# Kernel tuning notes

Hardware: AMD Instinct MI355X
Metric: run time of the kernel (lower is better)

The kernel has to match this reference:

```python
"""One inference step of a 4-layer hybrid decoder trunk (Mamba-2 SSD / Griffin RG-LRU interleaved,
squared-ReLU MLP channel mixer, sandwich RMSNorm, 16 Hymba-style meta tokens).

Inputs:
  x_prompt        (BATCH, SEQ, D_MODEL)       new prompt sequences (meta tokens prepended internally)
  x_sample        (DEC_BATCH, DEC_SEQ, D_MODEL) new tokens of running sequences at positions PAST_LEN..
  state_ssd_conv  (N_SSD_LAYERS, DEC_BATCH, CONV_WIDTH-1, SSD_CONV_DIM)  last 3 pre-conv x/B/C rows
  state_ssd_h     (N_SSD_LAYERS, DEC_BATCH, SSD_HEADS, SSD_HEAD_DIM, SSD_STATE)  SSD recurrent state
  state_lru_conv  (N_LRU_LAYERS, DEC_BATCH, CONV_WIDTH-1, D_RNN)  last 3 pre-conv recurrent-branch rows
  state_lru_h     (N_LRU_LAYERS, DEC_BATCH, D_RNN)  RG-LRU hidden state
  followed by meta tokens and all weights.
Output tuple:
  (y_prompt (BATCH, SEQ, D_MODEL), y_sample (DEC_BATCH, DEC_SEQ, D_MODEL),
   prompt_ssd_conv (N_SSD_LAYERS, BATCH, 3, SSD_CONV_DIM), prompt_ssd_h (N_SSD_LAYERS, BATCH, H, P, N),
   prompt_lru_conv (N_LRU_LAYERS, BATCH, 3, D_RNN), prompt_lru_h (N_LRU_LAYERS, BATCH, D_RNN),
   sample_ssd_conv, sample_ssd_h, sample_lru_conv, sample_lru_h  (same layouts, leading dim DEC_BATCH))
"""
import math
import jax, jax.numpy as jnp
from jax import lax

D_MODEL = 1024
BATCH = 8
SEQ = 2048
DEPTH = 4
DEC_BATCH = 128
DEC_SEQ = 1

N_META = 16
N_MIXERS = 2
N_SSD_LAYERS = (DEPTH + 1) // 2
N_LRU_LAYERS = DEPTH // 2
CONV_WIDTH = 4
EPS = 1e-6
SSD_EXPAND = 2
D_INNER = SSD_EXPAND * D_MODEL
SSD_HEAD_DIM = 64
SSD_HEADS = D_INNER // SSD_HEAD_DIM
SSD_GROUPS = 8
SSD_HPG = SSD_HEADS // SSD_GROUPS
SSD_STATE = 128
SSD_CHUNK = 128
SSD_CONV_DIM = D_INNER + 2 * SSD_GROUPS * SSD_STATE
SSD_IN_DIM = D_INNER + SSD_CONV_DIM + SSD_HEADS
D_RNN = D_MODEL
LRU_BLOCKS = 8
LRU_BLOCK_W = D_RNN // LRU_BLOCKS
LRU_C = 8.0
D_FF = 4 * D_MODEL


def rms_norm(x, g):
    xf = x.astype(jnp.float32)
    y = xf * lax.rsqrt(jnp.mean(xf * xf, axis=-1, keepdims=True) + EPS)
    return (y * g.astype(jnp.float32)).astype(x.dtype)


def causal_conv(x, prev, w, b):
    L = x.shape[1]
    xp = jnp.concatenate([prev.astype(x.dtype), x], axis=1)
    out = b + sum(xp[:, k:k + L] * w[k] for k in range(CONV_WIDTH))
    return out, xp[:, -(CONV_WIDTH - 1):]


def segsum_exp(cs):
    Q = cs.shape[-1]
    diff = cs[..., :, None] - cs[..., None, :]
    mask = jnp.tril(jnp.ones((Q, Q), dtype=bool))
    return jnp.where(mask, jnp.exp(jnp.where(mask, diff, 0.0)), 0.0)


def ssd_chunked(xdt, a, Bm, Cm, h0, chunk):
    b, l = xdt.shape[:2]
    nc = l // chunk
    f32 = jnp.float32
    x = xdt.astype(f32).reshape(b, nc, chunk, SSD_GROUPS, SSD_HPG, SSD_HEAD_DIM)
    Bc = Bm.astype(f32).reshape(b, nc, chunk, SSD_GROUPS, SSD_STATE)
    Cc = Cm.astype(f32).reshape(b, nc, chunk, SSD_GROUPS, SSD_STATE)
    ac = a.astype(f32).reshape(b, nc, chunk, SSD_GROUPS, SSD_HPG)
    cs = jnp.cumsum(ac, axis=2)
    Lmat = segsum_exp(jnp.moveaxis(cs, 2, -1))
    cb = jnp.einsum("bclgn,bcsgn->bcgls", Cc, Bc)
    scores = cb[:, :, :, None] * Lmat
    y_diag = jnp.einsum("bcgrls,bcsgrp->bclgrp", scores, x)
    decay_to_end = jnp.exp(cs[:, :, -1:] - cs)
    chunk_states = jnp.einsum("bcsgn,bcsgrp->bcgrpn", Bc, x * decay_to_end[..., None])
    chunk_decay = jnp.exp(cs[:, :, -1])

    def step(h, inp):
        dec, st = inp
        return h * dec[..., None, None] + st, h

    h_init = h0.astype(f32).reshape(b, SSD_GROUPS, SSD_HPG, SSD_HEAD_DIM, SSD_STATE)
    h_final, h_prev = lax.scan(step, h_init, (jnp.moveaxis(chunk_decay, 1, 0), jnp.moveaxis(chunk_states, 1, 0)))
    h_prev = jnp.moveaxis(h_prev, 0, 1)
    y_off = jnp.einsum("bclgn,bcgrpn->bclgrp", Cc, h_prev) * jnp.exp(cs)[..., None]
    y = (y_diag + y_off).reshape(b, l, SSD_HEADS, SSD_HEAD_DIM)
    return y, h_final.reshape(b, SSD_HEADS, SSD_HEAD_DIM, SSD_STATE).astype(h0.dtype)


def ssd_mixer(u, conv_prev, h0, w_in, conv_w, conv_b, dt_bias, a_log, d_skip, norm_g, w_out, n_lead, chunk):
    b, l, _ = u.shape
    proj = u @ w_in
    z = proj[..., :D_INNER]
    xbc = proj[..., D_INNER:D_INNER + SSD_CONV_DIM]
    dt = proj[..., D_INNER + SSD_CONV_DIM:]
    xbc, conv_new = causal_conv(xbc, conv_prev, conv_w, conv_b)
    xbc = jax.nn.silu(xbc)
    xs = xbc[..., :D_INNER].reshape(b, l, SSD_HEADS, SSD_HEAD_DIM)
    Bm = xbc[..., D_INNER:D_INNER + SSD_GROUPS * SSD_STATE].reshape(b, l, SSD_GROUPS, SSD_STATE)
    Cm = xbc[..., D_INNER + SSD_GROUPS * SSD_STATE:].reshape(b, l, SSD_GROUPS, SSD_STATE)
    dt = jax.nn.softplus(dt.astype(jnp.float32) + dt_bias.astype(jnp.float32))
    a = dt * (-jnp.exp(a_log.astype(jnp.float32)))
    xdt = xs.astype(jnp.float32) * dt[..., None]
    if n_lead > 0:
        y1, h = ssd_chunked(xdt[:, :n_lead], a[:, :n_lead], Bm[:, :n_lead], Cm[:, :n_lead], h0, n_lead)
        y2, h = ssd_chunked(xdt[:, n_lead:], a[:, n_lead:], Bm[:, n_lead:], Cm[:, n_lead:], h, chunk)
        y = jnp.concatenate([y1, y2], axis=1)
    else:
        y, h = ssd_chunked(xdt, a, Bm, Cm, h0, chunk)
    y = y + xs.astype(jnp.float32) * d_skip.astype(jnp.float32)[:, None]
    y = y.reshape(b, l, D_INNER) * jax.nn.silu(z.astype(jnp.float32))
    yg = y.reshape(b, l, SSD_GROUPS, D_INNER // SSD_GROUPS)
    yg = yg * lax.rsqrt(jnp.mean(yg * yg, axis=-1, keepdims=True) + EPS)
    y = yg.reshape(b, l, D_INNER) * norm_g.astype(jnp.float32)
    return y.astype(u.dtype) @ w_out, conv_new, h


def rglru_mixer(u, conv_prev, h0, w_in, b_in, conv_w, conv_b, w_a, b_a, w_x, b_x, lam, w_out, b_out):
    b, l, _ = u.shape
    proj = u @ w_in + b_in
    gate = jax.nn.gelu(proj[..., :D_RNN], approximate=True)
    xr, conv_new = causal_conv(proj[..., D_RNN:], conv_prev, conv_w, conv_b)
    xb = xr.reshape(b, l, LRU_BLOCKS, LRU_BLOCK_W)
    r = jax.nn.sigmoid((jnp.einsum("blkc,kcd->blkd", xb, w_a).reshape(b, l, D_RNN) + b_a).astype(jnp.float32))
    i = jax.nn.sigmoid((jnp.einsum("blkc,kcd->blkd", xb, w_x).reshape(b, l, D_RNN) + b_x).astype(jnp.float32))
    log_a = -LRU_C * r * jax.nn.softplus(-lam.astype(jnp.float32))
    a = jnp.exp(log_a)
    mult = jnp.sqrt(-jnp.expm1(2.0 * log_a))
    bterm = mult * i * xr.astype(jnp.float32)
    bterm = bterm.at[:, 0].add(a[:, 0] * h0.astype(jnp.float32))

    def combine(c1, c2):
        a1, b1 = c1
        a2, b2 = c2
        return a1 * a2, a2 * b1 + b2

    _, h = lax.associative_scan(combine, (a, bterm), axis=1)
    y = (h * gate.astype(jnp.float32)).astype(u.dtype)
    return y @ w_out + b_out, conv_new, h[:, -1].astype(h0.dtype)


def sq_relu_mlp(x, w1, w2):
    h = jax.nn.relu(x @ w1)
    return (h * h) @ w2


def trunk(x, ssd_conv, ssd_h, lru_conv, lru_h, n_lead, chunk, p):
    n_ssd_conv, n_ssd_h, n_lru_conv, n_lru_h = [], [], [], []
    for i in range(DEPTH):
        h = rms_norm(x, p["norm_mix_pre"][i])
        j = i // N_MIXERS
        if i % N_MIXERS == 0:
            m, c_new, s_new = ssd_mixer(h, ssd_conv[j], ssd_h[j], p["ssd_w_in"][j], p["ssd_conv_w"][j],
                                        p["ssd_conv_b"][j], p["ssd_dt_bias"][j], p["ssd_a_log"][j],
                                        p["ssd_d"][j], p["ssd_norm"][j], p["ssd_w_out"][j], n_lead, chunk)
            n_ssd_conv.append(c_new)
            n_ssd_h.append(s_new)
        else:
            m, c_new, s_new = rglru_mixer(h, lru_conv[j], lru_h[j], p["lru_w_in"][j], p["lru_b_in"][j],
                                          p["lru_conv_w"][j], p["lru_conv_b"][j], p["lru_w_a"][j],
                                          p["lru_b_a"][j], p["lru_w_x"][j], p["lru_b_x"][j],
                                          p["lru_lambda"][j], p["lru_w_out"][j], p["lru_b_out"][j])
            n_lru_conv.append(c_new)
            n_lru_h.append(s_new)
        x = x + rms_norm(m, p["norm_mix_post"][i])
        h = rms_norm(x, p["norm_ffn_pre"][i])
        x = x + rms_norm(sq_relu_mlp(h, p["ffn_w1"][i], p["ffn_w2"][i]), p["norm_ffn_post"][i])
    return x, jnp.stack(n_ssd_conv), jnp.stack(n_ssd_h), jnp.stack(n_lru_conv), jnp.stack(n_lru_h)


def setup_inputs(seed: int = 0) -> dict:
    key = jax.random.key(seed)
    ks = jax.random.split(key, 40)
    nrm = jax.random.normal
    NA, NB = N_SSD_LAYERS, N_LRU_LAYERS
    dt0 = jnp.exp(jax.random.uniform(ks[10], (NA, SSD_HEADS), minval=math.log(1e-3), maxval=math.log(1e-1)))
    a_pow = jax.random.uniform(ks[20], (NB, D_RNN), minval=0.9, maxval=0.999)
    s = a_pow ** (1.0 / LRU_C)
    return {
        "x_prompt": nrm(ks[0], (BATCH, SEQ, D_MODEL), jnp.float32),
        "x_sample": nrm(ks[1], (DEC_BATCH, DEC_SEQ, D_MODEL), jnp.float32),
        "state_ssd_conv": nrm(ks[2], (NA, DEC_BATCH, CONV_WIDTH - 1, SSD_CONV_DIM), jnp.float32),
        "state_ssd_h": 0.1 * nrm(ks[3], (NA, DEC_BATCH, SSD_HEADS, SSD_HEAD_DIM, SSD_STATE), jnp.float32),
        "state_lru_conv": nrm(ks[4], (NB, DEC_BATCH, CONV_WIDTH - 1, D_RNN), jnp.float32),
        "state_lru_h": 0.5 * nrm(ks[5], (NB, DEC_BATCH, D_RNN), jnp.float32),
        "meta_tokens": nrm(ks[6], (N_META, D_MODEL), jnp.float32),
        "norm_mix_pre": 1.0 + 0.05 * nrm(ks[30], (DEPTH, D_MODEL), jnp.float32),
        "norm_mix_post": 1.0 + 0.05 * nrm(ks[31], (DEPTH, D_MODEL), jnp.float32),
        "norm_ffn_pre": 1.0 + 0.05 * nrm(ks[32], (DEPTH, D_MODEL), jnp.float32),
        "norm_ffn_post": 1.0 + 0.05 * nrm(ks[33], (DEPTH, D_MODEL), jnp.float32),
        "ssd_w_in": nrm(ks[7], (NA, D_MODEL, SSD_IN_DIM), jnp.float32) * D_MODEL ** -0.5,
        "ssd_conv_w": nrm(ks[8], (NA, CONV_WIDTH, SSD_CONV_DIM), jnp.float32) * CONV_WIDTH ** -0.5,
        "ssd_conv_b": 0.02 * nrm(ks[9], (NA, SSD_CONV_DIM), jnp.float32),
        "ssd_dt_bias": dt0 + jnp.log(-jnp.expm1(-dt0)),
        "ssd_a_log": jnp.log(jax.random.uniform(ks[11], (NA, SSD_HEADS), minval=1.0, maxval=16.0)),
        "ssd_d": 1.0 + 0.1 * nrm(ks[12], (NA, SSD_HEADS), jnp.float32),
        "ssd_norm": 1.0 + 0.05 * nrm(ks[13], (NA, D_INNER), jnp.float32),
        "ssd_w_out": nrm(ks[14], (NA, D_INNER, D_MODEL), jnp.float32) * D_INNER ** -0.5,
        "lru_w_in": nrm(ks[15], (NB, D_MODEL, 2 * D_RNN), jnp.float32) * D_MODEL ** -0.5,
        "lru_b_in": 0.02 * nrm(ks[16], (NB, 2 * D_RNN), jnp.float32),
        "lru_conv_w": nrm(ks[17], (NB, CONV_WIDTH, D_RNN), jnp.float32) * CONV_WIDTH ** -0.5,
        "lru_conv_b": 0.02 * nrm(ks[18], (NB, D_RNN), jnp.float32),
        "lru_w_a": nrm(ks[19], (NB, LRU_BLOCKS, LRU_BLOCK_W, LRU_BLOCK_W), jnp.float32) * LRU_BLOCK_W ** -0.5,
        "lru_b_a": 0.02 * nrm(ks[21], (NB, D_RNN), jnp.float32),
        "lru_w_x": nrm(ks[22], (NB, LRU_BLOCKS, LRU_BLOCK_W, LRU_BLOCK_W), jnp.float32) * LRU_BLOCK_W ** -0.5,
        "lru_b_x": 0.02 * nrm(ks[23], (NB, D_RNN), jnp.float32),
        "lru_lambda": jnp.log(s / (1.0 - s)),
        "lru_w_out": nrm(ks[24], (NB, D_RNN, D_MODEL), jnp.float32) * D_RNN ** -0.5,
        "lru_b_out": 0.02 * nrm(ks[25], (NB, D_MODEL), jnp.float32),
        "ffn_w1": nrm(ks[26], (DEPTH, D_MODEL, D_FF), jnp.float32) * D_MODEL ** -0.5,
        "ffn_w2": nrm(ks[27], (DEPTH, D_FF, D_MODEL), jnp.float32) * D_FF ** -0.5,
    }


def reference(x_prompt, x_sample, state_ssd_conv, state_ssd_h, state_lru_conv, state_lru_h, meta_tokens,
              norm_mix_pre, norm_mix_post, norm_ffn_pre, norm_ffn_post,
              ssd_w_in, ssd_conv_w, ssd_conv_b, ssd_dt_bias, ssd_a_log, ssd_d, ssd_norm, ssd_w_out,
              lru_w_in, lru_b_in, lru_conv_w, lru_conv_b, lru_w_a, lru_b_a, lru_w_x, lru_b_x, lru_lambda,
              lru_w_out, lru_b_out, ffn_w1, ffn_w2):
    p = dict(norm_mix_pre=norm_mix_pre, norm_mix_post=norm_mix_post, norm_ffn_pre=norm_ffn_pre,
             norm_ffn_post=norm_ffn_post, ssd_w_in=ssd_w_in, ssd_conv_w=ssd_conv_w, ssd_conv_b=ssd_conv_b,
             ssd_dt_bias=ssd_dt_bias, ssd_a_log=ssd_a_log, ssd_d=ssd_d, ssd_norm=ssd_norm, ssd_w_out=ssd_w_out,
             lru_w_in=lru_w_in, lru_b_in=lru_b_in, lru_conv_w=lru_conv_w, lru_conv_b=lru_conv_b,
             lru_w_a=lru_w_a, lru_b_a=lru_b_a, lru_w_x=lru_w_x, lru_b_x=lru_b_x, lru_lambda=lru_lambda,
             lru_w_out=lru_w_out, lru_b_out=lru_b_out, ffn_w1=ffn_w1, ffn_w2=ffn_w2)
    dt = x_prompt.dtype
    meta = jnp.broadcast_to(meta_tokens.astype(dt)[None], (BATCH, N_META, D_MODEL))
    xp = jnp.concatenate([meta, x_prompt], axis=1)
    z_ssd_conv = jnp.zeros((N_SSD_LAYERS, BATCH, CONV_WIDTH - 1, SSD_CONV_DIM), dt)
    z_ssd_h = jnp.zeros((N_SSD_LAYERS, BATCH, SSD_HEADS, SSD_HEAD_DIM, SSD_STATE), dt)
    z_lru_conv = jnp.zeros((N_LRU_LAYERS, BATCH, CONV_WIDTH - 1, D_RNN), dt)
    z_lru_h = jnp.zeros((N_LRU_LAYERS, BATCH, D_RNN), dt)
    yp, p_ssd_conv, p_ssd_h, p_lru_conv, p_lru_h = trunk(xp, z_ssd_conv, z_ssd_h, z_lru_conv, z_lru_h,
                                                         N_META, SSD_CHUNK, p)
    y_prompt = yp[:, N_META:]
    y_sample, s_ssd_conv, s_ssd_h, s_lru_conv, s_lru_h = trunk(x_sample, state_ssd_conv, state_ssd_h,
                                                               state_lru_conv, state_lru_h, 0, DEC_SEQ, p)
    return (y_prompt, y_sample, p_ssd_conv, p_ssd_h, p_lru_conv, p_lru_h,
            s_ssd_conv, s_ssd_h, s_lru_conv, s_lru_h)
```

## Files before the change

kernel.hip:

```cpp
#include <hip/hip_runtime.h>
#include <hip/hip_cooperative_groups.h>
#include <cstdio>
#include <cstdint>
namespace cg = cooperative_groups;

constexpr int DM = 1024, NB = 8, SEQ = 2048, NMETA = 16, LP = SEQ + NMETA  , NS = 128;
constexpr int TP = NB * LP  , T = TP + NS  ;
constexpr int DI = 2048, HD = 64, NH = 32, NG = 8, NST = 128, CONVD = 4096, INDIM = 6176, DFF = 4096, DR = 1024;
constexpr int ZXW = 6144;
constexpr int NPAD_SSD = 6400;
constexpr int NSEQ = NB + NS;
constexpr float EPS = 1e-6f;

constexpr size_t O_YP = 0, O_YS = O_YP + (size_t)NB * SEQ * DM, O_PSC = O_YS + (size_t)NS * DM, O_PSH = O_PSC + (size_t)2 * NB * 3 * CONVD,
                 O_PLC = O_PSH + (size_t)2 * NB * NH * HD * NST, O_PLH = O_PLC + (size_t)2 * NB * 3 * DR, O_SSC = O_PLH + (size_t)2 * NB * DR,
                 O_SSH = O_SSC + (size_t)2 * NS * 3 * CONVD, O_SLC = O_SSH + (size_t)2 * NS * NH * HD * NST, O_SLH = O_SLC + (size_t)2 * NS * 3 * DR,
                 O_END = O_SLH + (size_t)2 * NS * DR;

enum { I_XP = 0, I_XS, I_SSC, I_SSH, I_SLC, I_SLH, I_META, I_NMPRE, I_NMPOST, I_NFPRE, I_NFPOST, I_SWIN, I_SCW, I_SCB, I_SDTB, I_SALOG, I_SD, I_SNORM, I_SWOUT,
       I_LWIN, I_LBIN, I_LCW, I_LCB, I_LWA, I_LBA, I_LWX, I_LBX, I_LLAM, I_LWOUT, I_LBOUT, I_W1, I_W2, N_IN };

#ifndef SUBREP
#define SUBREP 0
#endif
typedef unsigned short bf16;

constexpr size_t MiB = 1u << 20;
constexpr size_t WS_CTL = 0, CTL_ZERO_BYTES = 32768;
constexpr size_t WS_LCF = 512 * 1024;
constexpr size_t WE_SIN = 0, WE_SOUT = WE_SIN + (size_t)NPAD_SSD * DM, WE_SEND = WE_SOUT + (size_t)DM * DI;
constexpr size_t WE_LIN = 0, WE_LAX = WE_LIN + (size_t)2048 * DM, WE_LOUT = WE_LAX + (size_t)8 * 256 * 128, WE_LEND = WE_LOUT + (size_t)DM * DR;
constexpr size_t WE_F1 = 0, WE_F2 = WE_F1 + (size_t)DFF * DM, WE_FEND = WE_F2 + (size_t)DM * DFF;
constexpr size_t WE_SSD0 = 0, WE_LRU0 = WE_SSD0 + 2 * WE_SEND, WE_FFN0 = WE_LRU0 + 2 * WE_LEND, WE_TOTAL = WE_FFN0 + 4 * WE_FEND;
constexpr size_t WS_W = 1 * MiB;
constexpr size_t WS_X = 121 * MiB;
constexpr size_t WS_XB = WS_X + 65 * MiB;
constexpr size_t WS_RS = WS_XB + 33 * MiB;
constexpr size_t WS_M = WS_RS + 1 * MiB;
constexpr size_t WS_ZX = WS_M + 65 * MiB;
constexpr size_t WS_DT = WS_ZX + 195 * MiB;
constexpr size_t WS_YN = WS_DT + 3 * MiB;
constexpr size_t WS_SCR = WS_YN + 65 * MiB;
constexpr size_t WS_END = WS_SCR + 400 * MiB;
static_assert(WE_TOTAL * 2 <= 120 * MiB, "weight region");
static_assert(WS_END <= 1024 * MiB, "d_ws map");

#define GAS __attribute__((address_space(1)))
#define LAS __attribute__((address_space(3)))
typedef unsigned v4u __attribute__((ext_vector_type(4)));
typedef unsigned v2u __attribute__((ext_vector_type(2)));
typedef float v4f __attribute__((ext_vector_type(4)));
typedef float v2f __attribute__((ext_vector_type(2)));
#define LDS_WAIT() asm volatile("s_waitcnt lgkmcnt(0)" ::: "memory")
#define VM_WAIT() asm volatile("s_waitcnt vmcnt(0)" ::: "memory")

__device__ __forceinline__ float silu_f(float x) { return x * __builtin_amdgcn_rcpf(1.f + __expf(-x)); }
__device__ __forceinline__ float sigmoid_f(float x) { return __builtin_amdgcn_rcpf(1.f + __expf(-x)); }
__device__ __forceinline__ float neg_expm1_f(float x) { const float p = x * (1.f + x * (0.5f + x * (0.16666667f + x * (0.041666668f + x * (0.0083333338f + x * 0.0013888889f)))));
    return x > -0.35f ? -p : 1.f - __expf(x); }
__device__ __forceinline__ float softplus_f(float x) { return fmaxf(x, 0.f) + log1pf(__expf(-fabsf(x))); }
__device__ __forceinline__ float one_minus_exp2x(float x, float e) { const float t = 2.f * x;
    const float p = t * (1.f + t * (0.5f + t * (0.16666667f + t * (0.041666668f + t * (0.0083333338f + t * 0.0013888889f)))));
    return t > -0.35f ? -p : 1.f - e * e; }
__device__ __forceinline__ void lru_gate2(v2f ga, v2f gx, float bav, float bxv, float cfac, v2f xr, v2f& av, v2f& bt, v2f& la) {
    const v2f ta = ga + bav, tx = gx + bxv;
    v2f ea, ex; ea.x = __expf(-ta.x); ea.y = __expf(-ta.y); ex.x = __expf(-tx.x); ex.y = __expf(-tx.y);
    ea = ea + 1.0f; ex = ex + 1.0f;
    v2f rg, ig; rg.x = __builtin_amdgcn_rcpf(ea.x); rg.y = __builtin_amdgcn_rcpf(ea.y); ig.x = __builtin_amdgcn_rcpf(ex.x); ig.y = __builtin_amdgcn_rcpf(ex.y);
    la = rg * (-cfac);
    av.x = __expf(la.x); av.y = __expf(la.y);
    const v2f t = la * 2.0f;
    const v2f p = t * (1.0f + t * (0.5f + t * (0.16666667f + t * (0.041666668f + t * (0.0083333338f + t * 0.0013888889f)))));
    const v2f q = 1.0f - av * av;
    v2f om; om.x = t.x > -0.35f ? -p.x : q.x; om.y = t.y > -0.35f ? -p.y : q.y;
    v2f mu; mu.x = __builtin_amdgcn_sqrtf(om.x); mu.y = __builtin_amdgcn_sqrtf(om.y);
    bt = mu * ig * xr;
}
__device__ __forceinline__ float gelu_tanh_f(float x) { const float u = 0.7978845608028654f * (x + 0.044715f * x * x * x); return x * __builtin_amdgcn_rcpf(1.f + __expf(-2.f * u)); }
__device__ __forceinline__ float dpp_add(float v, float w) { return v + w; }
#define WS_DPP(v, ctrl, rmask) ((v) + __builtin_bit_cast(float, __builtin_amdgcn_update_dpp(0, __builtin_bit_cast(int, (v)), (ctrl), (rmask), 0xf, true)))
__device__ __forceinline__ float wave_sum(float v) {
    v = WS_DPP(v, 0xB1, 0xf);
    v = WS_DPP(v, 0x4E, 0xf);
    v = WS_DPP(v, 0x141, 0xf);
    v = WS_DPP(v, 0x140, 0xf);
    v = WS_DPP(v, 0x142, 0xa);
    v = WS_DPP(v, 0x143, 0xc);
    return __builtin_bit_cast(float, __builtin_amdgcn_readlane(__builtin_bit_cast(int, v), 63));
}
__device__ __forceinline__ float xor32_f(float x, int lane) { const unsigned u = __builtin_bit_cast(unsigned, x); const auto r = __builtin_amdgcn_permlane32_swap(u, u, false, false);
    return __builtin_bit_cast(float, lane < 32 ? r[1] : r[0]); }
__device__ __forceinline__ float xor16_f(float x, int lane) { const unsigned u = __builtin_bit_cast(unsigned, x); const auto r = __builtin_amdgcn_permlane16_swap(u, u, false, false);
    return __builtin_bit_cast(float, (lane & 16) ? r[0] : r[1]); }
typedef __bf16 bf16x2_hw __attribute__((ext_vector_type(2)));
__device__ __forceinline__ unsigned pk2(float lo, float hi) { const v2f v = {lo, hi}; return __builtin_bit_cast(unsigned, __builtin_convertvector(v, bf16x2_hw)); }
__device__ __forceinline__ unsigned f2bf(float f) { return pk2(f, 0.f) & 0xffffu; }
__device__ __forceinline__ float bf2f(bf16 b) { return __builtin_bit_cast(float, (unsigned)b << 16); }
__device__ __forceinline__ float bflo(unsigned w) { return __builtin_bit_cast(float, w << 16); }
__device__ __forceinline__ float bfhi(unsigned w) { return __builtin_bit_cast(float, w & 0xffff0000u); }
__device__ __forceinline__ int seq_row0(int q) { return q < NB ? q * LP : TP + (q - NB); }
__device__ __forceinline__ int seq_len(int q) { return q < NB ? LP : 1; }

namespace pg8 {
#define PG8_LAS __attribute__((address_space(3)))
typedef unsigned short bf16_t;
typedef short bf16x8 __attribute__((ext_vector_type(8)));
typedef float f32x4 __attribute__((ext_vector_type(4)));
typedef unsigned u32x4 __attribute__((ext_vector_type(4)));
constexpr int BM = 256, BK = 64, HALF = 128, HTB = HALF * BK * 2  , STAGE_BYTES = 8 * HTB, NXCD = 8, WGM = 4;

__host__ __device__ __forceinline__ int lds_byte(int r, int c) { const int st = (r >> 4) * 2 + (c >> 5), rr = r & 15, cc = c & 31, ob = rr * 64 + cc * 2; return st * 1024 + (ob ^ (((ob >> 9) & 1) << 5)); }
__host__ __device__ __forceinline__ void stage_rc(int b, int& R, int& C) { const int st = b / 1024, sb = b % 1024, swz = sb ^ (((sb >> 9) & 1) << 5); R = (st >> 1) * 16 + swz / 64; C = (st & 1) * 32 + (swz % 64) / 2; }
__host__ __device__ __forceinline__ int perm32(int rho) { const int n = rho >> 4, i = rho & 15; return 8 * (i >> 2) + 4 * n + (i & 3); }

struct Unit { int pm, pn; };
struct Gemm { const bf16_t* A; const bf16_t* Bt; int M, N, K; };

struct StaticOrder {
    int nM, nN, nwg, G, c;
    __host__ __device__ void init(int M, int N, int G_, int c_) { nM = M / BM; nN = N / BM; nwg = nM * nN; G = G_; c = c_; }
    __host__ __device__ bool next(int i, Unit& u) const {
        const long L = (long)i * G + c; if (L >= nwg) return false;
        int wgid = (int)L; { const int q = nwg / NXCD, r = nwg % NXCD, xcd = wgid % NXCD, off = wgid / NXCD; wgid = (xcd < r ? xcd * (q + 1) : r * (q + 1) + (xcd - r) * q) + off; }
        const int nig = WGM * nN, gid = wgid / nig, fm = gid * WGM, gsz = (nM - fm) < WGM ? (nM - fm) : WGM;
        u.pm = fm + ((wgid % nig) % gsz); u.pn = (wgid % nig) / gsz; return true;
    }
    __device__ __forceinline__ void a_ready(const Unit&) const {}
    __device__ __forceinline__ void done(const Unit&) const {}
};
__device__ __forceinline__ unsigned cvt_pk_bf16(float lo, float hi) { return ::pk2(lo, hi); }

template <class Epi, class Sched, bool ALIGN_EPI = false, bool SP2 = false>
__device__ __forceinline__ void gemm_phase(PG8_LAS unsigned char* lds, const Gemm g, const Sched& S, const Epi& E) {
    int tid_ = threadIdx.x; asm volatile("" : "+v"(tid_));
    const int tid = tid_, wid = __builtin_amdgcn_readfirstlane(tid >> 6), lane = tid & 63, wr = wid >> 2, wc = wid & 3, fr = lane & 15, fq = lane >> 4;
    const int K = g.K, nt = K / BK;
    unsigned voffA[2], voffB[2];
#pragma unroll
    for (int i = 0; i < 2; ++i) { int R, C; stage_rc(tid * 16 + i * 8192, R, C); const int Rb = Epi::PERM ? ((R & ~31) + perm32(R & 31)) : R;
        voffA[i] = (unsigned)(R * K + C) * 2u; voffB[i] = (unsigned)(Rb * K + C) * 2u; }
    const size_t kstep = (size_t)(BK * 2);
    const size_t hstep = (size_t)HALF * K * 2;
    const size_t tstep = 2 * hstep;
    const unsigned ldsw = (unsigned)wid * 1024u;
    const int aoff = lds_byte(wr * 64 + fr, fq * 8), boff = lds_byte(wc * 32 + fr, fq * 8);
#define PG8_SA(b, h) (((b) * 2 + (h)) * HTB)
#define PG8_SB(b, h) ((4 + (b) * 2 + (h)) * HTB)
#define PG8_STAGE(bufoff, gbase, voff) do { _Pragma("unroll") for (int _i = 0; _i < 2; ++_i) \
        __builtin_amdgcn_global_load_lds((const unsigned*)((const char*)(gbase) + (voff)[_i]), (PG8_LAS unsigned*)(lds + (bufoff) + ldsw + _i * 8192), 16, 0, 0); } while (0)
#define PG8_LDA(dst, b, h) do { _Pragma("unroll") for (int m = 0; m < 4; ++m) _Pragma("unroll") for (int k = 0; k < 2; ++k) dst[m][k] = *(const PG8_LAS bf16x8*)(lds + PG8_SA(b, h) + aoff + m * 2048 + k * 1024); } while (0)
#define PG8_LDB(dst, b, h) do { _Pragma("unroll") for (int n = 0; n < 2; ++n) _Pragma("unroll") for (int k = 0; k < 2; ++k) dst[n][k] = *(const PG8_LAS bf16x8*)(lds + PG8_SB(b, h) + boff + n * 2048 + k * 1024); } while (0)
#define PG8_MMA(ai, bj, At, Bt) do { __builtin_amdgcn_s_setprio(1); _Pragma("unroll") for (int m = 0; m < 4; ++m) _Pragma("unroll") for (int n = 0; n < 2; ++n) _Pragma("unroll") for (int k = 0; k < 2; ++k) \
        acc[ai][bj][m][n] = __builtin_amdgcn_mfma_f32_16x16x32_bf16(Bt[n][k], At[m][k], acc[ai][bj][m][n], 0, 0, 0); __builtin_amdgcn_s_setprio(0); } while (0)
#define PG8_WAIT_V(n) asm volatile("s_waitcnt vmcnt(" #n ")" ::: "memory")
#define PG8_WAIT_L(n) asm volatile("s_waitcnt lgkmcnt(" #n ")" ::: "memory")
#define PG8_BAR __builtin_amdgcn_s_barrier()
#define PG8_SCHED __builtin_amdgcn_sched_barrier(0)
    Unit cur, nxt; int ui = 0;
    if (!S.next(0, cur)) return;
    f32x4 acc[2][2][4][2];
#pragma unroll
    for (int a = 0; a < 2; ++a)
#pragma unroll
        for (int b = 0; b < 2; ++b)
#pragma unroll
            for (int m = 0; m < 4; ++m)
#pragma unroll
                for (int n = 0; n < 2; ++n) acc[a][b][m][n] = (f32x4){0.f, 0.f, 0.f, 0.f};
    bf16x8 At[4][2], B0[2][2], B1[2][2];
    const char* cA = (const char*)g.A + (size_t)cur.pm * tstep; const char* cB = (const char*)g.Bt + (size_t)cur.pn * tstep;
    S.a_ready(cur);
    if constexpr (SP2) {
        PG8_STAGE(PG8_SB(0, 0), cB, voffB); PG8_STAGE(PG8_SB(0, 1), cB + hstep, voffB); PG8_STAGE(PG8_SA(0, 0), cA, voffA); PG8_STAGE(PG8_SA(0, 1), cA + hstep, voffA);
        if (wr == 1) PG8_BAR;
        PG8_WAIT_V(2); PG8_BAR;
        PG8_STAGE(PG8_SB(1, 0), cB + kstep, voffB); PG8_STAGE(PG8_SA(1, 0), cA + kstep, voffA); PG8_STAGE(PG8_SB(1, 1), cB + hstep + kstep, voffB);
        PG8_WAIT_V(6); PG8_BAR;
    } else {
        PG8_STAGE(PG8_SB(0, 0), cB, voffB); PG8_STAGE(PG8_SA(0, 0), cA, voffA); PG8_STAGE(PG8_SB(0, 1), cB + hstep, voffB); PG8_STAGE(PG8_SA(0, 1), cA + hstep, voffA);
        if (wr == 1) PG8_BAR;
        PG8_WAIT_V(4); PG8_BAR;
        PG8_STAGE(PG8_SB(1, 0), cB + kstep, voffB); PG8_STAGE(PG8_SA(1, 0), cA + kstep, voffA); PG8_STAGE(PG8_SB(1, 1), cB + hstep + kstep, voffB);
        PG8_WAIT_V(6); PG8_BAR;
    }
    for (;;) {
        const bool has_next = S.next(ui + 1, nxt);
        const char* nA = has_next ? (const char*)g.A + (size_t)nxt.pm * tstep : cA; const char* nB = has_next ? (const char*)g.Bt + (size_t)nxt.pn * tstep : cB;
        for (int t = 0; t < nt; t += 2) {
            const bool last = (t == nt - 2);
            const char* a1 = cA + (size_t)(t + 1) * kstep;
            const char* a2 = last ? nA : cA + (size_t)(t + 2) * kstep; const char* b2 = last ? nB : cB + (size_t)(t + 2) * kstep;
            const char* a3 = a2 + kstep; const char* b3 = b2 + kstep;
            if (last && has_next) S.a_ready(nxt);
            if constexpr (SP2) {
            PG8_LDB(B0, 0, 0); PG8_LDB(B1, 0, 1); PG8_SCHED; PG8_LDA(At, 0, 0); PG8_STAGE(PG8_SA(1, 1), a1 + hstep, voffA);
            PG8_WAIT_V(8); PG8_WAIT_L(0); PG8_BAR; PG8_MMA(0, 0, At, B0); PG8_MMA(0, 1, At, B1); PG8_BAR; PG8_SCHED;
            PG8_LDA(At, 0, 1); PG8_STAGE(PG8_SB(0, 0), b2, voffB); PG8_STAGE(PG8_SB(0, 1), b2 + hstep, voffB); PG8_STAGE(PG8_SA(0, 0), a2, voffA);
            PG8_WAIT_V(8); PG8_WAIT_L(0); PG8_BAR; PG8_MMA(1, 0, At, B0); PG8_MMA(1, 1, At, B1); PG8_BAR; PG8_SCHED;
            PG8_LDB(B0, 1, 0); PG8_LDB(B1, 1, 1); PG8_SCHED; PG8_LDA(At, 1, 0); PG8_STAGE(PG8_SA(0, 1), a2 + hstep, voffA);
            PG8_WAIT_V(8); PG8_WAIT_L(0); PG8_BAR; PG8_MMA(0, 0, At, B0); PG8_MMA(0, 1, At, B1); PG8_BAR; PG8_SCHED;
            PG8_LDA(At, 1, 1); PG8_STAGE(PG8_SB(1, 0), b3, voffB); PG8_STAGE(PG8_SB(1, 1), b3 + hstep, voffB); PG8_STAGE(PG8_SA(1, 0), a3, voffA);
            PG8_WAIT_V(8); PG8_WAIT_L(0); PG8_BAR; PG8_MMA(1, 0, At, B0); PG8_MMA(1, 1, At, B1); PG8_BAR; PG8_SCHED;
            } else {
            PG8_LDB(B0, 0, 0); PG8_SCHED; PG8_LDA(At, 0, 0); PG8_STAGE(PG8_SA(1, 1), a1 + hstep, voffA);
            PG8_WAIT_L(8); PG8_BAR; PG8_WAIT_L(0); PG8_MMA(0, 0, At, B0); PG8_BAR; PG8_SCHED;
            PG8_LDB(B1, 0, 1); PG8_STAGE(PG8_SB(0, 0), b2, voffB);
            PG8_BAR; PG8_WAIT_L(0); PG8_MMA(0, 1, At, B1); PG8_BAR;
            PG8_LDA(At, 0, 1); PG8_STAGE(PG8_SA(0, 0), a2, voffA);
            PG8_BAR; PG8_WAIT_L(0); PG8_MMA(1, 0, At, B0); PG8_BAR; PG8_SCHED;
            PG8_STAGE(PG8_SB(0, 1), b2 + hstep, voffB);
            PG8_WAIT_V(6); PG8_BAR; PG8_MMA(1, 1, At, B1); PG8_BAR;
            PG8_LDB(B0, 1, 0); PG8_SCHED; PG8_LDA(At, 1, 0); PG8_STAGE(PG8_SA(0, 1), a2 + hstep, voffA);
            PG8_WAIT_L(8); PG8_BAR; PG8_WAIT_L(0); PG8_MMA(0, 0, At, B0); PG8_BAR; PG8_SCHED;
            PG8_LDB(B1, 1, 1); PG8_STAGE(PG8_SB(1, 0), b3, voffB);
            PG8_BAR; PG8_WAIT_L(0); PG8_MMA(0, 1, At, B1); PG8_BAR;
            PG8_LDA(At, 1, 1); PG8_STAGE(PG8_SA(1, 0), a3, voffA);
            PG8_BAR; PG8_WAIT_L(0); PG8_MMA(1, 0, At, B0); PG8_BAR; PG8_SCHED;
            PG8_STAGE(PG8_SB(1, 1), b3 + hstep, voffB);
            PG8_WAIT_V(6); PG8_BAR; PG8_MMA(1, 1, At, B1); PG8_BAR;
            }
        }
        if constexpr (ALIGN_EPI) { if (wr == 0) PG8_BAR; }
        if constexpr (!Epi::AFTER_DRAIN) { E(acc, cur, wr, wc, fr, fq); if (SUBREP & 2048) asm volatile("s_waitcnt vmcnt(0)" ::: "memory"); if (SUBREP & 1024) { asm volatile("" ::: "memory"); E(acc, cur, wr, wc, fr, fq); } S.done(cur); }
        if (!has_next) break;
#pragma unroll
        for (int a = 0; a < 2; ++a)
#pragma unroll
            for (int b = 0; b < 2; ++b)
#pragma unroll
                for (int m = 0; m < 4; ++m)
#pragma unroll
                    for (int n = 0; n < 2; ++n) acc[a][b][m][n] = (f32x4){0.f, 0.f, 0.f, 0.f};
        cur = nxt; cA = nA; cB = nB; ++ui;
        if constexpr (ALIGN_EPI) { if (wr == 1) PG8_BAR; }
    }
    PG8_WAIT_V(0);
    if constexpr (!ALIGN_EPI) { if (wr == 0) PG8_BAR; }
    PG8_BAR;
    if constexpr (Epi::AFTER_DRAIN) { E.fused(acc, cur, wr, wc, fr, fq, lds, wid, lane); S.done(cur); }
#undef PG8_SA
#undef PG8_SB
#undef PG8_STAGE
#undef PG8_LDA
#undef PG8_LDB
#undef PG8_MMA
#undef PG8_WAIT_V
#undef PG8_WAIT_L
#undef PG8_BAR
#undef PG8_SCHED
}
}

namespace pg8 {
#define EPI_STORE16(p, v) (*(u32x4*)(p) = (v))
struct EpiSsdIn {
    static constexpr bool PERM = true, AFTER_DRAIN = false;
    bf16_t* ZX; float* DT; const float* rs;
    __device__ __forceinline__ void elem(int r, int c, float v) const { if (c < ZXW) ZX[(size_t)r * ZXW + c] = (bf16_t)f2bf(v); else DT[(size_t)r * 32 + (c - ZXW)] = v; }
    __device__ __forceinline__ void operator()(const f32x4 (&acc)[2][2][4][2], const Unit& u, int wr, int wc, int fr, int fq) const {
        const int row0 = u.pm * BM + wr * 64 + fr;
        if (u.pn < 24) {
            const int col0 = u.pn * BM + wc * 32 + 8 * fq;
#pragma unroll
            for (int ai = 0; ai < 2; ++ai)
#pragma unroll
                for (int m = 0; m < 4; ++m) { const int r = row0 + ai * HALF + m * 16; bf16_t* rowp = ZX + (size_t)r * ZXW + col0;
#pragma unroll
                    for (int bj = 0; bj < 2; ++bj) { const f32x4 v0 = acc[ai][bj][m][0], v1 = acc[ai][bj][m][1];
                        u32x4 w; w.x = cvt_pk_bf16(v0[0], v0[1]); w.y = cvt_pk_bf16(v0[2], v0[3]); w.z = cvt_pk_bf16(v1[0], v1[1]); w.w = cvt_pk_bf16(v1[2], v1[3]);
                        EPI_STORE16(rowp + bj * HALF, w); } }
        } else if (wc == 0) {
#pragma unroll
            for (int ai = 0; ai < 2; ++ai)
#pragma unroll
                for (int m = 0; m < 4; ++m) { const int r = row0 + ai * HALF + m * 16; float* p = DT + (size_t)r * 32 + 8 * fq;
                    *(f32x4*)p = acc[ai][0][m][0]; *(f32x4*)(p + 4) = acc[ai][0][m][1]; }
        }
    }
};
struct EpiLruIn {
    static constexpr bool PERM = true, AFTER_DRAIN = false;
    bf16_t* G; bf16_t* XRAW; const float* rs; const float* bias;
    __device__ __forceinline__ void elem(int r, int c, float v) const { v = v + bias[c]; if (c < DR) G[(size_t)r * DR + c] = (bf16_t)f2bf(gelu_tanh_f(v)); else XRAW[(size_t)r * DR + (c - DR)] = (bf16_t)f2bf(v); }
    __device__ __forceinline__ void operator()(const f32x4 (&acc)[2][2][4][2], const Unit& u, int wr, int wc, int fr, int fq) const {
        const int row0 = u.pm * BM + wr * 64 + fr, bcol0 = u.pn * BM + wc * 32 + 8 * fq; const bool gate = u.pn < 4;
        bf16_t* base = gate ? G : XRAW; const int col0 = (gate ? bcol0 : bcol0 - DR);
        f32x4 bv[2][2];
#pragma unroll
        for (int bj = 0; bj < 2; ++bj)
#pragma unroll
            for (int n = 0; n < 2; ++n) bv[bj][n] = *(const f32x4*)(bias + bcol0 + bj * HALF + 4 * n);
#pragma unroll
        for (int ai = 0; ai < 2; ++ai)
#pragma unroll
            for (int m = 0; m < 4; ++m) { const int r = row0 + ai * HALF + m * 16; bf16_t* rowp = base + (size_t)r * DR + col0;
#pragma unroll
                for (int bj = 0; bj < 2; ++bj) { f32x4 v0 = acc[ai][bj][m][0] + bv[bj][0], v1 = acc[ai][bj][m][1] + bv[bj][1];
                    if (gate) {
#pragma unroll
                        for (int j = 0; j < 4; ++j) { v0[j] = gelu_tanh_f(v0[j]); v1[j] = gelu_tanh_f(v1[j]); } }
                    u32x4 w; w.x = cvt_pk_bf16(v0[0], v0[1]); w.y = cvt_pk_bf16(v0[2], v0[3]); w.z = cvt_pk_bf16(v1[0], v1[1]); w.w = cvt_pk_bf16(v1[2], v1[3]);
                    EPI_STORE16(rowp + bj * HALF, w); } }
    }
};
struct EpiFfn1 {
    static constexpr bool PERM = true, AFTER_DRAIN = false;
    bf16_t* H1; const float* rs;
    __device__ __forceinline__ void elem(int r, int c, float v) const { v = fmaxf(v, 0.f); H1[(size_t)r * DFF + c] = (bf16_t)f2bf(v * v); }
    __device__ __forceinline__ void operator()(const f32x4 (&acc)[2][2][4][2], const Unit& u, int wr, int wc, int fr, int fq) const {
        const int row0 = u.pm * BM + wr * 64 + fr, col0 = u.pn * BM + wc * 32 + 8 * fq;
#pragma unroll
        for (int ai = 0; ai < 2; ++ai)
#pragma unroll
            for (int m = 0; m < 4; ++m) { const int r = row0 + ai * HALF + m * 16; bf16_t* rowp = H1 + (size_t)r * DFF + col0;
#pragma unroll
                for (int bj = 0; bj < 2; ++bj) { f32x4 v0 = acc[ai][bj][m][0], v1 = acc[ai][bj][m][1];
#pragma unroll
                    for (int j = 0; j < 4; ++j) { v0[j] = fmaxf(v0[j], 0.f); v0[j] *= v0[j]; v1[j] = fmaxf(v1[j], 0.f); v1[j] *= v1[j]; }
                    u32x4 w; w.x = cvt_pk_bf16(v0[0], v0[1]); w.y = cvt_pk_bf16(v0[2], v0[3]); w.z = cvt_pk_bf16(v1[0], v1[1]); w.w = cvt_pk_bf16(v1[2], v1[3]);
                    EPI_STORE16(rowp + bj * HALF, w); } }
    }
};
struct EpiM {
    static constexpr bool PERM = true, AFTER_DRAIN = false;
    bf16_t* C; const float* bias;
    __device__ __forceinline__ void elem(int r, int c, float v) const { C[(size_t)r * DM + c] = (bf16_t)f2bf(v + (bias ? bias[c] : 0.f)); }
    __device__ __forceinline__ void operator()(const f32x4 (&acc)[2][2][4][2], const Unit& u, int wr, int wc, int fr, int fq) const {
        const int row0 = u.pm * BM + wr * 64 + fr, col0 = u.pn * BM + wc * 32 + 8 * fq;
        f32x4 bv[2][2];
#pragma unroll
        for (int bj = 0; bj < 2; ++bj)
#pragma unroll
            for (int n = 0; n < 2; ++n) bv[bj][n] = bias ? *(const f32x4*)(bias + col0 + bj * HALF + 4 * n) : (f32x4){0.f, 0.f, 0.f, 0.f};
#pragma unroll
        for (int ai = 0; ai < 2; ++ai)
#pragma unroll
            for (int m = 0; m < 4; ++m) { bf16_t* rowp = C + (size_t)(row0 + ai * HALF + m * 16) * DM + col0;
#pragma unroll
                for (int bj = 0; bj < 2; ++bj) { const f32x4 v0 = acc[ai][bj][m][0] + bv[bj][0], v1 = acc[ai][bj][m][1] + bv[bj][1];
                    u32x4 w; w.x = cvt_pk_bf16(v0[0], v0[1]); w.y = cvt_pk_bf16(v0[2], v0[3]); w.z = cvt_pk_bf16(v1[0], v1[1]); w.w = cvt_pk_bf16(v1[2], v1[3]);
                    EPI_STORE16(rowp + bj * HALF, w); } }
    }
};
}

constexpr int NWAVES = 8, NTHR = 512;
constexpr int RING_BYTES = 131072, LDS_BYTES = 153600;
constexpr int LDS_MISC_OFF = 152576;
constexpr int CW_BAR = 4096;
#ifndef TOUCH_W
#define TOUCH_W 0
#endif
#ifndef REP_MASK
#define REP_MASK 0
#endif
constexpr int PL = 9, NPH = 1 + 4 * PL;

struct Args { const float* in[N_IN]; float* out; unsigned char* ws; int ph_lo, ph_hi; };
__device__ __forceinline__ const float* arg_in(int k) {
    const auto ka = __builtin_amdgcn_kernarg_segment_ptr();
    unsigned long long p;
    asm volatile("s_load_dwordx2 %0, %1, %2\n\ts_waitcnt lgkmcnt(0)" : "=s"(p) : "s"(ka), "s"(k * 8) : "memory");
    return (const float*)p;
}

constexpr int TP_PITCH = 68, TP_WAVE_BYTES = 64 * TP_PITCH * 4;
__device__ __forceinline__ void p0_transpose_item(const float* W, int ldw, int N, int nblk, bf16* WT, int ldt, int row_off, const float* scale, LAS float* scr, int item, int lane) {
    const int kb = item / nblk, nb = item % nblk, k0 = 64 * kb, n0 = 64 * nb, c4 = 4 * (lane & 15), rq = lane >> 4;
    v4f v[16];
#pragma unroll
    for (int i = 0; i < 16; ++i) v[i] = (n0 + c4 < N) ? *(const GAS v4f*)(W + (size_t)(k0 + 4 * i + rq) * ldw + n0 + c4) : (v4f){0.f, 0.f, 0.f, 0.f};
#pragma unroll
    for (int i = 0; i < 16; ++i) { const float sc = scale ? scale[k0 + 4 * i + rq] : 1.f; *(LAS v4f*)(scr + (4 * i + rq) * TP_PITCH + c4) = v[i] * sc; }
    LDS_WAIT(); asm volatile("" ::: "memory");
    const int c = lane & 7;
#pragma unroll
    for (int jj = 0; jj < 8; ++jj) { const int n = (lane >> 3) + 8 * jj; const LAS float* sp = scr + (8 * c) * TP_PITCH + n;
        v4u o; o.x = pk2(sp[0 * TP_PITCH], sp[1 * TP_PITCH]); o.y = pk2(sp[2 * TP_PITCH], sp[3 * TP_PITCH]); o.z = pk2(sp[4 * TP_PITCH], sp[5 * TP_PITCH]); o.w = pk2(sp[6 * TP_PITCH], sp[7 * TP_PITCH]);
        if (n0 + n < N) *(GAS v4u*)(WT + (size_t)(row_off + n0 + n) * ldt + k0 + 8 * c) = o; }
    LDS_WAIT(); asm volatile("" ::: "memory");
}
constexpr int IT_SIN = (DM / 64) * ((INDIM + 63) / 64), IT_SOUT = (DI / 64) * (DM / 64), IT_LIN = (DM / 64) * (2048 / 64), IT_LAX = 8 * 2 * 4, IT_LOUT = (DR / 64) * (DM / 64),
              IT_F1 = (DM / 64) * (DFF / 64), IT_F2 = (DFF / 64) * (DM / 64), IT_PAIR = IT_SIN + IT_SOUT + IT_LIN + IT_LAX + IT_LOUT + 2 * (IT_F1 + IT_F2);

__device__ __forceinline__ void p0_prologue(const Args& a, LAS unsigned char* lds, int gw, int NGW, int wave, int lane) {
    bf16* WB = (bf16*)(a.ws + WS_W);
    LAS float* scr = (LAS float*)(lds + wave * TP_WAVE_BYTES);
    for (int it = gw; it < 2 * IT_PAIR; it += NGW) {
        const int j = it / IT_PAIR; int r = it % IT_PAIR;
        bf16* ws_ssd = WB + WE_SSD0 + (size_t)j * WE_SEND; bf16* ws_lru = WB + WE_LRU0 + (size_t)j * WE_LEND;
        if (r < IT_SIN) { p0_transpose_item(arg_in(I_SWIN) + (size_t)j * DM * INDIM, INDIM, INDIM, (INDIM + 63) / 64, ws_ssd + WE_SIN, DM, 0, arg_in(I_NMPRE) + (size_t)(2 * j) * DM, scr, r, lane); continue; } r -= IT_SIN;
        if (r < IT_SOUT) { p0_transpose_item(arg_in(I_SWOUT) + (size_t)j * DI * DM, DM, DM, DM / 64, ws_ssd + WE_SOUT, DI, 0, arg_in(I_SNORM) + (size_t)j * DI, scr, r, lane); continue; } r -= IT_SOUT;
        if (r < IT_LIN) { p0_transpose_item(arg_in(I_LWIN) + (size_t)j * DM * 2048, 2048, 2048, 2048 / 64, ws_lru + WE_LIN, DM, 0, arg_in(I_NMPRE) + (size_t)(2 * j + 1) * DM, scr, r, lane); continue; } r -= IT_LIN;
        if (r < IT_LAX) { const int blk = r >> 3, mat = (r >> 2) & 1, sub = r & 3;
            p0_transpose_item(arg_in(mat ? I_LWX : I_LWA) + ((size_t)j * 8 + blk) * 128 * 128, 128, 128, 2, ws_lru + WE_LAX + (size_t)blk * 256 * 128, 128, mat * 128, nullptr, scr, sub, lane); continue; } r -= IT_LAX;
        if (r < IT_LOUT) { p0_transpose_item(arg_in(I_LWOUT) + (size_t)j * DR * DM, DM, DM, DM / 64, ws_lru + WE_LOUT, DR, 0, nullptr, scr, r, lane); continue; } r -= IT_LOUT;
        const int f = r / (IT_F1 + IT_F2), i = 2 * j + f; r -= f * (IT_F1 + IT_F2);
        bf16* ws_ffn = WB + WE_FFN0 + (size_t)i * WE_FEND;
        if (r < IT_F1) { p0_transpose_item(arg_in(I_W1) + (size_t)i * DM * DFF, DFF, DFF, DFF / 64, ws_ffn + WE_F1, DM, 0, arg_in(I_NFPRE) + (size_t)i * DM, scr, r, lane); continue; } r -= IT_F1;
        p0_transpose_item(arg_in(I_W2) + (size_t)i * DFF * DM, DM, DM, DM / 64, ws_ffn + WE_F2, DFF, 0, nullptr, scr, r, lane);
    }
    for (int idx = gw * 64 + lane; idx < 2 * (NPAD_SSD - INDIM) * DM / 8; idx += NGW * 64) { const int j = idx / ((NPAD_SSD - INDIM) * DM / 8), o = idx % ((NPAD_SSD - INDIM) * DM / 8);
        ((GAS v4u*)(WB + WE_SSD0 + (size_t)j * WE_SEND + WE_SIN + (size_t)INDIM * DM))[o] = (v4u){0u, 0u, 0u, 0u}; }
    for (int idx = gw * 64 + lane; idx < 2 * DR; idx += NGW * 64) ((float*)(a.ws + WS_LCF))[idx] = 8.0f * softplus_f(-arg_in(I_LLAM)[idx]);
    float* X = (float*)(a.ws + WS_X); bf16* XB = (bf16*)(a.ws + WS_XB); float* RS = (float*)(a.ws + WS_RS);
    for (int r = gw; r < T; r += NGW) {
        const float* src;
        if (r < TP) { const int b = r / LP, t = r % LP; src = t < NMETA ? arg_in(I_META) + (size_t)t * DM : arg_in(I_XP) + ((size_t)b * SEQ + (t - NMETA)) * DM; }
        else src = arg_in(I_XS) + (size_t)(r - TP) * DM;
        v4f v[4]; float s = 0.f;
#pragma unroll
        for (int j = 0; j < 4; ++j) { v[j] = ((const GAS v4f*)src)[lane + 64 * j]; s += (v[j].x * v[j].x + v[j].y * v[j].y) + (v[j].z * v[j].z + v[j].w * v[j].w); }
        const float msx = wave_sum(s) * (1.f / DM) + EPS, rsx = rsqrtf(msx);
        if (lane == 0) RS[r] = sqrtf(msx);
#pragma unroll
        for (int j = 0; j < 4; ++j) {
            ((GAS v2u*)(XB + (size_t)r * DM))[lane + 64 * j] = (v2u){pk2(v[j].x * rsx, v[j].y * rsx), pk2(v[j].z * rsx, v[j].w * rsx)}; }
    }
}
__device__ __forceinline__ void resid_phase(const Args& a, const float* g, bool last, int gw, int NGW, int lane) {
    bf16* XB = (bf16*)(a.ws + WS_XB); float* RS = (float*)(a.ws + WS_RS); const bf16* Mb = (const bf16*)(a.ws + WS_M);
    v4f gg[4];
#pragma unroll
    for (int j = 0; j < 4; ++j) gg[j] = ((const GAS v4f*)g)[lane + 64 * j];
    v2u mwn[4], xwn[4]; float invn = 0.f;
    if (gw < T) { invn = RS[gw];
#pragma unroll
        for (int j = 0; j < 4; ++j) { mwn[j] = ((const GAS v2u*)(Mb + (size_t)gw * DM))[lane + 64 * j]; xwn[j] = ((const GAS v2u*)(XB + (size_t)gw * DM))[lane + 64 * j]; } }
    for (int r = gw; r < T; r += NGW) {
        v4f m[4], x[4]; float s = 0.f; const float inv = invn;
#pragma unroll
        for (int j = 0; j < 4; ++j) { m[j] = (v4f){bflo(mwn[j].x), bfhi(mwn[j].x), bflo(mwn[j].y), bfhi(mwn[j].y)};
            x[j] = (v4f){bflo(xwn[j].x), bfhi(xwn[j].x), bflo(xwn[j].y), bfhi(xwn[j].y)} * inv;
            s += (m[j].x * m[j].x + m[j].y * m[j].y) + (m[j].z * m[j].z + m[j].w * m[j].w); }
        if (r + NGW < T) { invn = RS[r + NGW];
#pragma unroll
            for (int j = 0; j < 4; ++j) { mwn[j] = ((const GAS v2u*)(Mb + (size_t)(r + NGW) * DM))[lane + 64 * j]; xwn[j] = ((const GAS v2u*)(XB + (size_t)(r + NGW) * DM))[lane + 64 * j]; } }
        const float rm = rsqrtf(wave_sum(s) * (1.f / DM) + EPS); float s2 = 0.f;
#pragma unroll
        for (int j = 0; j < 4; ++j) { x[j] = x[j] + m[j] * rm * gg[j]; s2 += (x[j].x * x[j].x + x[j].y * x[j].y) + (x[j].z * x[j].z + x[j].w * x[j].w); }
        s2 = wave_sum(s2);
        if (!last) {
            const float msx = s2 * (1.f / DM) + EPS, rsx = rsqrtf(msx);
            if (lane == 0) RS[r] = sqrtf(msx);
#pragma unroll
            for (int j = 0; j < 4; ++j) ((GAS v2u*)(XB + (size_t)r * DM))[lane + 64 * j] = (v2u){pk2(x[j].x * rsx, x[j].y * rsx), pk2(x[j].z * rsx, x[j].w * rsx)};
        } else {
            float* dst = nullptr;
            if (r < TP) { const int b = r / LP, t = r % LP; if (t >= NMETA) dst = a.out + O_YP + ((size_t)b * SEQ + (t - NMETA)) * DM; }
            else dst = a.out + O_YS + (size_t)(r - TP) * DM;
            if (dst) {
#pragma unroll
                for (int j = 0; j < 4; ++j) ((GAS v4f*)dst)[lane + 64 * j] = x[j]; }
        }
    }
}


#ifndef SUBREP
#define SUBREP 0
#endif
typedef short bf16x8 __attribute__((ext_vector_type(8)));
typedef short bf16x4 __attribute__((ext_vector_type(4)));
constexpr int NCH = 17, N_CITEMS = NB * NCH * NG;
constexpr int YSP = 264;
constexpr int XS = 136;
constexpr size_t SC_CST = 0;
constexpr size_t SC_HPREV = SC_CST + (size_t)NB * NCH * NH * HD * NST * 2;
constexpr size_t SC_DEC = SC_HPREV + (size_t)NB * NCH * NH * HD * NST * 2;
constexpr size_t SC_XC = SC_DEC + 65536;
constexpr size_t SC_BC = SC_XC + (size_t)N_CITEMS * 256 * 128 * 2;
constexpr size_t SC_END = SC_BC + (size_t)N_CITEMS * 2 * 128 * 128 * 2;
static_assert(SC_END <= 400 * MiB, "ssd scratch");

struct SsdItem { int b, c, g, Q, row0; };
__device__ __forceinline__ SsdItem ssd_item(int item) { SsdItem it; it.g = item % NG;
    if (item < NB * 16 * NG) { it.c = 1 + (item / NG) % 16; it.b = item / (NG * 16); } else { it.c = 0; it.b = (item - NB * 16 * NG) / NG; }
    it.Q = it.c == 0 ? NMETA : 128; it.row0 = it.b * LP + (it.c == 0 ? 0 : NMETA + 128 * (it.c - 1)); return it; }

struct DtRaw { float r0, r1; };
__device__ __forceinline__ DtRaw ssd_dt_load(const float* DT, int row0, int Q, int h, int lane) { DtRaw d; d.r0 = 0.f; d.r1 = 0.f;
    if (lane < Q) d.r0 = DT[(size_t)(row0 + lane) * 32 + h];
    if (lane + 64 < Q) d.r1 = DT[(size_t)(row0 + lane + 64) * 32 + h];
    return d; }
__device__ __forceinline__ float ssd_dt_finish(const DtRaw dr, int Q, float dtb, float Aneg, LAS float* dtl, LAS float* csl, int lane) {
    float d0 = 0.f, d1 = 0.f;
    if (lane < Q) d0 = softplus_f(dr.r0 + dtb);
    if (lane + 64 < Q) d1 = softplus_f(dr.r1 + dtb);
    float a0 = d0 * Aneg, a1 = d1 * Aneg;
#pragma unroll
    for (int o = 1; o < 64; o <<= 1) { const float t0 = __shfl_up(a0, o), t1 = __shfl_up(a1, o); if (lane >= o) { a0 += t0; a1 += t1; } }
    const float tot0 = __shfl(a0, 63); a1 += tot0;
    const float tot = __shfl(a1, 63);
    dtl[lane] = d0; dtl[lane + 64] = d1; csl[lane] = a0; csl[lane + 64] = a1;
    return tot;
}
__device__ __forceinline__ float ssd_dt_cs(const float* DT, int row0, int Q, int h, float dtb, float Aneg, LAS float* dtl, LAS float* csl, int lane) {
    return ssd_dt_finish(ssd_dt_load(DT, row0, Q, h, lane), Q, dtb, Aneg, dtl, csl, lane); }


__device__ __forceinline__ float bf_elem(const v4u& w, int k) { const unsigned x = k < 2 ? w.x : k < 4 ? w.y : k < 6 ? w.z : w.w; return (k & 1) ? bfhi(x) : bflo(x); }
#define XT_SWZ(row) (((row) >> 4) & 7)
template <bool ROWMAJOR>
__device__ __forceinline__ void ssd_conv_lane(const bf16* src  , bool hasprev, const float* cw, const float* cb, int cc, LAS bf16* dst, int s0, int swz, float* cso  , int Q) {
    v4u raw[19];
#pragma unroll
    for (int i = 0; i < 3; ++i) { const v4u t = *(const GAS v4u*)(src + (ptrdiff_t)(hasprev ? i - 3 : 0) * ZXW); raw[i] = hasprev ? t : (v4u){0u, 0u, 0u, 0u}; }
#pragma unroll
    for (int i = 0; i < 16; ++i) raw[3 + i] = *(const GAS v4u*)(src + (size_t)i * ZXW);
    v4f wv[4][2], bv[2];
#pragma unroll
    for (int t = 0; t < 4; ++t) { wv[t][0] = *(const GAS v4f*)(cw + (size_t)t * CONVD + cc); wv[t][1] = *(const GAS v4f*)(cw + (size_t)t * CONVD + cc + 4); }
    bv[0] = *(const GAS v4f*)(cb + cc); bv[1] = *(const GAS v4f*)(cb + cc + 4);
    if (cso) {
#pragma unroll
        for (int i = 0; i < 3; ++i) { float* o = cso + (size_t)i * CONVD + cc; const v4u w = raw[16 + i];
            *(GAS v4f*)o = (v4f){bflo(w.x), bfhi(w.x), bflo(w.y), bfhi(w.y)}; *(GAS v4f*)(o + 4) = (v4f){bflo(w.z), bfhi(w.z), bflo(w.w), bfhi(w.w)}; } }
#define RAW2(i) ((v2f){bf_elem(raw[i], k), bf_elem(raw[i], k + 1)})
#define CW2(t) ((v2f){wv[t][k >> 2][k & 3], wv[t][k >> 2][(k & 3) + 1]})
    if (!ROWMAJOR) {
        const int c0 = s0 >> 3;
#pragma unroll
        for (int kp = 0; kp < 4; ++kp) { const int k = 2 * kp;
            const v2f w0 = CW2(0), w1 = CW2(1), w2 = CW2(2), w3 = CW2(3), bb = (v2f){bv[k >> 2][k & 3], bv[k >> 2][(k & 3) + 1]};
            v2f x0 = RAW2(0), x1 = RAW2(1), x2 = RAW2(2);
            unsigned pa[4], pb[4]; v2f pv = (v2f){0.f, 0.f}; LAS bf16* d0 = dst + k * XS; LAS bf16* d1 = d0 + XS;
#pragma unroll
            for (int i = 0; i < 16; ++i) { const v2f x3 = RAW2(3 + i);
                const v2f t = bb + w0 * x0 + w1 * x1 + w2 * x2 + w3 * x3;
                v2f e; e.x = __expf(-t.x); e.y = __expf(-t.y); e = e + 1.0f;
                v2f rr; rr.x = __builtin_amdgcn_rcpf(e.x); rr.y = __builtin_amdgcn_rcpf(e.y);
                const v2f v = t * rr;
                if (i & 1) { pa[(i >> 1) & 3] = pg8::cvt_pk_bf16(pv.x, v.x); pb[(i >> 1) & 3] = pg8::cvt_pk_bf16(pv.y, v.y);
                    if ((i & 7) == 7) { const int co = 8 * ((c0 + (i >> 3)) ^ swz); *(LAS v4u*)(d0 + co) = (v4u){pa[0], pa[1], pa[2], pa[3]}; *(LAS v4u*)(d1 + co) = (v4u){pb[0], pb[1], pb[2], pb[3]}; } } else pv = v;
                x0 = x1; x1 = x2; x2 = x3; }
            if (Q < 32) { const int z0 = 8 * ((c0 + 2) ^ swz), z1 = 8 * ((c0 + 3) ^ swz);
                *(LAS v4u*)(d0 + z0) = (v4u){0u, 0u, 0u, 0u}; *(LAS v4u*)(d0 + z1) = (v4u){0u, 0u, 0u, 0u}; *(LAS v4u*)(d1 + z0) = (v4u){0u, 0u, 0u, 0u}; *(LAS v4u*)(d1 + z1) = (v4u){0u, 0u, 0u, 0u}; }
            __builtin_amdgcn_sched_barrier(0); }
    } else {
        v2f xa[4], xb[4], xc[4];
#pragma unroll
        for (int kp = 0; kp < 4; ++kp) { const int k = 2 * kp; xa[kp] = RAW2(0); xb[kp] = RAW2(1); xc[kp] = RAW2(2); }
#pragma unroll
        for (int i = 0; i < 16; ++i) { unsigned o[4];
#pragma unroll
            for (int kp = 0; kp < 4; ++kp) { const int k = 2 * kp; const v2f x3 = RAW2(3 + i);
                const v2f t = (v2f){bv[k >> 2][k & 3], bv[k >> 2][(k & 3) + 1]} + CW2(0) * xa[kp] + CW2(1) * xb[kp] + CW2(2) * xc[kp] + CW2(3) * x3;
                v2f e; e.x = __expf(-t.x); e.y = __expf(-t.y); e = e + 1.0f;
                v2f rr; rr.x = __builtin_amdgcn_rcpf(e.x); rr.y = __builtin_amdgcn_rcpf(e.y);
                const v2f v = t * rr; o[kp] = pg8::cvt_pk_bf16(v.x, v.y);
                xa[kp] = xb[kp]; xb[kp] = xc[kp]; xc[kp] = x3; }
            *(LAS v4u*)(dst + i * XS) = (v4u){o[0], o[1], o[2], o[3]};
            if ((i & 3) == 3) __builtin_amdgcn_sched_barrier(0); }
    }
#undef CW2
#undef RAW2
}
__device__ __forceinline__ void ssd_conv_lane_bc(const bf16* src, bool hasprev, const float* cw, const float* cb, int cc, bf16* gdst  , bool toT,
                                                 LAS bf16* dstT  , int s0, int swz, float* cso  , int Q) {
    v4u raw[19];
#pragma unroll
    for (int i = 0; i < 3; ++i) { const v4u t = *(const GAS v4u*)(src + (ptrdiff_t)(hasprev ? i - 3 : 0) * ZXW); raw[i] = hasprev ? t : (v4u){0u, 0u, 0u, 0u}; }
#pragma unroll
    for (int i = 0; i < 16; ++i) raw[3 + i] = *(const GAS v4u*)(src + (size_t)i * ZXW);
    v4f wv[4][2], bv[2];
#pragma unroll
    for (int t = 0; t < 4; ++t) { wv[t][0] = *(const GAS v4f*)(cw + (size_t)t * CONVD + cc); wv[t][1] = *(const GAS v4f*)(cw + (size_t)t * CONVD + cc + 4); }
    bv[0] = *(const GAS v4f*)(cb + cc); bv[1] = *(const GAS v4f*)(cb + cc + 4);
    if (cso) {
#pragma unroll
        for (int i = 0; i < 3; ++i) { float* o = cso + (size_t)i * CONVD + cc; const v4u w = raw[16 + i];
            *(GAS v4f*)o = (v4f){bflo(w.x), bfhi(w.x), bflo(w.y), bfhi(w.y)}; *(GAS v4f*)(o + 4) = (v4f){bflo(w.z), bfhi(w.z), bflo(w.w), bfhi(w.w)}; } }
#define RAW2(i) ((v2f){bf_elem(raw[i], k), bf_elem(raw[i], k + 1)})
#define CW2(t) ((v2f){wv[t][k >> 2][k & 3], wv[t][k >> 2][(k & 3) + 1]})
    const int c0 = s0 >> 3;
    v2f xa[4], xb[4], xc[4], pv[4];
    unsigned pw[8][4];
#pragma unroll
    for (int kp = 0; kp < 4; ++kp) { const int k = 2 * kp; xa[kp] = RAW2(0); xb[kp] = RAW2(1); xc[kp] = RAW2(2); pv[kp] = (v2f){0.f, 0.f}; }
#pragma unroll
    for (int i = 0; i < 16; ++i) { unsigned o[4];
#pragma unroll
        for (int kp = 0; kp < 4; ++kp) { const int k = 2 * kp; const v2f x3 = RAW2(3 + i);
            const v2f t = (v2f){bv[k >> 2][k & 3], bv[k >> 2][(k & 3) + 1]} + CW2(0) * xa[kp] + CW2(1) * xb[kp] + CW2(2) * xc[kp] + CW2(3) * x3;
            v2f e; e.x = __expf(-t.x); e.y = __expf(-t.y); e = e + 1.0f;
            v2f rr; rr.x = __builtin_amdgcn_rcpf(e.x); rr.y = __builtin_amdgcn_rcpf(e.y);
            const v2f v = t * rr; o[kp] = pg8::cvt_pk_bf16(v.x, v.y);
            if (i & 1) { pw[k][(i >> 1) & 3] = pg8::cvt_pk_bf16(pv[kp].x, v.x); pw[k + 1][(i >> 1) & 3] = pg8::cvt_pk_bf16(pv[kp].y, v.y); } else pv[kp] = v;
            xa[kp] = xb[kp]; xb[kp] = xc[kp]; xc[kp] = x3; }
        *(GAS v4u*)(gdst + (size_t)i * 128) = (v4u){o[0], o[1], o[2], o[3]};
        if ((i & 7) == 7 && toT) { const int co = 8 * ((c0 + (i >> 3)) ^ swz);
#pragma unroll
            for (int ch = 0; ch < 8; ++ch) *(LAS v4u*)(dstT + ch * XS + co) = (v4u){pw[ch][0], pw[ch][1], pw[ch][2], pw[ch][3]}; }
        if ((i & 3) == 3) __builtin_amdgcn_sched_barrier(0); }
    if (Q < 32 && toT) { const int z0 = 8 * ((c0 + 2) ^ swz), z1 = 8 * ((c0 + 3) ^ swz);
#pragma unroll
        for (int ch = 0; ch < 8; ++ch) { *(LAS v4u*)(dstT + ch * XS + z0) = (v4u){0u, 0u, 0u, 0u}; *(LAS v4u*)(dstT + ch * XS + z1) = (v4u){0u, 0u, 0u, 0u}; } }
#undef CW2
#undef RAW2
}
__device__ __forceinline__ void ssd_conv_tile_a(const bf16* ZX, int row0, int g, int Q, bool hasprev, const float* cw, const float* cb, LAS bf16* XT, LAS bf16* BT, bf16* gBC,
                                                float* cso_base, int lane, int wave) {
    const int cg = lane & 31, rh = lane >> 5, wq = wave & 3, s0 = 32 * wq + 16 * rh; const bool isx = wave < 4;
    const bool active = s0 < Q;
    const int cc = isx ? 256 * g + 8 * cg : (cg < 16 ? DI + 128 * g + 8 * cg : DI + NG * NST + 128 * g + 8 * (cg - 16));
    const bf16* src = ZX + (size_t)(row0 + s0) * ZXW + DI + cc;
    float* cso = (cso_base && s0 + 16 == Q) ? cso_base : nullptr;
    if (isx) { if (active) ssd_conv_lane<false>(src, hasprev || s0 > 0, cw, cb, cc, XT + (8 * cg) * XS, s0, XT_SWZ(8 * cg), cso, Q); }
    else { if (active) ssd_conv_lane_bc(src, hasprev || s0 > 0, cw, cb, cc, gBC + (cg < 16 ? 0 : 128 * 128) + (size_t)s0 * 128 + 8 * (cg & 15), cg < 16, BT + (8 * (cg & 15)) * XS, s0, XT_SWZ(8 * (cg & 15)), cso, Q); }
}

__device__ __forceinline__ void ssd_phase_a(unsigned char* ws, float* out, LAS unsigned char* lds, int j, int tid, int lane, int wave) {
    const bf16* ZX = (const bf16*)(ws + WS_ZX); const float* DT = (const float*)(ws + WS_DT); bf16* YN = (bf16*)(ws + WS_YN);
    bf16* CST = (bf16*)(ws + WS_SCR + SC_CST); float* DEC = (float*)(ws + WS_SCR + SC_DEC); bf16* XC = (bf16*)(ws + WS_SCR + SC_XC); bf16* BC = (bf16*)(ws + WS_SCR + SC_BC);
    const float* cw = arg_in(I_SCW) + (size_t)j * 4 * CONVD; const float* cb = arg_in(I_SCB) + (size_t)j * CONVD;
    const float* dtbias = arg_in(I_SDTB) + j * NH; const float* alog = arg_in(I_SALOG) + j * NH; const float* dsk = arg_in(I_SD) + j * NH;
    LAS bf16* XWT = (LAS bf16*)lds;
    LAS bf16* BT = XWT + 256 * XS;
    LAS float* DTL = (LAS float*)(BT + 128 * XS);
    LAS float* CSL = DTL + 512;
    LAS float* WL = CSL + 512;
    const int tid0 = tid;
    const int n_all = N_CITEMS + NS * NG, n_ext = (SUBREP & 4) ? n_all + NS * NG : (SUBREP & 32) ? n_all + 1024 : n_all;
    for (int item_ = blockIdx.x; item_ < n_ext; item_ += gridDim.x) {
        const int item = item_ < n_all ? item_ : (SUBREP & 32) ? item_ - n_all : item_ - NS * NG;
        int tid = tid0; asm volatile("" : "+v"(tid));
        const int lane = tid & 63, fr = lane & 15, fq = lane >> 4;
        __syncthreads();
        if (item < N_CITEMS) {
            const SsdItem it = ssd_item(item); const int Q = it.Q;
            { float* cso = (it.c == NCH - 1) ? out + O_PSC + (((size_t)j * NB + it.b) * 3) * CONVD : nullptr;
              ssd_conv_tile_a(ZX, it.row0, it.g, Q, it.c > 0, cw, cb, XWT, BT, BC + (size_t)item * 2 * 128 * 128, cso, lane, wave); }
            if (wave >= 4) { const int hh = wave - 4, h = 4 * it.g + hh;
                const float tot = ssd_dt_cs(DT, it.row0, Q, h, dtbias[h], -__expf(alog[h]), DTL + hh * 128, CSL + hh * 128, lane);
                LDS_WAIT();
                WL[hh * 128 + lane] = DTL[hh * 128 + lane] * __expf(tot - CSL[hh * 128 + lane]);
                WL[hh * 128 + lane + 64] = DTL[hh * 128 + lane + 64] * __expf(tot - CSL[hh * 128 + lane + 64]);
                if (lane == 0) DEC[(it.b * NCH + it.c) * NH + h] = __expf(tot); }
            __syncthreads();
            { bf16* xg = XC + (size_t)item * 256 * 128 + (size_t)(32 * wave) * 128;
#pragma unroll
              for (int i = 0; i < 8; ++i) { const int rr = 4 * i + (lane >> 4), c16 = lane & 15;
                  *(GAS v4u*)(xg + rr * 128 + 8 * c16) = *(const LAS v4u*)(XWT + (32 * wave + rr) * XS + 8 * c16); } }
            for (int rep_ = 0; rep_ < ((SUBREP & 2) ? 2 : 1); ++rep_) { asm volatile("" ::: "memory");
            pg8::f32x4 acc[2][8];
#pragma unroll
            for (int mi = 0; mi < 2; ++mi)
#pragma unroll
                for (int ni = 0; ni < 8; ++ni) acc[mi][ni] = (pg8::f32x4){0.f, 0.f, 0.f, 0.f};
            const int nkb = Q < 32 ? 1 : Q / 32;
            for (int kb = 0; kb < nkb; ++kb) {
                bf16x8 a[2], bq[8];
#pragma unroll
                for (int mi = 0; mi < 2; ++mi) a[mi] = *(const LAS bf16x8*)(XWT + (32 * wave + 16 * mi + fr) * XS + 8 * ((4 * kb + fq) ^ XT_SWZ(32 * wave + 16 * mi)));
                { const LAS float* wlp = WL + (wave >> 1) * 128 + 32 * kb + 8 * fq;
                  const v4f wa = *(const LAS v4f*)wlp, wb = *(const LAS v4f*)(wlp + 4);
#pragma unroll
                  for (int mi = 0; mi < 2; ++mi) { const v4u xa = __builtin_bit_cast(v4u, a[mi]);
                      a[mi] = __builtin_bit_cast(bf16x8, (v4u){pg8::cvt_pk_bf16(bflo(xa.x) * wa.x, bfhi(xa.x) * wa.y), pg8::cvt_pk_bf16(bflo(xa.y) * wa.z, bfhi(xa.y) * wa.w),
                                                               pg8::cvt_pk_bf16(bflo(xa.z) * wb.x, bfhi(xa.z) * wb.y), pg8::cvt_pk_bf16(bflo(xa.w) * wb.z, bfhi(xa.w) * wb.w)}); } }
#pragma unroll
                for (int ni = 0; ni < 8; ++ni) bq[ni] = *(const LAS bf16x8*)(BT + (16 * ni + fr) * XS + 8 * ((4 * kb + fq) ^ XT_SWZ(16 * ni)));
#pragma unroll
                for (int mi = 0; mi < 2; ++mi)
#pragma unroll
                    for (int ni = 0; ni < 8; ++ni) acc[mi][ni] = __builtin_amdgcn_mfma_f32_16x16x32_bf16(bq[ni], a[mi], acc[mi][ni], 0, 0, 0);
            }
            { LAS bf16* stg = XWT + (32 * wave) * XS;
#pragma unroll
              for (int mi = 0; mi < 2; ++mi)
#pragma unroll
                for (int ni = 0; ni < 8; ++ni) *(LAS v2u*)(stg + (16 * mi + fr) * XS + 16 * ni + 4 * fq) = (v2u){pg8::cvt_pk_bf16(acc[mi][ni][0], acc[mi][ni][1]), pg8::cvt_pk_bf16(acc[mi][ni][2], acc[mi][ni][3])};
              const int hp0 = 32 * wave, h = 4 * it.g + (hp0 >> 6), p0 = hp0 & 63;
              bf16* dstb = CST + ((((size_t)(it.b * NCH + it.c) * NH + h) * HD + p0) * NST);
#pragma unroll
              for (int i = 0; i < 8; ++i) { const int rr = 4 * i + (lane >> 4), c16 = lane & 15;
                  *(GAS v4u*)(dstb + rr * NST + 8 * c16) = *(const LAS v4u*)(stg + rr * XS + 8 * c16); } }
            }
        } else {
            const int si = (item - N_CITEMS) / NG, g = (item - N_CITEMS) % NG, row = TP + si;
            LAS float* xs = (LAS float*)lds; LAS float* Bsm = xs + 256; LAS float* Csm = Bsm + 128; LAS float* dtv = Csm + 128; LAS float* dAv = dtv + 4; LAS float* yv = dAv + 4;
            { const int cc = tid < 256 ? 256 * g + tid : (tid < 384 ? DI + 128 * g + (tid - 256) : DI + NG * NST + 128 * g + (tid - 384));
              const float* sp = arg_in(I_SSC) + (((size_t)j * NS + si) * 3) * CONVD + cc;
              const float s0 = sp[0], s1 = sp[CONVD], s2 = sp[2 * CONVD], x3 = bf2f(ZX[(size_t)row * ZXW + DI + cc]);
              const float v = silu_f(cb[cc] + cw[cc] * s0 + cw[CONVD + cc] * s1 + cw[2 * CONVD + cc] * s2 + cw[3 * CONVD + cc] * x3);
              xs[tid] = v;
              float* op = out + O_SSC + (((size_t)j * NS + si) * 3) * CONVD + cc; op[0] = s1; op[CONVD] = s2; op[2 * CONVD] = x3; }
            if (tid < 4) { const int h = 4 * g + tid; const float d = softplus_f(DT[(size_t)row * 32 + h] + dtbias[h]); dtv[tid] = d; dAv[tid] = __expf(-d * __expf(alog[h])); }
            __syncthreads();
            v2u zz_ = (v2u){0u, 0u}; if (wave == 0) zz_ = *(const GAS v2u*)(ZX + (size_t)row * ZXW + 256 * g + 4 * lane);
            { const int r = wave >> 1, h = 4 * g + r; const float d = dtv[r], dA = dAv[r], Dh = dsk[h];
              const v2f Bv = *(const LAS v2f*)(Bsm + 2 * lane), Cv = *(const LAS v2f*)(Csm + 2 * lane);
              const float* h0 = arg_in(I_SSH) + ((((size_t)j * NS + si) * NH + h) * HD + 32 * (wave & 1)) * NST; float* ho = out + O_SSH + ((((size_t)j * NS + si) * NH + h) * HD + 32 * (wave & 1)) * NST;
              LAS float* PR = (LAS float*)(lds + 8192) + wave * (32 * 65);
              v2f hv[32];
#pragma unroll
              for (int pp = 0; pp < 32; ++pp) hv[pp] = *(const GAS v2f*)(h0 + (size_t)pp * NST + 2 * lane);
#pragma unroll
              for (int pp = 0; pp < 32; ++pp) { const float xdt = xs[64 * r + 32 * (wave & 1) + pp] * d;
                  hv[pp].x = fmaf(hv[pp].x, dA, xdt * Bv.x); hv[pp].y = fmaf(hv[pp].y, dA, xdt * Bv.y);
                  *(GAS v2f*)(ho + (size_t)pp * NST + 2 * lane) = hv[pp];
                  PR[pp * 65 + lane] = Cv.x * hv[pp].x + Cv.y * hv[pp].y; }
              LDS_WAIT();
              if (lane < 32) { float y = 0.f;
#pragma unroll 16
                  for (int k = 0; k < 64; ++k) y += PR[lane * 65 + k];
                  const int p = 32 * (wave & 1) + lane; yv[64 * r + p] = y + Dh * xs[64 * r + p]; } }
            __syncthreads();
            if (wave == 0) { const int c0 = 256 * g + 4 * lane; const v2u zz = zz_;
                const v4f y = *(const LAS v4f*)(yv + 4 * lane);
                const float v0 = y.x * silu_f(bflo(zz.x)), v1 = y.y * silu_f(bfhi(zz.x)), v2 = y.z * silu_f(bflo(zz.y)), v3 = y.w * silu_f(bfhi(zz.y));
                const float rs = rsqrtf(wave_sum(v0 * v0 + v1 * v1 + v2 * v2 + v3 * v3) * (1.f / 256.f) + EPS);
                *(GAS v2u*)(YN + (size_t)row * DI + c0) = (v2u){pk2(v0 * rs, v1 * rs), pk2(v2 * rs, v3 * rs)}; }
        }
    }
}

__device__ __forceinline__ void ssd_phase_b(unsigned char* ws, float* out, int j, int tid) {
    const bf16* CST = (const bf16*)(ws + WS_SCR + SC_CST); const float* DEC = (const float*)(ws + WS_SCR + SC_DEC); bf16* HPREV = (bf16*)(ws + WS_SCR + SC_HPREV);
    constexpr int PER_B = NH * HD * NST / 8;
    for (int idx = blockIdx.x * NTHR + tid; idx < NB * PER_B; idx += gridDim.x * NTHR) {
        const int b = idx / PER_B, e = (idx % PER_B) * 8, h = e / (HD * NST);
        v4f H0 = (v4f){0.f, 0.f, 0.f, 0.f}, H1 = H0;
#pragma unroll 4
        for (int c = 0; c < NCH; ++c) {
            const size_t off = (size_t)(b * NCH + c) * (NH * HD * NST) + e;
            if (c > 0) *(GAS v4u*)(HPREV + off) = (v4u){pk2(H0.x, H0.y), pk2(H0.z, H0.w), pk2(H1.x, H1.y), pk2(H1.z, H1.w)};
            const float dec = DEC[(b * NCH + c) * NH + h];
            const v4u sw = *(const GAS v4u*)(CST + off); const v4f s0 = (v4f){bflo(sw.x), bfhi(sw.x), bflo(sw.y), bfhi(sw.y)}, s1 = (v4f){bflo(sw.z), bfhi(sw.z), bflo(sw.w), bfhi(sw.w)};
            H0 = H0 * dec + s0; H1 = H1 * dec + s1;
        }
        float* op = out + O_PSH + ((size_t)j * NB + b) * (NH * HD * NST) + e;
        *(GAS v4f*)op = H0; *(GAS v4f*)(op + 4) = H1;
    }
}

__device__ __forceinline__ void ssd_phase_c(unsigned char* ws, float* out, LAS unsigned char* lds, int j, int tid0, int, int wave) {
    const bf16* ZX = (const bf16*)(ws + WS_ZX); const float* DT = (const float*)(ws + WS_DT); bf16* YN = (bf16*)(ws + WS_YN);
    const bf16* HPREV = (const bf16*)(ws + WS_SCR + SC_HPREV); const bf16* XC = (const bf16*)(ws + WS_SCR + SC_XC); const bf16* BC = (const bf16*)(ws + WS_SCR + SC_BC);
    const float* dtbias = arg_in(I_SDTB) + j * NH; const float* alog = arg_in(I_SALOG) + j * NH; const float* dsk = arg_in(I_SD) + j * NH;
    LAS bf16* XT = (LAS bf16*)lds;
    LAS bf16* Bs = XT + 256 * XS;
    LAS bf16* Cs = Bs + 128 * XS;
    LAS float* DTL = (LAS float*)(Cs + 128 * XS);
    LAS float* CSL = DTL + 512;
    for (int item = blockIdx.x; item < N_CITEMS; item += gridDim.x) {
        const SsdItem it = ssd_item(item); const int Q = it.Q;
        int tid = tid0; asm volatile("" : "+v"(tid));
        const int lane = tid & 63, fr = lane & 15, fq = lane >> 4;
        __syncthreads();
        { const bf16* xg = XC + (size_t)item * 256 * 128; const bf16* bg = BC + (size_t)item * 2 * 128 * 128;
          DtRaw dr; dr.r0 = 0.f; dr.r1 = 0.f; const int hq = 4 * it.g + (wave & 3);
          if (wave < 4) dr = ssd_dt_load(DT, it.row0, Q, hq, lane);
          const int lr = tid >> 4, lc = tid & 15;
          v4u tx[8], tb[4], tc[4];
#pragma unroll
          for (int i = 0; i < 8; ++i) tx[i] = *(const GAS v4u*)(xg + (size_t)(32 * i + lr) * 128 + 8 * lc);
#pragma unroll
          for (int i = 0; i < 4; ++i) { const int r = 32 * i + lr; const bool ok = r < Q; const size_t ro = (size_t)(ok ? r : 0) * 128 + 8 * lc;
              const v4u b_ = *(const GAS v4u*)(bg + ro), c_ = *(const GAS v4u*)(bg + 128 * 128 + ro);
              tb[i] = ok ? b_ : (v4u){0u, 0u, 0u, 0u}; tc[i] = ok ? c_ : (v4u){0u, 0u, 0u, 0u}; }
          if (wave < 4) (void)ssd_dt_finish(dr, Q, dtbias[hq], -__expf(alog[hq]), DTL + wave * 128, CSL + wave * 128, lane);
#pragma unroll
          for (int i = 0; i < 8; ++i) *(LAS v4u*)(XT + (32 * i + lr) * XS + 8 * lc) = tx[i];
#pragma unroll
          for (int i = 0; i < 4; ++i) { *(LAS v4u*)(Bs + (32 * i + lr) * XS + 8 * lc) = tb[i]; *(LAS v4u*)(Cs + (32 * i + lr) * XS + 8 * lc) = tc[i]; } }
        __syncthreads();
        const int l0 = 16 * wave, nlt = Q / 16;
        pg8::f32x4 ST[8];
        if (l0 < Q) {
            bf16x8 cf[4];
#pragma unroll
            for (int kb = 0; kb < 4; ++kb) cf[kb] = *(const LAS bf16x8*)(Cs + (l0 + fr) * XS + 32 * kb + 8 * fq);
#pragma unroll
            for (int t = 0; t < 8; ++t) { ST[t] = (pg8::f32x4){0.f, 0.f, 0.f, 0.f};
                if (t <= wave) {
#pragma unroll
                    for (int kb = 0; kb < 4; ++kb) { const bf16x8 bfrag = *(const LAS bf16x8*)(Bs + (16 * t + fr) * XS + 32 * kb + 8 * fq);
                        ST[t] = __builtin_amdgcn_mfma_f32_16x16x32_bf16(bfrag, cf[kb], ST[t], 0, 0, 0); } } }
        }
        __syncthreads();
        LAS bf16* CBL = Bs;
        if (l0 < Q) {
#pragma unroll
            for (int t = 0; t < 8; ++t) if (t <= wave) *(LAS v2u*)(CBL + (l0 + fr) * XS + 16 * t + 4 * fq) = (v2u){pk2(ST[t][0], ST[t][1]), pk2(ST[t][2], ST[t][3])};
        }
        const int r = wave >> 1, ph = wave & 1, h = 4 * it.g + r, hp0 = 64 * r + 32 * ph;
        const bool hasprev = it.c > 0;
        bf16x8 hf[2][4];
        if (hasprev) { const bf16* hpb = HPREV + ((((size_t)(it.b * NCH + it.c) * NH + h) * HD) + 32 * ph + fr) * NST + 8 * fq;
#pragma unroll
            for (int pt = 0; pt < 2; ++pt)
#pragma unroll
                for (int kb = 0; kb < 4; ++kb) hf[pt][kb] = *(const GAS bf16x8*)(hpb + (size_t)(16 * pt) * NST + 32 * kb); }
        __syncthreads();
        const LAS float* csr = CSL + r * 128; const LAS float* dtr = DTL + r * 128; const float Dh = dsk[h];
        float csl[8];
#pragma unroll
        for (int u = 0; u < 8; ++u) csl[u] = csr[(16 * u + fr) & 127];
        pg8::f32x4 ay[2][8];
#pragma unroll
        for (int u = 0; u < 8; ++u) { ay[0][u] = (pg8::f32x4){0.f, 0.f, 0.f, 0.f}; ay[1][u] = ay[0][u]; }
        const int zl = lane >> 2, zck = lane & 3;
        const bf16* zb = ZX + (size_t)(it.row0 + zl) * ZXW + 256 * it.g + hp0 + 8 * zck;
        LAS unsigned char* stg = (LAS unsigned char*)(XT + hp0 * XS);
        const int stg_lin = zl * 64 + 16 * (zck ^ ((zl >> 2) & 3));
        const int stg_acc = fr * 64 + 8 * (fq & 1);
        const int stg_x = (fr >> 2) & 3, stg_c = fq >> 1;
#pragma unroll
        for (int kb = 0; kb < 4; ++kb) if (32 * kb < Q) {
            bf16x8 xf[2];
#pragma unroll
            for (int pt = 0; pt < 2; ++pt) xf[pt] = *(const LAS bf16x8*)(XT + (hp0 + 16 * pt + fr) * XS + 8 * ((4 * kb + fq) ^ XT_SWZ(hp0 + 16 * pt)));
            const v4f c0 = *(const LAS v4f*)(csr + 32 * kb + 8 * fq), c1 = *(const LAS v4f*)(csr + 32 * kb + 8 * fq + 4);
            const v4f d0 = *(const LAS v4f*)(dtr + 32 * kb + 8 * fq), d1 = *(const LAS v4f*)(dtr + 32 * kb + 8 * fq + 4);
            const float csv[8] = {c0.x, c0.y, c0.z, c0.w, c1.x, c1.y, c1.z, c1.w}, dtv[8] = {d0.x, d0.y, d0.z, d0.w, d1.x, d1.y, d1.z, d1.w};
#pragma unroll
            for (int u = 2 * kb; u < 8; ++u) if (u < nlt) {
                const v4u raw = *(const LAS v4u*)(CBL + (16 * u + fr) * XS + 32 * kb + 8 * fq);
                const float cbv[8] = {bflo(raw.x), bfhi(raw.x), bflo(raw.y), bfhi(raw.y), bflo(raw.z), bfhi(raw.z), bflo(raw.w), bfhi(raw.w)};
                const int lrow = 16 * u + fr; float e[8];
#pragma unroll
                for (int jj = 0; jj < 8; ++jj) { const int sidx = 32 * kb + 8 * fq + jj; e[jj] = (sidx <= lrow && sidx < Q) ? cbv[jj] * __expf(csl[u] - csv[jj]) * dtv[jj] : 0.f;
                    if (sidx == lrow) e[jj] += Dh; }
                const bf16x8 sf = __builtin_bit_cast(bf16x8, (v4u){pk2(e[0], e[1]), pk2(e[2], e[3]), pk2(e[4], e[5]), pk2(e[6], e[7])});
#pragma unroll
                for (int pt = 0; pt < 2; ++pt) ay[pt][u] = __builtin_amdgcn_mfma_f32_16x16x32_bf16(xf[pt], sf, ay[pt][u], 0, 0, 0);
            }
            __builtin_amdgcn_sched_barrier(0);
        }
        if (hasprev) {
#pragma unroll
            for (int u = 0; u < 8; ++u) { const float ecs = __expf(csl[u]); pg8::f32x4 ao0 = (pg8::f32x4){0.f, 0.f, 0.f, 0.f}, ao1 = ao0;
#pragma unroll
                for (int kb = 0; kb < 4; ++kb) { const bf16x8 cfr = *(const LAS bf16x8*)(Cs + (16 * u + fr) * XS + 32 * kb + 8 * fq);
                    ao0 = __builtin_amdgcn_mfma_f32_16x16x32_bf16(hf[0][kb], cfr, ao0, 0, 0, 0); ao1 = __builtin_amdgcn_mfma_f32_16x16x32_bf16(hf[1][kb], cfr, ao1, 0, 0, 0); }
                ay[0][u] = ay[0][u] + ao0 * ecs; ay[1][u] = ay[1][u] + ao1 * ecs; } }
        __builtin_amdgcn_sched_barrier(0);
        v2u zz[2][8];
        { v4u zr[8];
#pragma unroll
          for (int i = 0; i < 8; ++i) zr[i] = *(const GAS v4u*)(zb + (size_t)(16 * (i < nlt ? i : 0)) * ZXW);
#pragma unroll
          for (int i = 0; i < 8; ++i) *(LAS v4u*)(stg + 1024 * i + stg_lin) = zr[i]; }
#pragma unroll
        for (int u = 0; u < 8; ++u)
#pragma unroll
            for (int pt = 0; pt < 2; ++pt) zz[pt][u] = *(const LAS v2u*)(stg + 1024 * u + stg_acc + 16 * ((2 * pt + stg_c) ^ stg_x));
        float ssq[8];
#pragma unroll
        for (int u = 0; u < 8; ++u) { ssq[u] = 0.f; if (u < nlt) {
#pragma unroll
            for (int pt = 0; pt < 2; ++pt) { const v2u zw = zz[pt][u]; const float zf[4] = {bflo(zw.x), bfhi(zw.x), bflo(zw.y), bfhi(zw.y)};
#pragma unroll
                for (int q = 0; q < 4; ++q) { const float y = ay[pt][u][q] * silu_f(zf[q]); ay[pt][u][q] = y; ssq[u] += y * y; } }
            ssq[u] += xor16_f(ssq[u], lane); ssq[u] += xor32_f(ssq[u], lane); } }
        LAS float* SSQ = CSL + 512;
        if (fq == 0) {
#pragma unroll
            for (int u = 0; u < 8; ++u) if (u < nlt) SSQ[wave * 128 + 16 * u + fr] = ssq[u]; }
        __syncthreads();
        {
#pragma unroll
            for (int u = 0; u < 8; ++u) if (u < nlt) { float tsum = SSQ[(2 * fq) * 128 + 16 * u + fr] + SSQ[(2 * fq + 1) * 128 + 16 * u + fr];
                tsum += xor16_f(tsum, lane); tsum += xor32_f(tsum, lane);
                const float rs = rsqrtf(tsum * (1.f / 256.f) + EPS);
#pragma unroll
                for (int pt = 0; pt < 2; ++pt) *(LAS v2u*)(stg + 1024 * u + stg_acc + 16 * ((2 * pt + stg_c) ^ stg_x)) = (v2u){pk2(ay[pt][u][0] * rs, ay[pt][u][1] * rs), pk2(ay[pt][u][2] * rs, ay[pt][u][3] * rs)}; }
            bf16* yb = YN + (size_t)(it.row0 + zl) * DI + 256 * it.g + hp0 + 8 * zck;
#pragma unroll
            for (int i = 0; i < 8; ++i) if (i < nlt) *(GAS v4u*)(yb + (size_t)(16 * i) * DI) = *(const LAS v4u*)(stg + 1024 * i + stg_lin); }
    }
}


constexpr size_t SC_LSUM = 0;
constexpr size_t SC_LSUB = SC_LSUM + (size_t)NB * NCH * DR * 2 * 4;
constexpr size_t SC_LAB = SC_LSUB + (size_t)NB * NCH * 8 * DR * 2 * 4;
template <bool FINAL>
__device__ __forceinline__ void lru_phase(unsigned char* ws, float* out, LAS unsigned char* lds, int j, int tid0, int, int wave) {
    const bf16* G = (const bf16*)(ws + WS_ZX); const bf16* XRAW = G + (size_t)T * DR; bf16* YL = (bf16*)(ws + WS_YN);
    const bf16* WAX = (const bf16*)(ws + WS_W) + WE_LRU0 + (size_t)j * WE_LEND + WE_LAX;
    float* LSUM = (float*)(ws + WS_SCR + SC_LSUM); float* LSUB = (float*)(ws + WS_SCR + SC_LSUB); unsigned* LAB = (unsigned*)(ws + WS_SCR + SC_LAB); const float* LCF = (const float*)(ws + WS_LCF) + (size_t)j * DR;
    const float* cw = arg_in(I_LCW) + (size_t)j * 4 * DR; const float* cb = arg_in(I_LCB) + (size_t)j * DR;
    const float* ba = arg_in(I_LBA) + (size_t)j * DR; const float* bx = arg_in(I_LBX) + (size_t)j * DR;
    LAS bf16* WL = (LAS bf16*)lds;
    LAS bf16* XR = WL + 256 * XS;
    LAS bf16* GL = XR + 128 * XS;
    LAS float* WSUM = (LAS float*)(GL + 128 * XS);
    LAS float* CHC = WSUM + 8 * 128 * 2;
    const int nitems = FINAL ? N_CITEMS + 8 : N_CITEMS;
    int kb_staged = -1;
    bool srep_ = false;
    for (int item = blockIdx.x; item < nitems; item += gridDim.x) {
        int tid = tid0; asm volatile("" : "+v"(tid));
        const int lane = tid & 63, fr = lane & 15, fq = lane >> 4;
        const bool samp = item >= N_CITEMS;
        int b = 0, c = -1, kb, Q = 128, row0 = TP;
        if (!samp) { const SsdItem it = ssd_item(item); kb = it.g; c = it.c; b = it.b; Q = it.Q; row0 = it.row0; }
        else kb = item - N_CITEMS;
        if (FINAL && !samp) {
            const int c4 = tid & 31, rg = tid >> 5, nrg = Q / 8, r0 = 8 * rg, dg4 = kb * 128 + 4 * c4;
            LAS float* QS = (LAS float*)lds;
            LAS float* HINL = QS + 16 * 128 * 2;
            __syncthreads();
            v4u ab[8]; v2u gq[8];
            v2f cs_[NCH - 1];
            if (tid < 128) { const int dg = kb * 128 + tid;
#pragma unroll
                for (int cp = 0; cp < NCH - 1; ++cp) { const v2f t = *(const GAS v2f*)(LSUM + ((size_t)(b * NCH + (cp < c ? cp : 0)) * DR + dg) * 2); const float mk = cp < c ? 1.f : 0.f;
                    cs_[cp].x = 1.f + mk * (t.x - 1.f); cs_[cp].y = mk * t.y; } }
            { const int rr = rg < nrg ? r0 : 0;
              const unsigned* labp = LAB + (size_t)(row0 + rr) * DR + dg4; const bf16* gp = G + (size_t)(row0 + rr) * DR + dg4;
#pragma unroll
              for (int i = 0; i < 8; ++i) { ab[i] = *(const GAS v4u*)(labp + (size_t)i * DR); gq[i] = *(const GAS v2u*)(gp + (size_t)i * DR); } }
            if (tid < 128) { float h = 0.f;
#pragma unroll
                for (int cp = 0; cp < NCH - 1; ++cp) h = cs_[cp].x * h + cs_[cp].y;
                HINL[tid] = h; }
            float av[8][4]; v4f A4 = (v4f){1.f, 1.f, 1.f, 1.f}, H4 = (v4f){0.f, 0.f, 0.f, 0.f};
#pragma unroll
            for (int i = 0; i < 8; ++i) { const v4u w = ab[i];
                av[i][0] = __expf(bflo(w.x)); av[i][1] = __expf(bflo(w.y)); av[i][2] = __expf(bflo(w.z)); av[i][3] = __expf(bflo(w.w));
                const v4f a4 = (v4f){av[i][0], av[i][1], av[i][2], av[i][3]}, b4 = (v4f){bfhi(w.x), bfhi(w.y), bfhi(w.z), bfhi(w.w)};
                H4 = a4 * H4 + b4; A4 = A4 * a4; }
            if (rg < nrg) { *(LAS v4f*)(QS + (rg * 128 + 4 * c4) * 2) = (v4f){A4.x, H4.x, A4.y, H4.y}; *(LAS v4f*)(QS + (rg * 128 + 4 * c4) * 2 + 4) = (v4f){A4.z, H4.z, A4.w, H4.w}; }
            __syncthreads();
            if (rg < nrg) {
                v4f h4 = *(const LAS v4f*)(HINL + 4 * c4);
                for (int qq = 0; qq < rg; ++qq) { const v4f s0 = *(const LAS v4f*)(QS + (qq * 128 + 4 * c4) * 2), s1 = *(const LAS v4f*)(QS + (qq * 128 + 4 * c4) * 2 + 4);
                    h4 = (v4f){s0.x * h4.x + s0.y, s0.z * h4.y + s0.w, s1.x * h4.z + s1.y, s1.z * h4.w + s1.w}; }
                bf16* yp = YL + (size_t)(row0 + r0) * DR + dg4;
#pragma unroll
                for (int i = 0; i < 8; ++i) { const v4u w = ab[i]; const v4f a4 = (v4f){av[i][0], av[i][1], av[i][2], av[i][3]}, b4 = (v4f){bfhi(w.x), bfhi(w.y), bfhi(w.z), bfhi(w.w)};
                    h4 = a4 * h4 + b4;
                    const v4f g4 = (v4f){bflo(gq[i].x), bfhi(gq[i].x), bflo(gq[i].y), bfhi(gq[i].y)}, y4 = h4 * g4;
                    *(GAS v2u*)(yp + (size_t)i * DR) = (v2u){pk2(y4.x, y4.y), pk2(y4.z, y4.w)}; }
                if (c == NCH - 1 && rg == nrg - 1) *(GAS v4f*)(out + O_PLH + ((size_t)j * NB + b) * DR + dg4) = h4;
            }
            continue;
        }
        __syncthreads();
        if (kb != kb_staged) { const GAS v4u* src = (const GAS v4u*)(WAX + (size_t)kb * 256 * 128); v4u wv[8];
#pragma unroll
          for (int i = 0; i < 8; ++i) wv[i] = src[tid + NTHR * i];
#pragma unroll
          for (int i = 0; i < 8; ++i) { const int e = tid + NTHR * i; *(LAS v4u*)(WL + (e >> 4) * XS + 8 * (e & 15)) = wv[i]; }
          if (tid < 128) { CHC[tid] = LCF[kb * 128 + tid]; CHC[128 + tid] = ba[kb * 128 + tid]; CHC[256 + tid] = bx[kb * 128 + tid]; }
          kb_staged = kb; }
        v2f cs_[NCH - 1], ws_[7];
        const bool do_hin = FINAL && !samp && tid < 128;
        if (do_hin) {
#pragma unroll
            for (int cp = 0; cp < NCH - 1; ++cp) cs_[cp] = cp < c ? *(const GAS v2f*)(LSUM + ((size_t)(b * NCH + cp) * DR + kb * 128 + tid) * 2) : (v2f){1.f, 0.f};
#pragma unroll
            for (int ww = 0; ww < 7; ++ww) ws_[ww] = *(const GAS v2f*)(LSUB + (((size_t)(b * NCH + c) * 8 + ww) * DR + kb * 128 + tid) * 2); }
        v4u gv[4];
        if (FINAL) {
#pragma unroll
            for (int i = 0; i < 4; ++i) { const int e = tid + NTHR * i; if (e < Q * 16) gv[i] = *(const GAS v4u*)(G + (size_t)(row0 + (e >> 4)) * DR + kb * 128 + 8 * (e & 15)); } }
        for (int rp_ = 0; rp_ < ((!FINAL && (SUBREP & 64)) ? 2 : 1); ++rp_) { asm volatile("" ::: "memory");
        if (!samp) {
            const int c8 = tid & 15, rg = tid >> 4, s0 = 4 * rg, cc = kb * 128 + 8 * c8;
            if (s0 < Q) {
                const bf16* src = XRAW + (size_t)(row0 + s0) * DR + cc; const int tfirst = row0 - b * LP + s0;
                v4u raw[7];
#pragma unroll
                for (int i = 0; i < 3; ++i) { const bool ok = tfirst >= 3 - i; const v4u t = *(const GAS v4u*)(src + (ptrdiff_t)(ok ? i - 3 : 0) * DR); raw[i] = ok ? t : (v4u){0u, 0u, 0u, 0u}; }
#pragma unroll
                for (int i = 0; i < 4; ++i) raw[3 + i] = *(const GAS v4u*)(src + (size_t)i * DR);
                v4f wv[4][2], bv[2];
#pragma unroll
                for (int t = 0; t < 4; ++t) { wv[t][0] = *(const GAS v4f*)(cw + (size_t)t * DR + cc); wv[t][1] = *(const GAS v4f*)(cw + (size_t)t * DR + cc + 4); }
                bv[0] = *(const GAS v4f*)(cb + cc); bv[1] = *(const GAS v4f*)(cb + cc + 4);
                if (!FINAL && c == NCH - 1 && s0 + 4 == Q) { float* cso = out + O_PLC + (((size_t)j * NB + b) * 3) * DR + cc;
#pragma unroll
                    for (int i = 0; i < 3; ++i) { const v4u w = raw[4 + i]; float* o = cso + (size_t)i * DR;
                        *(GAS v4f*)o = (v4f){bflo(w.x), bfhi(w.x), bflo(w.y), bfhi(w.y)}; *(GAS v4f*)(o + 4) = (v4f){bflo(w.z), bfhi(w.z), bflo(w.w), bfhi(w.w)}; } }
                unsigned ow[4][4];
#pragma unroll
                for (int kp = 0; kp < 4; ++kp) { const int k = 2 * kp;
                    const v2f w0 = (v2f){wv[0][k >> 2][k & 3], wv[0][k >> 2][(k & 3) + 1]}, w1 = (v2f){wv[1][k >> 2][k & 3], wv[1][k >> 2][(k & 3) + 1]},
                              w2 = (v2f){wv[2][k >> 2][k & 3], wv[2][k >> 2][(k & 3) + 1]}, w3 = (v2f){wv[3][k >> 2][k & 3], wv[3][k >> 2][(k & 3) + 1]}, bb = (v2f){bv[k >> 2][k & 3], bv[k >> 2][(k & 3) + 1]};
#define RAW2(i) ((v2f){bf_elem(raw[i], k), bf_elem(raw[i], k + 1)})
                    v2f x0 = RAW2(0), x1 = RAW2(1), x2 = RAW2(2);
#pragma unroll
                    for (int i = 0; i < 4; ++i) { const v2f x3 = RAW2(3 + i); const v2f t = bb + w0 * x0 + w1 * x1 + w2 * x2 + w3 * x3; ow[i][kp] = pk2(t.x, t.y); x0 = x1; x1 = x2; x2 = x3; }
#undef RAW2
                }
#pragma unroll
                for (int i = 0; i < 4; ++i) *(LAS v4u*)(XR + (s0 + i) * XS + 8 * c8) = (v4u){ow[i][0], ow[i][1], ow[i][2], ow[i][3]};
            }
        } else {
            const int ch = tid & 127, sub = tid >> 7, cc = kb * 128 + ch, nr = Q / 4, s0 = sub * nr;
            const float w0 = cw[cc], w1 = cw[DR + cc], w2 = cw[2 * DR + cc], w3 = cw[3 * DR + cc], bias = cb[cc];
            {
                const float* spb = arg_in(I_SLC) + ((size_t)j * NS * 3) * DR + cc; float* opb = out + O_SLC + ((size_t)j * NS * 3) * DR + cc;
#pragma unroll 8
                for (int s = s0; s < s0 + nr; ++s) { const float* sp = spb + (size_t)s * 3 * DR;
                    const float q0 = sp[0], q1 = sp[DR], q2 = sp[2 * DR], x3 = bf2f(XRAW[(size_t)(TP + s) * DR + cc]);
                    XR[s * XS + ch] = (bf16)f2bf(bias + w0 * q0 + w1 * q1 + w2 * q2 + w3 * x3);
                    float* op = opb + (size_t)s * 3 * DR; op[0] = q1; op[DR] = q2; op[2 * DR] = x3; }
            }
        }
        }
        if (FINAL) {
#pragma unroll
            for (int i = 0; i < 4; ++i) { const int e = tid + NTHR * i; if (e < Q * 16) *(LAS v4u*)(GL + (e >> 4) * XS + 8 * (e & 15)) = gv[i]; } }
        if (do_hin) { float h = 0.f;
#pragma unroll
            for (int cp = 0; cp < NCH - 1; ++cp) h = cs_[cp].x * h + cs_[cp].y;
            WSUM[tid] = h;
#pragma unroll
            for (int ww = 0; ww < 7; ++ww) { h = ws_[ww].x * h + ws_[ww].y; WSUM[(ww + 1) * 128 + tid] = h; } }
        __syncthreads();
        const bool act = 16 * wave < Q; const int l0 = 16 * wave;
        if (act) {
            pg8::f32x4 acc[16];
            for (int rm_ = 0; rm_ < ((SUBREP & 128) ? 2 : 1); ++rm_) { asm volatile("" ::: "memory");
#pragma unroll
            for (int nt = 0; nt < 16; ++nt) acc[nt] = (pg8::f32x4){0.f, 0.f, 0.f, 0.f};
#pragma unroll
            for (int kk = 0; kk < 4; ++kk) { const bf16x8 af = *(const LAS bf16x8*)(XR + (l0 + fr) * XS + 32 * kk + 8 * fq);
#pragma unroll
                for (int nt = 0; nt < 16; ++nt) { const bf16x8 wf = *(const LAS bf16x8*)(WL + (16 * nt + fr) * XS + 32 * kk + 8 * fq);
                    acc[nt] = __builtin_amdgcn_mfma_f32_16x16x32_bf16(af, wf, acc[nt], 0, 0, 0); }
                __builtin_amdgcn_sched_barrier(0); }
            }
            if (samp) {
                if (FINAL) { const float* h0p = arg_in(I_SLH) + (size_t)j * NS * DR; float* hop = out + O_SLH + (size_t)j * NS * DR;
#pragma unroll 1
                    for (int nt = 0; nt < 8; ++nt) { const int d = 16 * nt + fr, dg = kb * 128 + d; const float cfac = CHC[d], bav = CHC[128 + d], bxv = CHC[256 + d];
                        const pg8::f32x4 ga = nt == 0 ? acc[0] : nt == 1 ? acc[1] : nt == 2 ? acc[2] : nt == 3 ? acc[3] : nt == 4 ? acc[4] : nt == 5 ? acc[5] : nt == 6 ? acc[6] : acc[7];
                        const pg8::f32x4 gx = nt == 0 ? acc[8] : nt == 1 ? acc[9] : nt == 2 ? acc[10] : nt == 3 ? acc[11] : nt == 4 ? acc[12] : nt == 5 ? acc[13] : nt == 6 ? acc[14] : acc[15];
#pragma unroll
                        for (int q = 0; q < 4; ++q) { const int l = l0 + 4 * fq + q;
                            const float rg = sigmoid_f(ga[q] + bav), ig = sigmoid_f(gx[q] + bxv), la = -cfac * rg, av = __expf(la), mult = __builtin_amdgcn_sqrtf(one_minus_exp2x(la, av));
                            const float bt = mult * ig * bf2f(XR[l * XS + d]);
                            const float h = av * h0p[(size_t)l * DR + dg] + bt; hop[(size_t)l * DR + dg] = h;
                            GL[l * XS + d] = (bf16)f2bf(h * bf2f(GL[l * XS + d])); } } }
            } else {
                for (int rg_ = 0; rg_ < ((!FINAL && (SUBREP & 256)) ? 2 : 1); ++rg_) { asm volatile("" ::: "memory");
#pragma unroll
                for (int nt = 0; nt < 8; ++nt) { const int d = 16 * nt + fr, dg = kb * 128 + d; const float cfac = CHC[d], bav = CHC[128 + d], bxv = CHC[256 + d];
                    float aq[4], bq[4], A = 1.f, H = 0.f;
#pragma unroll
                    for (int q = 0; q < 4; q += 2) { const int l = l0 + 4 * fq + q; v2f av2, bt2, la2;
                        lru_gate2((v2f){acc[nt][q], acc[nt][q + 1]}, (v2f){acc[nt + 8][q], acc[nt + 8][q + 1]}, bav, bxv, cfac, (v2f){bf2f(XR[l * XS + d]), bf2f(XR[(l + 1) * XS + d])}, av2, bt2, la2);
                        aq[q] = av2.x; aq[q + 1] = av2.y; bq[q] = bt2.x; bq[q + 1] = bt2.y;
                        H = av2.x * H + bt2.x; H = av2.y * H + bt2.y; A *= av2.x * av2.y;
                        if (!FINAL) { LAB[(size_t)(row0 + l) * DR + dg] = pk2(la2.x, bt2.x); LAB[(size_t)(row0 + l + 1) * DR + dg] = pk2(la2.y, bt2.y); } }
                    const float Ap = xor16_f(A, lane), Hp = xor16_f(H, lane);
                    const bool odd = (fq & 1) != 0;
                    const float AT = A * Ap, HT = odd ? A * Hp + H : Ap * H + Hp;
                    const float A01 = xor32_f(AT, lane), H01 = xor32_f(HT, lane);
                    const float Aex = fq == 0 ? 1.f : fq == 1 ? Ap : fq == 2 ? A01 : Ap * A01, Hex = fq == 0 ? 0.f : fq == 1 ? Hp : fq == 2 ? H01 : Ap * H01 + Hp;
                    if (!FINAL) { if (fq == 3) { const v2f tot = (v2f){A01 * AT, AT * H01 + HT};
                            *(LAS v2f*)(WSUM + (wave * 128 + d) * 2) = tot; } }
                    else { float h = Aex * WSUM[wave * 128 + d] + Hex;
#pragma unroll
                        for (int q = 0; q < 4; ++q) { const int l = l0 + 4 * fq + q; h = aq[q] * h + bq[q];
                            GL[l * XS + d] = (bf16)f2bf(h * bf2f(GL[l * XS + d]));
                            if (c == NCH - 1 && l == Q - 1) out[O_PLH + ((size_t)j * NB + b) * DR + dg] = h; } }
                    __builtin_amdgcn_sched_barrier(0); }
                }
            }
        }
        if (!FINAL) { __syncthreads();
            if (tid < 128) { float A = 1.f, H = 0.f; const int nw = Q / 16;
                for (int ww = 0; ww < nw; ++ww) { const v2f sm = *(const LAS v2f*)(WSUM + (ww * 128 + tid) * 2); H = sm.x * H + sm.y; A *= sm.x; }
                *(GAS v2f*)(LSUM + ((size_t)(b * NCH + c) * DR + kb * 128 + tid) * 2) = (v2f){A, H}; } }
        if (FINAL && act) { LDS_WAIT();
#pragma unroll
            for (int k = 0; k < 4; ++k) { const int ci = lane + 64 * k, rr = l0 + (ci >> 4), c16 = ci & 15;
                *(GAS v4u*)(YL + (size_t)(row0 + rr) * DR + kb * 128 + 8 * c16) = *(const LAS v4u*)(GL + rr * XS + 8 * c16); } }
        if (FINAL && (SUBREP & 16) && samp && !srep_) { srep_ = true; item -= gridDim.x; }
    }
}

__device__ __forceinline__ void lru_sample_item(unsigned char* ws, float* out, LAS unsigned char* lds, int j, int kb, int rgp, int tid, int wave) {
    const bf16* G = (const bf16*)(ws + WS_ZX); const bf16* XRAW = G + (size_t)T * DR; bf16* YL = (bf16*)(ws + WS_YN);
    const bf16* WAX = (const bf16*)(ws + WS_W) + WE_LRU0 + (size_t)j * WE_LEND + WE_LAX + (size_t)kb * 256 * 128;
    const float* LCF = (const float*)(ws + WS_LCF) + (size_t)j * DR;
    const float* cw = arg_in(I_LCW) + (size_t)j * 4 * DR; const float* cb = arg_in(I_LCB) + (size_t)j * DR;
    const float* ba = arg_in(I_LBA) + (size_t)j * DR; const float* bx = arg_in(I_LBX) + (size_t)j * DR;
    LAS bf16* XR = (LAS bf16*)(lds + 32768);
    LAS bf16* GLs = XR + 16 * XS;
    const int lane = tid & 63, fr = lane & 15, fq = lane >> 4, s0 = 16 * rgp, d = 16 * wave + fr, dg = kb * 128 + d;
    float h0v[4];
    { const float* h0p = arg_in(I_SLH) + (size_t)j * NS * DR;
#pragma unroll
      for (int q = 0; q < 4; ++q) h0v[q] = h0p[(size_t)(s0 + 4 * fq + q) * DR + dg]; }
    const float cfac = LCF[dg], bav = ba[dg], bxv = bx[dg];
    bf16x8 wa[4], wx[4];
#pragma unroll
    for (int kk = 0; kk < 4; ++kk) { wa[kk] = *(const GAS bf16x8*)(WAX + (size_t)(16 * wave + fr) * 128 + 32 * kk + 8 * fq); wx[kk] = *(const GAS bf16x8*)(WAX + (size_t)(128 + 16 * wave + fr) * 128 + 32 * kk + 8 * fq); }
    __syncthreads();
    { const int rr = tid >> 5, c4 = tid & 31, cc = kb * 128 + 4 * c4, s = s0 + rr;
      const float* sp = arg_in(I_SLC) + (((size_t)j * NS + s) * 3) * DR + cc; float* op = out + O_SLC + (((size_t)j * NS + s) * 3) * DR + cc;
      const v4f q0 = *(const GAS v4f*)sp, q1 = *(const GAS v4f*)(sp + DR), q2 = *(const GAS v4f*)(sp + 2 * DR);
      const v2u xr = *(const GAS v2u*)(XRAW + (size_t)(TP + s) * DR + cc), gg = *(const GAS v2u*)(G + (size_t)(TP + s) * DR + cc);
      const v4f w0 = *(const GAS v4f*)(cw + cc), w1 = *(const GAS v4f*)(cw + DR + cc), w2 = *(const GAS v4f*)(cw + 2 * DR + cc), w3 = *(const GAS v4f*)(cw + 3 * DR + cc), bb = *(const GAS v4f*)(cb + cc);
      const v4f x3 = (v4f){bflo(xr.x), bfhi(xr.x), bflo(xr.y), bfhi(xr.y)};
      const v4f t = bb + w0 * q0 + w1 * q1 + w2 * q2 + w3 * x3;
      *(GAS v4f*)op = q1; *(GAS v4f*)(op + DR) = q2; *(GAS v4f*)(op + 2 * DR) = x3;
      *(LAS v2u*)(XR + rr * XS + 4 * c4) = (v2u){pk2(t.x, t.y), pk2(t.z, t.w)};
      *(LAS v2u*)(GLs + rr * XS + 4 * c4) = gg; }
    __syncthreads();
    pg8::f32x4 aa = (pg8::f32x4){0.f, 0.f, 0.f, 0.f}, ax = aa;
#pragma unroll
    for (int kk = 0; kk < 4; ++kk) { const bf16x8 af = *(const LAS bf16x8*)(XR + fr * XS + 32 * kk + 8 * fq);
        aa = __builtin_amdgcn_mfma_f32_16x16x32_bf16(af, wa[kk], aa, 0, 0, 0); ax = __builtin_amdgcn_mfma_f32_16x16x32_bf16(af, wx[kk], ax, 0, 0, 0); }
    float* hop = out + O_SLH + (size_t)j * NS * DR;
#pragma unroll
    for (int q = 0; q < 4; ++q) { const int l = 4 * fq + q;
        const float rgt = sigmoid_f(aa[q] + bav), ig = sigmoid_f(ax[q] + bxv), la = -cfac * rgt, av = __expf(la), mult = __builtin_amdgcn_sqrtf(one_minus_exp2x(la, av));
        const float bt = mult * ig * bf2f(XR[l * XS + d]);
        const float h = av * h0v[q] + bt; hop[(size_t)(s0 + l) * DR + dg] = h;
        YL[(size_t)(TP + s0 + l) * DR + dg] = (bf16)f2bf(h * bf2f(GLs[l * XS + d])); }
}

__device__ __forceinline__ void lru_phase_b(unsigned char* ws, float* out, LAS unsigned char* lds, int j, int tid0, int wave) {
    const bf16* G = (const bf16*)(ws + WS_ZX); bf16* YL = (bf16*)(ws + WS_YN);
    const float* LSUM = (const float*)(ws + WS_SCR + SC_LSUM); const unsigned* LAB = (const unsigned*)(ws + WS_SCR + SC_LAB);
    int tid = tid0; asm volatile("" : "+v"(tid));
    const int c4 = tid & 31, rg = tid >> 5;
    LAS float* QS = (LAS float*)lds;
    LAS float* HINL = QS + 16 * 128 * 2;
    v4u abn[8]; v2u gqn[8];
#define LB_ISSUE(item_) { const SsdItem it_ = ssd_item(item_); const int rr_ = rg < it_.Q / 8 ? 8 * rg : 0; \
        const unsigned* labp_ = LAB + (size_t)(it_.row0 + rr_) * DR + it_.g * 128 + 4 * c4; const bf16* gp_ = G + (size_t)(it_.row0 + rr_) * DR + it_.g * 128 + 4 * c4; \
        _Pragma("unroll") for (int i = 0; i < 8; ++i) { abn[i] = *(const GAS v4u*)(labp_ + (size_t)i * DR); gqn[i] = *(const GAS v2u*)(gp_ + (size_t)i * DR); } }
    int item = blockIdx.x;
    if (item < N_CITEMS) LB_ISSUE(item)
    for (; item < N_CITEMS; item += gridDim.x) {
        const SsdItem it = ssd_item(item); const int b = it.b, c = it.c, kb = it.g, Q = it.Q, row0 = it.row0;
        const int nrg = Q / 8, r0 = 8 * rg, dg4 = kb * 128 + 4 * c4;
        v2f cs_[NCH - 1];
        if (tid < 128) { const int dg = kb * 128 + tid;
#pragma unroll
            for (int cp = 0; cp < NCH - 1; ++cp) { const v2f t = *(const GAS v2f*)(LSUM + ((size_t)(b * NCH + (cp < c ? cp : 0)) * DR + dg) * 2); const float mk = cp < c ? 1.f : 0.f;
                cs_[cp].x = 1.f + mk * (t.x - 1.f); cs_[cp].y = mk * t.y; } }
        v4u ab[8]; v2u gq[8];
#pragma unroll
        for (int i = 0; i < 8; ++i) { ab[i] = abn[i]; gq[i] = gqn[i]; }
        if (item + (int)gridDim.x < N_CITEMS) LB_ISSUE(item + (int)gridDim.x)
        __syncthreads();
        if (tid < 128) { float h = 0.f;
#pragma unroll
            for (int cp = 0; cp < NCH - 1; ++cp) h = cs_[cp].x * h + cs_[cp].y;
            HINL[tid] = h; }
        float av[8][4]; v4f A4 = (v4f){1.f, 1.f, 1.f, 1.f}, H4 = (v4f){0.f, 0.f, 0.f, 0.f};
#pragma unroll
        for (int i = 0; i < 8; ++i) { const v4u w = ab[i];
            av[i][0] = __expf(bflo(w.x)); av[i][1] = __expf(bflo(w.y)); av[i][2] = __expf(bflo(w.z)); av[i][3] = __expf(bflo(w.w));
            const v4f a4 = (v4f){av[i][0], av[i][1], av[i][2], av[i][3]}, b4 = (v4f){bfhi(w.x), bfhi(w.y), bfhi(w.z), bfhi(w.w)};
            H4 = a4 * H4 + b4; A4 = A4 * a4; }
        if (rg < nrg) { *(LAS v4f*)(QS + (rg * 128 + 4 * c4) * 2) = (v4f){A4.x, H4.x, A4.y, H4.y}; *(LAS v4f*)(QS + (rg * 128 + 4 * c4) * 2 + 4) = (v4f){A4.z, H4.z, A4.w, H4.w}; }
        __syncthreads();
        if (rg < nrg) {
            v4f h4 = *(const LAS v4f*)(HINL + 4 * c4);
            for (int qq = 0; qq < rg; ++qq) { const v4f s0 = *(const LAS v4f*)(QS + (qq * 128 + 4 * c4) * 2), s1 = *(const LAS v4f*)(QS + (qq * 128 + 4 * c4) * 2 + 4);
                h4 = (v4f){s0.x * h4.x + s0.y, s0.z * h4.y + s0.w, s1.x * h4.z + s1.y, s1.z * h4.w + s1.w}; }
            bf16* yp = YL + (size_t)(row0 + r0) * DR + dg4;
#pragma unroll
            for (int i = 0; i < 8; ++i) { const v4u w = ab[i]; const v4f a4 = (v4f){av[i][0], av[i][1], av[i][2], av[i][3]}, b4 = (v4f){bfhi(w.x), bfhi(w.y), bfhi(w.z), bfhi(w.w)};
                h4 = a4 * h4 + b4;
                const v4f g4 = (v4f){bflo(gq[i].x), bfhi(gq[i].x), bflo(gq[i].y), bfhi(gq[i].y)}, y4 = h4 * g4;
                *(GAS v2u*)(yp + (size_t)i * DR) = (v2u){pk2(y4.x, y4.y), pk2(y4.z, y4.w)}; }
            if (c == NCH - 1 && rg == nrg - 1) *(GAS v4f*)(out + O_PLH + ((size_t)j * NB + b) * DR + dg4) = h4;
        }
    }
#undef LB_ISSUE
    for (; item < N_CITEMS + 64; item += gridDim.x) { const int si = item - N_CITEMS; lru_sample_item(ws, out, lds, j, si & 7, si >> 3, tid, wave); }
}
#define RLX_AGENT __ATOMIC_RELAXED, __HIP_MEMORY_SCOPE_AGENT
#define XB_TMO      128
#define XB_XCNT(j)  (256  + 64 * (j))
#define XB_XSUB(j)  (1280 + 64 * (j))
#define XB_XGEN(j)  (2304 + 64 * (j))
#define XB_TOP      3328
#define XB_TOPGEN   3392
#define XCD_BAR_WORDS 3456
#define XB_SPIN_CAP (1u << 18)

__device__ __forceinline__ unsigned xb_ld(unsigned* p)              { return __hip_atomic_load(p, __ATOMIC_RELAXED, __HIP_MEMORY_SCOPE_AGENT); }
__device__ __forceinline__ unsigned xb_add(unsigned* p, unsigned v) { return __hip_atomic_fetch_add(p, v, __ATOMIC_RELAXED, __HIP_MEMORY_SCOPE_AGENT); }
__device__ __forceinline__ unsigned xb_xcc_id() { return (unsigned)__builtin_amdgcn_s_getreg((3 << 11) | 20) & 0xFu; }
#define XB_SPIN(cond, bar) do { unsigned _sp = 0; while (cond) { __builtin_amdgcn_s_sleep(1); \
    if ((++_sp & 255u) == 0u) { if (xb_ld(&(bar)[XB_TMO])) break; if (_sp > XB_SPIN_CAP) { atomicAdd(&(bar)[XB_TMO], 1u); break; } } } } while (0)

struct XcdBarrier {
    unsigned* bar; unsigned x;
    volatile LAS unsigned* st;
};

__device__ __forceinline__ XcdBarrier xcd_barrier_post(unsigned* bar, volatile LAS unsigned* st) {
    XcdBarrier b; b.bar = bar; b.x = xb_xcc_id(); b.st = st;
    if (threadIdx.x == 0) (void)xb_add(&bar[XB_XCNT(b.x)], 1u);
    return b;
}
__device__ __forceinline__ void xcd_barrier_complete(unsigned* bar, unsigned x, unsigned& nloc, unsigned& nx) {
    const unsigned G = gridDim.x * gridDim.y * gridDim.z;
    unsigned sum, cnt, mine, sp = 0u;
    for (;;) {
        sum = 0u; cnt = 0u; mine = 0u;
#pragma unroll
        for (unsigned j = 0; j < 16; ++j) { const unsigned c = xb_ld(&bar[XB_XCNT(j)]); sum += c; cnt += (c > 0u) ? 1u : 0u; mine = (j == x) ? c : mine; }
        if (sum == G) break;
        __builtin_amdgcn_s_sleep(1);
        if ((++sp & 255u) == 0u) { if (xb_ld(&bar[XB_TMO])) break; if (sp > XB_SPIN_CAP) { atomicAdd(&bar[XB_TMO], 1u); break; } }
    }
    nloc = mine > 0u ? mine : 1u; nx = cnt > 0u ? cnt : 1u;
}

__device__ __forceinline__ void xcd_barrier(const XcdBarrier& b) {
    asm volatile("s_waitcnt vmcnt(0)" ::: "memory");
    __syncthreads();
    if (threadIdx.x == 0) {
        unsigned* bar = b.bar;
        __builtin_amdgcn_s_waitcnt(0);
        unsigned nloc = b.st[0], nx = b.st[1];
        if (nloc == 0u) { xcd_barrier_complete(bar, b.x, nloc, nx); b.st[0] = nloc; b.st[1] = nx; }
        const unsigned old = xb_add(&bar[XB_XSUB(b.x)], 1u);
        const unsigned gen = old / nloc;
        if (old + 1u == (gen + 1u) * nloc) {
            __builtin_amdgcn_fence(__ATOMIC_RELEASE, "agent");
            asm volatile("s_waitcnt vmcnt(0)" ::: "memory");
            const unsigned og = xb_add(&bar[XB_TOP], 1u);
            const unsigned tg = og / nx;
            if (og + 1u == (tg + 1u) * nx) xb_add(&bar[XB_TOPGEN], 1u);
            else XB_SPIN(xb_ld(&bar[XB_TOPGEN]) == tg, bar);
            __builtin_amdgcn_fence(__ATOMIC_ACQUIRE, "agent");
            xb_add(&bar[XB_XGEN(b.x)], 1u);
            asm volatile("s_waitcnt vmcnt(0)" ::: "memory");
        } else {
            XB_SPIN(xb_ld(&bar[XB_XGEN(b.x)]) == gen, bar);
            __builtin_amdgcn_fence(__ATOMIC_ACQUIRE, "agent");
            asm volatile("s_waitcnt vmcnt(0)" ::: "memory");
        }
    }
    __syncthreads();
}

typedef float f32x16 __attribute__((ext_vector_type(16)));
constexpr int SG_SP = 136, SG_WREG = 2 * 32 * SG_SP * 2;
template <int K, int RT, class Epi>
__device__ __forceinline__ void small_gemm(LAS unsigned char* lds, const bf16* A, const bf16* Bt, int rt0, int nrt, int ct0, int nct, const Epi& E) {
    static_assert(RT == 1 && K % 1024 == 0, "small_gemm shape");
    int tid_ = threadIdx.x; asm volatile("" : "+v"(tid_));
    const int tid = tid_, lane = tid & 63, wave = __builtin_amdgcn_readfirstlane(tid >> 6), r = lane & 31, hh = lane >> 5, c16 = lane & 15, rs = lane >> 4;
    constexpr int KW = K / 8, NBAT = KW / 128;
    LAS bf16* As = (LAS bf16*)(lds + wave * SG_WREG); LAS bf16* Bs = As + 32 * SG_SP;
    LAS float* Pw = (LAS float*)(lds + wave * SG_WREG);
    const int ntiles = nrt * nct;
    v4u sa[8], sb[8];
#define SG_ISSUE(tile_, b_) { const bf16* ap_ = A + (size_t)(32 * (rt0 + (tile_) / nct) + rs) * K + wave * KW + 128 * (b_) + 8 * c16; \
        const bf16* bp_ = Bt + (size_t)(32 * (ct0 + (tile_) % nct) + rs) * K + wave * KW + 128 * (b_) + 8 * c16; \
        _Pragma("unroll") for (int i = 0; i < 8; ++i) { sa[i] = *(const GAS v4u*)(ap_ + (size_t)(4 * i) * K); sb[i] = *(const GAS v4u*)(bp_ + (size_t)(4 * i) * K); } }
    int tile = blockIdx.x;
    if (tile < ntiles) SG_ISSUE(tile, 0)
    for (; tile < ntiles; tile += gridDim.x) {
        const int row0 = 32 * (rt0 + tile / nct), col0 = 32 * (ct0 + tile % nct);
        f32x16 acc;
#pragma unroll
        for (int i = 0; i < 16; ++i) acc[i] = 0.f;
        __syncthreads();
#pragma unroll 1
        for (int b = 0; b < NBAT; ++b) {
#pragma unroll
            for (int i = 0; i < 8; ++i) { *(LAS v4u*)(As + (4 * i + rs) * SG_SP + 8 * c16) = sa[i]; *(LAS v4u*)(Bs + (4 * i + rs) * SG_SP + 8 * c16) = sb[i]; }
            bf16x8 af[8], bfr[8];
#pragma unroll
            for (int i = 0; i < 8; ++i) { af[i] = *(const LAS bf16x8*)(As + r * SG_SP + 16 * i + 8 * hh); bfr[i] = *(const LAS bf16x8*)(Bs + r * SG_SP + 16 * i + 8 * hh); }
            if (b + 1 < NBAT) SG_ISSUE(tile, b + 1)
            else if (tile + (int)gridDim.x < ntiles) SG_ISSUE(tile + (int)gridDim.x, 0)
#pragma unroll
            for (int i = 0; i < 8; ++i) acc = __builtin_amdgcn_mfma_f32_32x32x16_bf16(af[i], bfr[i], acc, 0, 0, 0);
        }
#pragma unroll
        for (int i = 0; i < 16; ++i) Pw[((i & 3) + 8 * (i >> 2) + 4 * hh) * 33 + r] = acc[i];
        __syncthreads();
#pragma unroll
        for (int e = 0; e < 2; ++e) { const int idx = tid + 512 * e, rr = idx >> 5, cc = idx & 31; float v = 0.f;
#pragma unroll
            for (int w = 0; w < 8; ++w) v += *(const LAS float*)(lds + w * SG_WREG + (rr * 33 + cc) * 4);
            E.elem(row0 + rr, col0 + cc, v); }
    }
#undef SG_ISSUE
}
constexpr int TM = 16384;
__device__ __forceinline__ void touch_region(const void* p, size_t bytes, int gthread, int nthreads) {
    const GAS v4u* q = (const GAS v4u*)p; const size_t n = bytes / 16;
    for (size_t i = gthread; i < n; i += (size_t)nthreads * 4) { v4u a = q[i], b = (i + nthreads < n) ? q[i + nthreads] : a, c = (i + 2 * (size_t)nthreads < n) ? q[i + 2 * (size_t)nthreads] : a, d = (i + 3 * (size_t)nthreads < n) ? q[i + 3 * (size_t)nthreads] : a;
        asm volatile("" :: "v"(a), "v"(b), "v"(c), "v"(d)); }
}
template <int N, int K, class Epi>
__device__ __forceinline__ void run_gemm(LAS unsigned char* lds, const bf16* A, const bf16* Bt, const Epi& E) {
    pg8::Gemm g{A, Bt, TM, N, K}; pg8::StaticOrder S; S.init(TM, N, (int)gridDim.x, (int)blockIdx.x);
    pg8::gemm_phase<Epi, pg8::StaticOrder, true, true>(lds, g, S, E);
    small_gemm<K, 1>(lds, A, Bt, TM / 32, (T - TM) / 32, 0, N / 32, E);
    if (SUBREP & 512) { asm volatile("" ::: "memory"); small_gemm<K, 1>(lds, A, Bt, TM / 32, (T - TM) / 32, 0, N / 32, E); }
}
__global__ void __launch_bounds__(NTHR, 2) mk_fwd(Args args) {
    extern __shared__ __attribute__((aligned(16))) unsigned char lds_raw[];
    LAS unsigned char* lds = (LAS unsigned char*)lds_raw;
    if (threadIdx.x < 2) ((LAS unsigned*)(lds + LDS_MISC_OFF))[threadIdx.x] = 0u;
    __syncthreads();
    const XcdBarrier bar = xcd_barrier_post((unsigned*)(args.ws + WS_CTL) + CW_BAR, (volatile LAS unsigned*)(lds + LDS_MISC_OFF));
    for (int ph = args.ph_lo, rep = 0; ph < args.ph_hi; ++ph) {
        if (ph > 0 && ((ph - 1) / PL) % 2 == 1 && (ph - 1) % PL == 3) continue;
        if (ph == args.ph_lo + 1 && rep == 0) cg::this_grid().sync();
        else if (ph > args.ph_lo || rep) xcd_barrier(bar);
        int tid = threadIdx.x; asm volatile("" : "+v"(tid));
        unsigned char* ws = args.ws; asm volatile("" : "+s"(ws));
        const int lane = tid & 63, wave = __builtin_amdgcn_readfirstlane(tid >> 6);
        const int G = gridDim.x, gw = blockIdx.x * NWAVES + wave, NGW = G * NWAVES;
        bf16* WB = (bf16*)(ws + WS_W); bf16* XB = (bf16*)(ws + WS_XB); float* RS = (float*)(ws + WS_RS); bf16* Mb = (bf16*)(ws + WS_M);
        bf16* ZX = (bf16*)(ws + WS_ZX); float* DT = (float*)(ws + WS_DT); bf16* YN = (bf16*)(ws + WS_YN);
        if (ph == 0) { p0_prologue(args, lds, gw, NGW, wave, lane); if (((REP_MASK >> 6) & 1) && rep == 0) { rep = 1; --ph; } else rep = 0; continue; }
        const int i = (ph - 1) / PL, k = (ph - 1) % PL, j = i >> 1; const bool ssd = (i & 1) == 0;
        bf16* wl = ssd ? WB + WE_SSD0 + (size_t)j * WE_SEND : WB + WE_LRU0 + (size_t)j * WE_LEND;
        bf16* wf = WB + WE_FFN0 + (size_t)i * WE_FEND;
        if (k == 0) {
            if (ssd) { pg8::EpiSsdIn E{ZX, DT, RS}; run_gemm<ZXW, DM>(lds, XB, wl + WE_SIN, E);
                small_gemm<DM, 1>(lds, XB, wl + WE_SIN, 0, T / 32, ZXW / 32, 1, E); }
            else { pg8::EpiLruIn E{ZX, ZX + (size_t)T * DR, RS, arg_in(I_LBIN) + (size_t)j * 2048}; run_gemm<2048, DM>(lds, XB, wl + WE_LIN, E); }
        } else if (k == 4) {
            if (ssd) { pg8::EpiM E{Mb, nullptr}; run_gemm<DM, DI>(lds, YN, wl + WE_SOUT, E); }
            else { pg8::EpiM E{Mb, arg_in(I_LBOUT) + (size_t)j * DM}; run_gemm<DM, DR>(lds, YN, wl + WE_LOUT, E); }
        } else if (k == 5) { if (TOUCH_W) touch_region(wf, (size_t)WE_FEND * 2, blockIdx.x * NTHR + tid, G * NTHR);
            resid_phase(args, arg_in(I_NMPOST) + (size_t)i * DM, false, gw, NGW, lane);
        } else if (k == 6) { pg8::EpiFfn1 E{ZX, RS}; run_gemm<DFF, DM>(lds, XB, wf + WE_F1, E);
        } else if (k == 7) { pg8::EpiM E{Mb, nullptr}; run_gemm<DM, DFF>(lds, ZX, wf + WE_F2, E);
        } else if (k == 8) { resid_phase(args, arg_in(I_NFPOST) + (size_t)i * DM, i == 3, gw, NGW, lane);
        }
        else if (ssd && k == 1) ssd_phase_a(ws, args.out, lds, j, tid, lane, wave);
        else if (ssd && k == 2) ssd_phase_b(ws, args.out, j, tid);
        else if (ssd && k == 3) ssd_phase_c(ws, args.out, lds, j, tid, lane, wave);
        else if (!ssd && k == 1) lru_phase<false>(ws, args.out, lds, j, tid, lane, wave);
        else if (!ssd && k == 2) lru_phase_b(ws, args.out, lds, j, tid, wave);
        if (REP_MASK) { const int kind = (k == 0 || k == 4 || k == 6 || k == 7) ? 0 : (ssd && k >= 1 && k <= 3) ? k : (!ssd && k >= 1 && k <= 2) ? 3 + k : 9;
            if (((REP_MASK >> kind) & 1) && rep == 0) { rep = 1; --ph; } else rep = 0; }
    }
}

__global__ void k_ssd_conv(const bf16* __restrict__ ZX, const float* __restrict__ st, const float* __restrict__ cw, const float* __restrict__ cb,
                           float* __restrict__ XBC, float* __restrict__ o_p, float* __restrict__ o_s) {
    const int r = blockIdx.x, c = blockIdx.y * 256 + threadIdx.x;
    float x0, x1, x2; const float x3 = bf2f(ZX[(size_t)r * ZXW + DI + c]);
    if (r < TP) { const int t = r % LP;
        x2 = t >= 1 ? bf2f(ZX[(size_t)(r - 1) * ZXW + DI + c]) : 0.f; x1 = t >= 2 ? bf2f(ZX[(size_t)(r - 2) * ZXW + DI + c]) : 0.f; x0 = t >= 3 ? bf2f(ZX[(size_t)(r - 3) * ZXW + DI + c]) : 0.f;
        if (t >= LP - 3) o_p[((size_t)(r / LP) * 3 + (t - (LP - 3))) * CONVD + c] = x3;
    } else { const int s = r - TP; const float* sp = st + (size_t)s * 3 * CONVD + c; x0 = sp[0]; x1 = sp[CONVD]; x2 = sp[2 * CONVD];
        float* op = o_s + (size_t)s * 3 * CONVD + c; op[0] = x1; op[CONVD] = x2; op[2 * CONVD] = x3; }
    const float v = cb[c] + cw[c] * x0 + cw[CONVD + c] * x1 + cw[2 * CONVD + c] * x2 + cw[3 * CONVD + c] * x3;
    XBC[(size_t)r * CONVD + c] = silu_f(v);
}
__global__ void __launch_bounds__(64) k_ssd_scan(const float* __restrict__ DT, const float* __restrict__ XBC, const float* __restrict__ h0,
                                                 const float* __restrict__ dt_bias, const float* __restrict__ a_log, const float* __restrict__ dsk,
                                                 float* __restrict__ Y, float* __restrict__ o_ph, float* __restrict__ o_sh) {
    const int q = blockIdx.x / NH, h = blockIdx.x % NH, p = threadIdx.x, g = h / 4;
    const int row0 = seq_row0(q), L = seq_len(q);
    float hs[NST];
    if (q < NB) {
#pragma unroll
        for (int n = 0; n < NST; ++n) hs[n] = 0.f;
    } else { const float* hp = h0 + (((size_t)(q - NB) * NH + h) * HD + p) * NST;
#pragma unroll
        for (int n = 0; n < NST; n += 4) { const float4 v = *(const float4*)(hp + n); hs[n] = v.x; hs[n + 1] = v.y; hs[n + 2] = v.z; hs[n + 3] = v.w; } }
    const float Aneg = -__expf(a_log[h]), dtb = dt_bias[h], Dh = dsk[h];
    for (int t = 0; t < L; ++t) {
        const size_t row = (size_t)(row0 + t);
        const float dtv = softplus_f(DT[row * 32 + h] + dtb);
        const float dA = __expf(dtv * Aneg);
        const float xv = XBC[row * CONVD + h * HD + p], xdt = xv * dtv;
        const float* Bp = XBC + row * CONVD + DI + g * NST; const float* Cp = Bp + NG * NST;
        float y = 0.f;
#pragma unroll
        for (int n = 0; n < NST; ++n) { hs[n] = fmaf(hs[n], dA, xdt * Bp[n]); y = fmaf(Cp[n], hs[n], y); }
        Y[row * DI + h * HD + p] = y + Dh * xv;
    }
    float* op = (q < NB ? o_ph + (((size_t)q * NH + h) * HD + p) * NST : o_sh + (((size_t)(q - NB) * NH + h) * HD + p) * NST);
#pragma unroll
    for (int n = 0; n < NST; n += 4) *(float4*)(op + n) = make_float4(hs[n], hs[n + 1], hs[n + 2], hs[n + 3]);
}
__global__ void k_ssd_gate_norm(const float* __restrict__ Y, const bf16* __restrict__ ZX, bf16* __restrict__ YN) {
    const int wv = blockIdx.x * 4 + (threadIdx.x >> 6), lane = threadIdx.x & 63, r = wv / NG, g = wv % NG, c = g * 256 + lane * 4;
    const float4 y = *(const float4*)(Y + (size_t)r * DI + c); const v2u zz = *(const v2u*)(ZX + (size_t)r * ZXW + c);
    float4 v = make_float4(y.x * silu_f(bflo(zz.x)), y.y * silu_f(bfhi(zz.x)), y.z * silu_f(bflo(zz.y)), y.w * silu_f(bfhi(zz.y)));
    const float s = wave_sum(v.x * v.x + v.y * v.y + v.z * v.z + v.w * v.w);
    const float rs = rsqrtf(s * (1.f / 256.f) + EPS);
    *(v2u*)(YN + (size_t)r * DI + c) = (v2u){pk2(v.x * rs, v.y * rs), pk2(v.z * rs, v.w * rs)};
}
__global__ void k_lru_conv(const bf16* __restrict__ XRAW, const float* __restrict__ st, const float* __restrict__ cw, const float* __restrict__ cb,
                           float* __restrict__ XR, float* __restrict__ o_p, float* __restrict__ o_s) {
    const int r = blockIdx.x, c = blockIdx.y * 256 + threadIdx.x;
    float x0, x1, x2; const float x3 = bf2f(XRAW[(size_t)r * DR + c]);
    if (r < TP) { const int t = r % LP;
        x2 = t >= 1 ? bf2f(XRAW[(size_t)(r - 1) * DR + c]) : 0.f; x1 = t >= 2 ? bf2f(XRAW[(size_t)(r - 2) * DR + c]) : 0.f; x0 = t >= 3 ? bf2f(XRAW[(size_t)(r - 3) * DR + c]) : 0.f;
        if (t >= LP - 3) o_p[((size_t)(r / LP) * 3 + (t - (LP - 3))) * DR + c] = x3;
    } else { const int s = r - TP; const float* sp = st + (size_t)s * 3 * DR + c; x0 = sp[0]; x1 = sp[DR]; x2 = sp[2 * DR];
        float* op = o_s + (size_t)s * 3 * DR + c; op[0] = x1; op[DR] = x2; op[2 * DR] = x3; }
    XR[(size_t)r * DR + c] = cb[c] + cw[c] * x0 + cw[DR + c] * x1 + cw[2 * DR + c] * x2 + cw[3 * DR + c] * x3;
}
__global__ void k_lru_gates(const float* __restrict__ XR, const float* __restrict__ wa, const float* __restrict__ ba, const float* __restrict__ wx, const float* __restrict__ bx,
                            const float* __restrict__ lam, float* __restrict__ AV, float* __restrict__ BV) {
    const int r = blockIdx.x, d = blockIdx.y * 256 + threadIdx.x, k = d >> 7, dd = d & 127;
    const float* xr = XR + (size_t)r * DR + k * 128; const float* wap = wa + (size_t)k * 128 * 128 + dd; const float* wxp = wx + (size_t)k * 128 * 128 + dd;
    float sa = ba[d], sx = bx[d];
    for (int c = 0; c < 128; ++c) { const float xv = xr[c]; sa = fmaf(xv, wap[c * 128], sa); sx = fmaf(xv, wxp[c * 128], sx); }
    const float rg = sigmoid_f(sa), ig = sigmoid_f(sx);
    const float log_a = -8.0f * rg * softplus_f(-lam[d]);
    const float av = __expf(log_a), mult = sqrtf(-expm1f(2.f * log_a));
    AV[(size_t)r * DR + d] = av; BV[(size_t)r * DR + d] = mult * ig * XR[(size_t)r * DR + d];
}
__global__ void k_lru_scan(const float* __restrict__ AV, const float* __restrict__ BV, const bf16* __restrict__ Gt, const float* __restrict__ h0,
                           bf16* __restrict__ YL, float* __restrict__ o_p, float* __restrict__ o_s) {
    const int q = blockIdx.x, d = blockIdx.y * 256 + threadIdx.x, row0 = seq_row0(q), L = seq_len(q);
    float h = q < NB ? 0.f : h0[(size_t)(q - NB) * DR + d];
    for (int t = 0; t < L; ++t) { const size_t row = (size_t)(row0 + t);
        h = fmaf(AV[row * DR + d], h, BV[row * DR + d]);
        YL[row * DR + d] = (bf16)f2bf(h * bf2f(Gt[row * DR + d])); }
    if (q < NB) o_p[(size_t)q * DR + d] = h; else o_s[(size_t)(q - NB) * DR + d] = h;
}

extern "C" void kernel_launch(void* const* d_in, const int* in_sizes, int n_in, void* d_out, int out_size, void* d_ws, size_t ws_size, hipStream_t stream) {
    static int grid = 0;
    if (grid == 0) {
        if (n_in != N_IN || (size_t)out_size != O_END || ws_size < WS_END) { fprintf(stderr, "kernel_launch: unexpected sizes n_in %d out %d ws %zu (need %zu)\n", n_in, out_size, ws_size, (size_t)WS_END); grid = -1; return; }
        int dev = 0, cus = 0, per_cu = 0;
        if (hipGetDevice(&dev) != hipSuccess || hipDeviceGetAttribute(&cus, hipDeviceAttributeMultiprocessorCount, dev) != hipSuccess) { grid = -1; return; }
        if (hipFuncSetAttribute((const void*)mk_fwd, hipFuncAttributeMaxDynamicSharedMemorySize, LDS_BYTES) != hipSuccess) { fprintf(stderr, "kernel_launch: hipFuncSetAttribute failed\n"); grid = -1; return; }
        if (hipOccupancyMaxActiveBlocksPerMultiprocessor(&per_cu, (const void*)mk_fwd, NTHR, LDS_BYTES) != hipSuccess || per_cu < 1) { fprintf(stderr, "kernel_launch: occupancy query %d\n", per_cu); grid = -1; return; }
        grid = cus;
    }
    if (grid < 0) return;
    const float* const* in = (const float* const*)d_in; float* out = (float*)d_out; unsigned char* ws = (unsigned char*)d_ws;
    (void)hipMemsetAsync(ws + WS_CTL, 0, CTL_ZERO_BYTES, stream);
    Args a{};
    for (int i = 0; i < N_IN; ++i) a.in[i] = in[i];
    a.out = out; a.ws = ws;
    bf16* ZX = (bf16*)(ws + WS_ZX); float* DT = (float*)(ws + WS_DT); bf16* YN = (bf16*)(ws + WS_YN);
    float* SCR = (float*)(ws + WS_SCR);
    constexpr size_t SZ_X = (size_t)T * DM;
    int ph = 0;
    while (ph < NPH) {
        const int i = ph ? (ph - 1) / PL : -1, k = ph ? (ph - 1) % PL : -1, j = i >> 1;
        if (false) {
            if (k == 1) {
            if ((i & 1) == 0) {
                float* XBC = SCR; float* Y = SCR + (size_t)T * CONVD;
                hipLaunchKernelGGL(k_ssd_conv, dim3(T, CONVD / 256), dim3(256), 0, stream, ZX, in[I_SSC] + (size_t)j * NS * 3 * CONVD, in[I_SCW] + (size_t)j * 4 * CONVD, in[I_SCB] + (size_t)j * CONVD,
                                   XBC, out + O_PSC + (size_t)j * NB * 3 * CONVD, out + O_SSC + (size_t)j * NS * 3 * CONVD);
                hipLaunchKernelGGL(k_ssd_scan, dim3(NSEQ * NH), dim3(64), 0, stream, DT, XBC, in[I_SSH] + (size_t)j * NS * NH * HD * NST, in[I_SDTB] + j * NH, in[I_SALOG] + j * NH, in[I_SD] + j * NH,
                                   Y, out + O_PSH + (size_t)j * NB * NH * HD * NST, out + O_SSH + (size_t)j * NS * NH * HD * NST);
                hipLaunchKernelGGL(k_ssd_gate_norm, dim3(T * NG / 4), dim3(256), 0, stream, Y, ZX, YN);
            } else {
                float* XR = SCR; float* AV = SCR + SZ_X; float* BV = SCR + 2 * SZ_X;
                hipLaunchKernelGGL(k_lru_conv, dim3(T, DR / 256), dim3(256), 0, stream, ZX + (size_t)T * DR, in[I_SLC] + (size_t)j * NS * 3 * DR, in[I_LCW] + (size_t)j * 4 * DR, in[I_LCB] + (size_t)j * DR,
                                   XR, out + O_PLC + (size_t)j * NB * 3 * DR, out + O_SLC + (size_t)j * NS * 3 * DR);
                hipLaunchKernelGGL(k_lru_gates, dim3(T, DR / 256), dim3(256), 0, stream, XR, in[I_LWA] + (size_t)j * 8 * 128 * 128, in[I_LBA] + (size_t)j * DR, in[I_LWX] + (size_t)j * 8 * 128 * 128, in[I_LBX] + (size_t)j * DR,
                                   in[I_LLAM] + (size_t)j * DR, AV, BV);
                hipLaunchKernelGGL(k_lru_scan, dim3(NSEQ, DR / 256), dim3(256), 0, stream, AV, BV, ZX, in[I_SLH] + (size_t)j * NS * DR, YN, out + O_PLH + (size_t)j * NB * DR, out + O_SLH + (size_t)j * NS * DR);
            }
            }
            ++ph; continue;
        }
        int hi = ph + 1;
        hi = NPH;
        a.ph_lo = ph; a.ph_hi = hi;
        void* kargs[] = {(void*)&a};
        const hipError_t e = hipLaunchCooperativeKernel((const void*)mk_fwd, dim3(grid), dim3(NTHR), kargs, LDS_BYTES, stream);
        if (e != hipSuccess) fprintf(stderr, "kernel_launch: cooperative launch failed: %s (grid %d)\n", hipGetErrorString(e), grid);
        ph = hi;
    }
}
```

Baseline: 2.850 ms.

## Tile weight and FFN-hidden layouts, fuse LRU phases, prefetch prologue and conv loads

Weights are now stored in a 16x32 tiled layout, and the FFN1 epilogue writes the hidden activations in the same tiled form, so GEMM staging loads read contiguous 1 KiB blocks. The FFN2 GEMM reads its A operand tiled to match. The two LRU phases are merged into one phase that passes chunk aggregates between blocks through flags and spin-waits, which removes a grid barrier. Smaller changes: the prologue RMSNorm prefetches the next row, SSD conv loads are issued ahead of the dt loads, the LDS transpose gets a bank swizzle, and the BC transpose stores are made narrower. The cost is more complex indexing and a spin-wait dependency between blocks in the LRU phase.

```diff
diff --git a/kernel.hip b/kernel.hip
--- a/kernel.hip
+++ b/kernel.hip
@@ -26,7 +26,8 @@
 typedef unsigned short bf16;
 
 constexpr size_t MiB = 1u << 20;
-constexpr size_t WS_CTL = 0, CTL_ZERO_BYTES = 32768;
+constexpr size_t WS_CTL = 0, CTL_ZERO_BYTES = 49152;
+constexpr int CW_LFLG = 8192;
 constexpr size_t WS_LCF = 512 * 1024;
 constexpr size_t WE_SIN = 0, WE_SOUT = WE_SIN + (size_t)NPAD_SSD * DM, WE_SEND = WE_SOUT + (size_t)DM * DI;
 constexpr size_t WE_LIN = 0, WE_LAX = WE_LIN + (size_t)2048 * DM, WE_LOUT = WE_LAX + (size_t)8 * 256 * 128, WE_LEND = WE_LOUT + (size_t)DM * DR;
@@ -130,7 +131,7 @@
 };
 __device__ __forceinline__ unsigned cvt_pk_bf16(float lo, float hi) { return ::pk2(lo, hi); }
 
-template <class Epi, class Sched, bool ALIGN_EPI = false, bool SP2 = false>
+template <class Epi, class Sched, bool ALIGN_EPI = false, bool SP2 = false, bool TILED_A = false>
 __device__ __forceinline__ void gemm_phase(PG8_LAS unsigned char* lds, const Gemm g, const Sched& S, const Epi& E) {
     int tid_ = threadIdx.x; asm volatile("" : "+v"(tid_));
     const int tid = tid_, wid = __builtin_amdgcn_readfirstlane(tid >> 6), lane = tid & 63, wr = wid >> 2, wc = wid & 3, fr = lane & 15, fq = lane >> 4;
@@ -138,8 +139,10 @@
     unsigned voffA[2], voffB[2];
 #pragma unroll
     for (int i = 0; i < 2; ++i) { int R, C; stage_rc(tid * 16 + i * 8192, R, C); const int Rb = Epi::PERM ? ((R & ~31) + perm32(R & 31)) : R;
-        voffA[i] = (unsigned)(R * K + C) * 2u; voffB[i] = (unsigned)(Rb * K + C) * 2u; }
+        voffA[i] = TILED_A ? (unsigned)((R >> 4) * (K / 32) * 1024 + (C >> 5) * 1024 + ((R & 15) * 4 + ((C & 31) >> 3)) * 16) : (unsigned)(R * K + C) * 2u; voffB[i] = (unsigned)((Rb >> 4) * (K / 32) * 1024 + (C >> 5) * 1024 + ((Rb & 15) * 4 + ((C & 31) >> 3)) * 16); }
     const size_t kstep = (size_t)(BK * 2);
+    const size_t kstepA = TILED_A ? (size_t)2048 : kstep;
+    const size_t kstepB = 2048;
     const size_t hstep = (size_t)HALF * K * 2;
     const size_t tstep = 2 * hstep;
     const unsigned ldsw = (unsigned)wid * 1024u;
@@ -174,13 +177,13 @@
         PG8_STAGE(PG8_SB(0, 0), cB, voffB); PG8_STAGE(PG8_SB(0, 1), cB + hstep, voffB); PG8_STAGE(PG8_SA(0, 0), cA, voffA); PG8_STAGE(PG8_SA(0, 1), cA + hstep, voffA);
         if (wr == 1) PG8_BAR;
         PG8_WAIT_V(2); PG8_BAR;
-        PG8_STAGE(PG8_SB(1, 0), cB + kstep, voffB); PG8_STAGE(PG8_SA(1, 0), cA + kstep, voffA); PG8_STAGE(PG8_SB(1, 1), cB + hstep + kstep, voffB);
+        PG8_STAGE(PG8_SB(1, 0), cB + kstepB, voffB); PG8_STAGE(PG8_SA(1, 0), cA + kstepA, voffA); PG8_STAGE(PG8_SB(1, 1), cB + hstep + kstepB, voffB);
         PG8_WAIT_V(6); PG8_BAR;
     } else {
         PG8_STAGE(PG8_SB(0, 0), cB, voffB); PG8_STAGE(PG8_SA(0, 0), cA, voffA); PG8_STAGE(PG8_SB(0, 1), cB + hstep, voffB); PG8_STAGE(PG8_SA(0, 1), cA + hstep, voffA);
         if (wr == 1) PG8_BAR;
         PG8_WAIT_V(4); PG8_BAR;
-        PG8_STAGE(PG8_SB(1, 0), cB + kstep, voffB); PG8_STAGE(PG8_SA(1, 0), cA + kstep, voffA); PG8_STAGE(PG8_SB(1, 1), cB + hstep + kstep, voffB);
+        PG8_STAGE(PG8_SB(1, 0), cB + kstepB, voffB); PG8_STAGE(PG8_SA(1, 0), cA + kstepA, voffA); PG8_STAGE(PG8_SB(1, 1), cB + hstep + kstepB, voffB);
         PG8_WAIT_V(6); PG8_BAR;
     }
     for (;;) {
@@ -188,9 +191,9 @@
         const char* nA = has_next ? (const char*)g.A + (size_t)nxt.pm * tstep : cA; const char* nB = has_next ? (const char*)g.Bt + (size_t)nxt.pn * tstep : cB;
         for (int t = 0; t < nt; t += 2) {
             const bool last = (t == nt - 2);
-            const char* a1 = cA + (size_t)(t + 1) * kstep;
-            const char* a2 = last ? nA : cA + (size_t)(t + 2) * kstep; const char* b2 = last ? nB : cB + (size_t)(t + 2) * kstep;
-            const char* a3 = a2 + kstep; const char* b3 = b2 + kstep;
+            const char* a1 = cA + (size_t)(t + 1) * kstepA;
+            const char* a2 = last ? nA : cA + (size_t)(t + 2) * kstepA; const char* b2 = last ? nB : cB + (size_t)(t + 2) * kstepB;
+            const char* a3 = a2 + kstepA; const char* b3 = b2 + kstepB;
             if (last && has_next) S.a_ready(nxt);
             if constexpr (SP2) {
             PG8_LDB(B0, 0, 0); PG8_LDB(B1, 0, 1); PG8_SCHED; PG8_LDA(At, 0, 0); PG8_STAGE(PG8_SA(1, 1), a1 + hstep, voffA);
@@ -312,13 +315,14 @@
 #pragma unroll
         for (int ai = 0; ai < 2; ++ai)
 #pragma unroll
-            for (int m = 0; m < 4; ++m) { const int r = row0 + ai * HALF + m * 16; bf16_t* rowp = H1 + (size_t)r * DFF + col0;
+            for (int m = 0; m < 4; ++m) {
+                bf16_t* tp = H1 + ((size_t)(u.pm * 16 + wr * 4 + ai * 8 + m) * (DFF / 32) + u.pn * 8 + wc) * 512 + (fr * 4 + fq) * 8;
 #pragma unroll
                 for (int bj = 0; bj < 2; ++bj) { f32x4 v0 = acc[ai][bj][m][0], v1 = acc[ai][bj][m][1];
 #pragma unroll
                     for (int j = 0; j < 4; ++j) { v0[j] = fmaxf(v0[j], 0.f); v0[j] *= v0[j]; v1[j] = fmaxf(v1[j], 0.f); v1[j] *= v1[j]; }
                     u32x4 w; w.x = cvt_pk_bf16(v0[0], v0[1]); w.y = cvt_pk_bf16(v0[2], v0[3]); w.z = cvt_pk_bf16(v1[0], v1[1]); w.w = cvt_pk_bf16(v1[2], v1[3]);
-                    EPI_STORE16(rowp + bj * HALF, w); } }
+                    EPI_STORE16(tp + bj * 4 * 512, w); } }
     }
 };
 struct EpiM {
@@ -371,13 +375,15 @@
 #pragma unroll
     for (int i = 0; i < 16; ++i) v[i] = (n0 + c4 < N) ? *(const GAS v4f*)(W + (size_t)(k0 + 4 * i + rq) * ldw + n0 + c4) : (v4f){0.f, 0.f, 0.f, 0.f};
 #pragma unroll
-    for (int i = 0; i < 16; ++i) { const float sc = scale ? scale[k0 + 4 * i + rq] : 1.f; *(LAS v4f*)(scr + (4 * i + rq) * TP_PITCH + c4) = v[i] * sc; }
+    for (int i = 0; i < 16; ++i) { const float sc = scale ? scale[k0 + 4 * i + rq] : 1.f; *(LAS v4f*)(scr + (4 * i + rq) * TP_PITCH + ((c4 + 4 * (((4 * i + rq) >> 3) & 7)) & 63)) = v[i] * sc; }
     LDS_WAIT(); asm volatile("" ::: "memory");
     const int c = lane & 7;
 #pragma unroll
-    for (int jj = 0; jj < 8; ++jj) { const int n = (lane >> 3) + 8 * jj; const LAS float* sp = scr + (8 * c) * TP_PITCH + n;
+    for (int jj = 0; jj < 8; ++jj) { const int n = (lane >> 3) + 8 * jj; const LAS float* sp = scr + (8 * c) * TP_PITCH + ((n + 4 * c) & 63);
         v4u o; o.x = pk2(sp[0 * TP_PITCH], sp[1 * TP_PITCH]); o.y = pk2(sp[2 * TP_PITCH], sp[3 * TP_PITCH]); o.z = pk2(sp[4 * TP_PITCH], sp[5 * TP_PITCH]); o.w = pk2(sp[6 * TP_PITCH], sp[7 * TP_PITCH]);
-        if (n0 + n < N) *(GAS v4u*)(WT + (size_t)(row_off + n0 + n) * ldt + k0 + 8 * c) = o; }
+        const int ng = row_off + n0 + n, kk = k0 + 8 * c;
+        const size_t eo = ldt > 128 ? ((size_t)(ng >> 4) * (ldt / 32) + (kk >> 5)) * 512 + ((ng & 15) * 4 + ((kk & 31) >> 3)) * 8 : (size_t)ng * ldt + kk;
+        if (n0 + n < N) *(GAS v4u*)(WT + eo) = o; }
     LDS_WAIT(); asm volatile("" ::: "memory");
 }
 constexpr int IT_SIN = (DM / 64) * ((INDIM + 63) / 64), IT_SOUT = (DI / 64) * (DM / 64), IT_LIN = (DM / 64) * (2048 / 64), IT_LAX = 8 * 2 * 4, IT_LOUT = (DR / 64) * (DM / 64),
@@ -404,19 +410,25 @@
         ((GAS v4u*)(WB + WE_SSD0 + (size_t)j * WE_SEND + WE_SIN + (size_t)INDIM * DM))[o] = (v4u){0u, 0u, 0u, 0u}; }
     for (int idx = gw * 64 + lane; idx < 2 * DR; idx += NGW * 64) ((float*)(a.ws + WS_LCF))[idx] = 8.0f * softplus_f(-arg_in(I_LLAM)[idx]);
     float* X = (float*)(a.ws + WS_X); bf16* XB = (bf16*)(a.ws + WS_XB); float* RS = (float*)(a.ws + WS_RS);
+#define P0_SRC(r_) ((r_) < TP ? (((r_) % LP) < NMETA ? arg_in(I_META) + (size_t)((r_) % LP) * DM : arg_in(I_XP) + ((size_t)((r_) / LP) * SEQ + (((r_) % LP) - NMETA)) * DM) : arg_in(I_XS) + (size_t)((r_) - TP) * DM)
+    v4f vn[4];
+    if (gw < T) { const float* src = P0_SRC(gw);
+#pragma unroll
+        for (int j = 0; j < 4; ++j) vn[j] = ((const GAS v4f*)src)[lane + 64 * j]; }
     for (int r = gw; r < T; r += NGW) {
-        const float* src;
-        if (r < TP) { const int b = r / LP, t = r % LP; src = t < NMETA ? arg_in(I_META) + (size_t)t * DM : arg_in(I_XP) + ((size_t)b * SEQ + (t - NMETA)) * DM; }
-        else src = arg_in(I_XS) + (size_t)(r - TP) * DM;
         v4f v[4]; float s = 0.f;
 #pragma unroll
-        for (int j = 0; j < 4; ++j) { v[j] = ((const GAS v4f*)src)[lane + 64 * j]; s += (v[j].x * v[j].x + v[j].y * v[j].y) + (v[j].z * v[j].z + v[j].w * v[j].w); }
+        for (int j = 0; j < 4; ++j) { v[j] = vn[j]; s += (v[j].x * v[j].x + v[j].y * v[j].y) + (v[j].z * v[j].z + v[j].w * v[j].w); }
+        if (r + NGW < T) { const float* src = P0_SRC(r + NGW);
+#pragma unroll
+            for (int j = 0; j < 4; ++j) vn[j] = ((const GAS v4f*)src)[lane + 64 * j]; }
         const float msx = wave_sum(s) * (1.f / DM) + EPS, rsx = rsqrtf(msx);
         if (lane == 0) RS[r] = sqrtf(msx);
 #pragma unroll
         for (int j = 0; j < 4; ++j) {
             ((GAS v2u*)(XB + (size_t)r * DM))[lane + 64 * j] = (v2u){pk2(v[j].x * rsx, v[j].y * rsx), pk2(v[j].z * rsx, v[j].w * rsx)}; }
     }
+#undef P0_SRC
 }
 __device__ __forceinline__ void resid_phase(const Args& a, const float* g, bool last, int gw, int NGW, int lane) {
     bf16* XB = (bf16*)(a.ws + WS_XB); float* RS = (float*)(a.ws + WS_RS); const bf16* Mb = (const bf16*)(a.ws + WS_M);
@@ -501,17 +513,14 @@
 
 __device__ __forceinline__ float bf_elem(const v4u& w, int k) { const unsigned x = k < 2 ? w.x : k < 4 ? w.y : k < 6 ? w.z : w.w; return (k & 1) ? bfhi(x) : bflo(x); }
 #define XT_SWZ(row) (((row) >> 4) & 7)
-template <bool ROWMAJOR>
-__device__ __forceinline__ void ssd_conv_lane(const bf16* src  , bool hasprev, const float* cw, const float* cb, int cc, LAS bf16* dst, int s0, int swz, float* cso  , int Q) {
-    v4u raw[19];
-#pragma unroll
-    for (int i = 0; i < 3; ++i) { const v4u t = *(const GAS v4u*)(src + (ptrdiff_t)(hasprev ? i - 3 : 0) * ZXW); raw[i] = hasprev ? t : (v4u){0u, 0u, 0u, 0u}; }
-#pragma unroll
-    for (int i = 0; i < 16; ++i) raw[3 + i] = *(const GAS v4u*)(src + (size_t)i * ZXW);
+struct NoMid { __device__ __forceinline__ void operator()() const {} };
+template <bool ROWMAJOR, class Mid>
+__device__ __forceinline__ void ssd_conv_lane(const bf16* src  , bool hasprev, const float* cw, const float* cb, int cc, LAS bf16* dst, int s0, int swz, float* cso  , int Q, const Mid& mid, const v4u (&raw)[19]) {
     v4f wv[4][2], bv[2];
 #pragma unroll
     for (int t = 0; t < 4; ++t) { wv[t][0] = *(const GAS v4f*)(cw + (size_t)t * CONVD + cc); wv[t][1] = *(const GAS v4f*)(cw + (size_t)t * CONVD + cc + 4); }
     bv[0] = *(const GAS v4f*)(cb + cc); bv[1] = *(const GAS v4f*)(cb + cc + 4);
+    mid();
     if (cso) {
 #pragma unroll
         for (int i = 0; i < 3; ++i) { float* o = cso + (size_t)i * CONVD + cc; const v4u w = raw[16 + i];
@@ -557,12 +566,7 @@
 #undef RAW2
 }
 __device__ __forceinline__ void ssd_conv_lane_bc(const bf16* src, bool hasprev, const float* cw, const float* cb, int cc, bf16* gdst  , bool toT,
-                                                 LAS bf16* dstT  , int s0, int swz, float* cso  , int Q) {
-    v4u raw[19];
-#pragma unroll
-    for (int i = 0; i < 3; ++i) { const v4u t = *(const GAS v4u*)(src + (ptrdiff_t)(hasprev ? i - 3 : 0) * ZXW); raw[i] = hasprev ? t : (v4u){0u, 0u, 0u, 0u}; }
-#pragma unroll
-    for (int i = 0; i < 16; ++i) raw[3 + i] = *(const GAS v4u*)(src + (size_t)i * ZXW);
+                                                 LAS bf16* dstT  , int s0, int swz, float* cso  , int Q, const v4u (&raw)[19]) {
     v4f wv[4][2], bv[2];
 #pragma unroll
     for (int t = 0; t < 4; ++t) { wv[t][0] = *(const GAS v4f*)(cw + (size_t)t * CONVD + cc); wv[t][1] = *(const GAS v4f*)(cw + (size_t)t * CONVD + cc + 4); }
@@ -575,7 +579,7 @@
 #define CW2(t) ((v2f){wv[t][k >> 2][k & 3], wv[t][k >> 2][(k & 3) + 1]})
     const int c0 = s0 >> 3;
     v2f xa[4], xb[4], xc[4], pv[4];
-    unsigned pw[8][4];
+    unsigned pw[8][2];
 #pragma unroll
     for (int kp = 0; kp < 4; ++kp) { const int k = 2 * kp; xa[kp] = RAW2(0); xb[kp] = RAW2(1); xc[kp] = RAW2(2); pv[kp] = (v2f){0.f, 0.f}; }
 #pragma unroll
@@ -586,12 +590,12 @@
             v2f e; e.x = __expf(-t.x); e.y = __expf(-t.y); e = e + 1.0f;
             v2f rr; rr.x = __builtin_amdgcn_rcpf(e.x); rr.y = __builtin_amdgcn_rcpf(e.y);
             const v2f v = t * rr; o[kp] = pg8::cvt_pk_bf16(v.x, v.y);
-            if (i & 1) { pw[k][(i >> 1) & 3] = pg8::cvt_pk_bf16(pv[kp].x, v.x); pw[k + 1][(i >> 1) & 3] = pg8::cvt_pk_bf16(pv[kp].y, v.y); } else pv[kp] = v;
+            if (i & 1) { pw[k][(i >> 1) & 1] = pg8::cvt_pk_bf16(pv[kp].x, v.x); pw[k + 1][(i >> 1) & 1] = pg8::cvt_pk_bf16(pv[kp].y, v.y); } else pv[kp] = v;
             xa[kp] = xb[kp]; xb[kp] = xc[kp]; xc[kp] = x3; }
         *(GAS v4u*)(gdst + (size_t)i * 128) = (v4u){o[0], o[1], o[2], o[3]};
-        if ((i & 7) == 7 && toT) { const int co = 8 * ((c0 + (i >> 3)) ^ swz);
-#pragma unroll
-            for (int ch = 0; ch < 8; ++ch) *(LAS v4u*)(dstT + ch * XS + co) = (v4u){pw[ch][0], pw[ch][1], pw[ch][2], pw[ch][3]}; }
+        if ((i & 3) == 3 && toT) { const int co = 8 * ((c0 + (i >> 3)) ^ swz) + 4 * ((i >> 2) & 1);
+#pragma unroll
+            for (int ch = 0; ch < 8; ++ch) *(LAS v2u*)(dstT + ch * XS + co) = (v2u){pw[ch][0], pw[ch][1]}; }
         if ((i & 3) == 3) __builtin_amdgcn_sched_barrier(0); }
     if (Q < 32 && toT) { const int z0 = 8 * ((c0 + 2) ^ swz), z1 = 8 * ((c0 + 3) ^ swz);
 #pragma unroll
@@ -599,15 +603,26 @@
 #undef CW2
 #undef RAW2
 }
+__device__ __forceinline__ void ssd_conv_issue(const bf16* ZX, int row0, int g, int Q, bool hasprev_chunk, int lane, int wave, v4u (&raw)[19]) {
+    const int cg = lane & 31, rh = lane >> 5, wq = wave & 3, s0 = 32 * wq + 16 * rh; const bool isx = wave < 4;
+    const int cc = isx ? 256 * g + 8 * cg : (cg < 16 ? DI + 128 * g + 8 * cg : DI + NG * NST + 128 * g + 8 * (cg - 16));
+    const int s0c = s0 < Q ? s0 : 0;
+    const bf16* src = ZX + (size_t)(row0 + s0c) * ZXW + DI + cc; const bool hasprev = hasprev_chunk || s0c > 0;
+#pragma unroll
+    for (int i = 0; i < 3; ++i) { const v4u t = *(const GAS v4u*)(src + (ptrdiff_t)(hasprev ? i - 3 : 0) * ZXW); raw[i] = hasprev ? t : (v4u){0u, 0u, 0u, 0u}; }
+#pragma unroll
+    for (int i = 0; i < 16; ++i) raw[3 + i] = *(const GAS v4u*)(src + (size_t)i * ZXW);
+}
+template <class Mid>
 __device__ __forceinline__ void ssd_conv_tile_a(const bf16* ZX, int row0, int g, int Q, bool hasprev, const float* cw, const float* cb, LAS bf16* XT, LAS bf16* BT, bf16* gBC,
-                                                float* cso_base, int lane, int wave) {
+                                                float* cso_base, int lane, int wave, const Mid& mid, const v4u (&raw)[19]) {
     const int cg = lane & 31, rh = lane >> 5, wq = wave & 3, s0 = 32 * wq + 16 * rh; const bool isx = wave < 4;
     const bool active = s0 < Q;
     const int cc = isx ? 256 * g + 8 * cg : (cg < 16 ? DI + 128 * g + 8 * cg : DI + NG * NST + 128 * g + 8 * (cg - 16));
     const bf16* src = ZX + (size_t)(row0 + s0) * ZXW + DI + cc;
     float* cso = (cso_base && s0 + 16 == Q) ? cso_base : nullptr;
-    if (isx) { if (active) ssd_conv_lane<false>(src, hasprev || s0 > 0, cw, cb, cc, XT + (8 * cg) * XS, s0, XT_SWZ(8 * cg), cso, Q); }
-    else { if (active) ssd_conv_lane_bc(src, hasprev || s0 > 0, cw, cb, cc, gBC + (cg < 16 ? 0 : 128 * 128) + (size_t)s0 * 128 + 8 * (cg & 15), cg < 16, BT + (8 * (cg & 15)) * XS, s0, XT_SWZ(8 * (cg & 15)), cso, Q); }
+    if (isx) { if (active) ssd_conv_lane<false>(src, hasprev || s0 > 0, cw, cb, cc, XT + (8 * cg) * XS, s0, XT_SWZ(8 * cg), cso, Q, mid, raw); }
+    else { if (active) ssd_conv_lane_bc(src, hasprev || s0 > 0, cw, cb, cc, gBC + (cg < 16 ? 0 : 128 * 128) + (size_t)s0 * 128 + 8 * (cg & 15), cg < 16, BT + (8 * (cg & 15)) * XS, s0, XT_SWZ(8 * (cg & 15)), cso, Q, raw); }
 }
 
 __device__ __forceinline__ void ssd_phase_a(unsigned char* ws, float* out, LAS unsigned char* lds, int j, int tid, int lane, int wave) {
@@ -621,28 +636,34 @@
     LAS float* CSL = DTL + 512;
     LAS float* WL = CSL + 512;
     const int tid0 = tid;
-    const int n_all = N_CITEMS + NS * NG, n_ext = (SUBREP & 4) ? n_all + NS * NG : (SUBREP & 32) ? n_all + 1024 : n_all;
-    for (int item_ = blockIdx.x; item_ < n_ext; item_ += gridDim.x) {
-        const int item = item_ < n_all ? item_ : (SUBREP & 32) ? item_ - n_all : item_ - NS * NG;
+    const int n_all = N_CITEMS + NS * NG;
+    v4u raw[19]; DtRaw dr; dr.r0 = 0.f; dr.r1 = 0.f;
+    int item = blockIdx.x;
+    if (item < N_CITEMS) { const SsdItem it0 = ssd_item(item); int tid_ = tid0; asm volatile("" : "+v"(tid_));
+        if (wave < 4) dr = ssd_dt_load(DT, it0.row0, it0.Q, 4 * it0.g + (wave & 3), tid_ & 63);
+        ssd_conv_issue(ZX, it0.row0, it0.g, it0.Q, it0.c > 0, tid_ & 63, wave, raw); }
+    for (; item < N_CITEMS; item += gridDim.x) {
         int tid = tid0; asm volatile("" : "+v"(tid));
         const int lane = tid & 63, fr = lane & 15, fq = lane >> 4;
         __syncthreads();
-        if (item < N_CITEMS) {
+        {
             const SsdItem it = ssd_item(item); const int Q = it.Q;
-            { float* cso = (it.c == NCH - 1) ? out + O_PSC + (((size_t)j * NB + it.b) * 3) * CONVD : nullptr;
-              ssd_conv_tile_a(ZX, it.row0, it.g, Q, it.c > 0, cw, cb, XWT, BT, BC + (size_t)item * 2 * 128 * 128, cso, lane, wave); }
-            if (wave >= 4) { const int hh = wave - 4, h = 4 * it.g + hh;
-                const float tot = ssd_dt_cs(DT, it.row0, Q, h, dtbias[h], -__expf(alog[h]), DTL + hh * 128, CSL + hh * 128, lane);
-                LDS_WAIT();
-                WL[hh * 128 + lane] = DTL[hh * 128 + lane] * __expf(tot - CSL[hh * 128 + lane]);
-                WL[hh * 128 + lane + 64] = DTL[hh * 128 + lane + 64] * __expf(tot - CSL[hh * 128 + lane + 64]);
-                if (lane == 0) DEC[(it.b * NCH + it.c) * NH + h] = __expf(tot); }
+            { const bool fuse = Q == 128; const int hq = 4 * it.g + (wave & 3); const float dtb_ = dtbias[hq], an_ = -__expf(alog[hq]);
+              auto dtwork = [&](const DtRaw& d_) { const int hh = wave; const float tot = ssd_dt_finish(d_, Q, dtb_, an_, DTL + hh * 128, CSL + hh * 128, lane);
+                  LDS_WAIT();
+                  WL[hh * 128 + lane] = DTL[hh * 128 + lane] * __expf(tot - CSL[hh * 128 + lane]);
+                  WL[hh * 128 + lane + 64] = DTL[hh * 128 + lane + 64] * __expf(tot - CSL[hh * 128 + lane + 64]);
+                  if (lane == 0) DEC[(it.b * NCH + it.c) * NH + hq] = __expf(tot); };
+              if (wave < 4 && !fuse) dtwork(dr);
+              auto mid = [&]() { if (fuse) dtwork(dr); };
+              float* cso = (it.c == NCH - 1) ? out + O_PSC + (((size_t)j * NB + it.b) * 3) * CONVD : nullptr;
+              ssd_conv_tile_a(ZX, it.row0, it.g, Q, it.c > 0, cw, cb, XWT, BT, BC + (size_t)item * 2 * 128 * 128, cso, lane, wave, mid, raw); }
             __syncthreads();
             { bf16* xg = XC + (size_t)item * 256 * 128 + (size_t)(32 * wave) * 128;
 #pragma unroll
               for (int i = 0; i < 8; ++i) { const int rr = 4 * i + (lane >> 4), c16 = lane & 15;
                   *(GAS v4u*)(xg + rr * 128 + 8 * c16) = *(const LAS v4u*)(XWT + (32 * wave + rr) * XS + 8 * c16); } }
-            for (int rep_ = 0; rep_ < ((SUBREP & 2) ? 2 : 1); ++rep_) { asm volatile("" ::: "memory");
+            {
             pg8::f32x4 acc[2][8];
 #pragma unroll
             for (int mi = 0; mi < 2; ++mi)
@@ -671,13 +692,24 @@
               for (int mi = 0; mi < 2; ++mi)
 #pragma unroll
                 for (int ni = 0; ni < 8; ++ni) *(LAS v2u*)(stg + (16 * mi + fr) * XS + 16 * ni + 4 * fq) = (v2u){pg8::cvt_pk_bf16(acc[mi][ni][0], acc[mi][ni][1]), pg8::cvt_pk_bf16(acc[mi][ni][2], acc[mi][ni][3])};
+              __builtin_amdgcn_sched_barrier(0);
+              { const int nxt_ = item + (int)gridDim.x < N_CITEMS ? item + (int)gridDim.x : item; const SsdItem itn = ssd_item(nxt_);
+                if (wave < 4) dr = ssd_dt_load(DT, itn.row0, itn.Q, 4 * itn.g + (wave & 3), lane);
+                ssd_conv_issue(ZX, itn.row0, itn.g, itn.Q, itn.c > 0, lane, wave, raw); }
+              __builtin_amdgcn_sched_barrier(0);
               const int hp0 = 32 * wave, h = 4 * it.g + (hp0 >> 6), p0 = hp0 & 63;
               bf16* dstb = CST + ((((size_t)(it.b * NCH + it.c) * NH + h) * HD + p0) * NST);
 #pragma unroll
               for (int i = 0; i < 8; ++i) { const int rr = 4 * i + (lane >> 4), c16 = lane & 15;
                   *(GAS v4u*)(dstb + rr * NST + 8 * c16) = *(const LAS v4u*)(stg + rr * XS + 8 * c16); } }
             }
-        } else {
+        }
+    }
+    for (; item < n_all; item += gridDim.x) {
+        int tid = tid0; asm volatile("" : "+v"(tid));
+        const int lane = tid & 63;
+        __syncthreads();
+        {
             const int si = (item - N_CITEMS) / NG, g = (item - N_CITEMS) % NG, row = TP + si;
             LAS float* xs = (LAS float*)lds; LAS float* Bsm = xs + 256; LAS float* Csm = Bsm + 128; LAS float* dtv = Csm + 128; LAS float* dAv = dtv + 4; LAS float* yv = dAv + 4;
             { const int cc = tid < 256 ? 256 * g + tid : (tid < 384 ? DI + 128 * g + (tid - 256) : DI + NG * NST + 128 * g + (tid - 384));
@@ -699,7 +731,7 @@
 #pragma unroll
               for (int pp = 0; pp < 32; ++pp) { const float xdt = xs[64 * r + 32 * (wave & 1) + pp] * d;
                   hv[pp].x = fmaf(hv[pp].x, dA, xdt * Bv.x); hv[pp].y = fmaf(hv[pp].y, dA, xdt * Bv.y);
-                  *(GAS v2f*)(ho + (size_t)pp * NST + 2 * lane) = hv[pp];
+                  __builtin_nontemporal_store(hv[pp], (GAS v2f*)(ho + (size_t)pp * NST + 2 * lane));
                   PR[pp * 65 + lane] = Cv.x * hv[pp].x + Cv.y * hv[pp].y; }
               LDS_WAIT();
               if (lane < 32) { float y = 0.f;
@@ -744,22 +776,21 @@
     LAS bf16* Cs = Bs + 128 * XS;
     LAS float* DTL = (LAS float*)(Cs + 128 * XS);
     LAS float* CSL = DTL + 512;
+    v4u tx[8], tb[4], tc[4]; DtRaw dr; dr.r0 = 0.f; dr.r1 = 0.f;
+#define SC_ISSUE(item_) { const SsdItem it_ = ssd_item(item_); int tid_ = tid0; asm volatile("" : "+v"(tid_)); const int lr_ = tid_ >> 4, lc_ = tid_ & 15; \
+        const bf16* xg_ = XC + (size_t)(item_) * 256 * 128; const bf16* bg_ = BC + (size_t)(item_) * 2 * 128 * 128; \
+        if (wave < 4) dr = ssd_dt_load(DT, it_.row0, it_.Q, 4 * it_.g + (wave & 3), tid_ & 63); \
+        _Pragma("unroll") for (int i = 0; i < 8; ++i) tx[i] = *(const GAS v4u*)(xg_ + (size_t)(32 * i + lr_) * 128 + 8 * lc_); \
+        _Pragma("unroll") for (int i = 0; i < 4; ++i) { const int r_ = 32 * i + lr_; const bool ok_ = r_ < it_.Q; const size_t ro_ = (size_t)(ok_ ? r_ : 0) * 128 + 8 * lc_;        \
+            const v4u b_ = *(const GAS v4u*)(bg_ + ro_), c_ = *(const GAS v4u*)(bg_ + 128 * 128 + ro_); \
+            tb[i] = ok_ ? b_ : (v4u){0u, 0u, 0u, 0u}; tc[i] = ok_ ? c_ : (v4u){0u, 0u, 0u, 0u}; } }
+    if ((int)blockIdx.x < N_CITEMS) SC_ISSUE((int)blockIdx.x)
     for (int item = blockIdx.x; item < N_CITEMS; item += gridDim.x) {
         const SsdItem it = ssd_item(item); const int Q = it.Q;
         int tid = tid0; asm volatile("" : "+v"(tid));
         const int lane = tid & 63, fr = lane & 15, fq = lane >> 4;
         __syncthreads();
-        { const bf16* xg = XC + (size_t)item * 256 * 128; const bf16* bg = BC + (size_t)item * 2 * 128 * 128;
-          DtRaw dr; dr.r0 = 0.f; dr.r1 = 0.f; const int hq = 4 * it.g + (wave & 3);
-          if (wave < 4) dr = ssd_dt_load(DT, it.row0, Q, hq, lane);
-          const int lr = tid >> 4, lc = tid & 15;
-          v4u tx[8], tb[4], tc[4];
-#pragma unroll
-          for (int i = 0; i < 8; ++i) tx[i] = *(const GAS v4u*)(xg + (size_t)(32 * i + lr) * 128 + 8 * lc);
-#pragma unroll
-          for (int i = 0; i < 4; ++i) { const int r = 32 * i + lr; const bool ok = r < Q; const size_t ro = (size_t)(ok ? r : 0) * 128 + 8 * lc;
-              const v4u b_ = *(const GAS v4u*)(bg + ro), c_ = *(const GAS v4u*)(bg + 128 * 128 + ro);
-              tb[i] = ok ? b_ : (v4u){0u, 0u, 0u, 0u}; tc[i] = ok ? c_ : (v4u){0u, 0u, 0u, 0u}; }
+        { const int hq = 4 * it.g + (wave & 3); const int lr = tid >> 4, lc = tid & 15;
           if (wave < 4) (void)ssd_dt_finish(dr, Q, dtbias[hq], -__expf(alog[hq]), DTL + wave * 128, CSL + wave * 128, lane);
 #pragma unroll
           for (int i = 0; i < 8; ++i) *(LAS v4u*)(XT + (32 * i + lr) * XS + 8 * lc) = tx[i];
@@ -859,6 +890,10 @@
         if (fq == 0) {
 #pragma unroll
             for (int u = 0; u < 8; ++u) if (u < nlt) SSQ[wave * 128 + 16 * u + fr] = ssq[u]; }
+        __builtin_amdgcn_sched_barrier(0);
+        { const int nxt_ = item + (int)gridDim.x < N_CITEMS ? item + (int)gridDim.x : item;
+          SC_ISSUE(nxt_) }
+        __builtin_amdgcn_sched_barrier(0);
         __syncthreads();
         {
 #pragma unroll
@@ -871,6 +906,7 @@
 #pragma unroll
             for (int i = 0; i < 8; ++i) if (i < nlt) *(GAS v4u*)(yb + (size_t)(16 * i) * DI) = *(const LAS v4u*)(stg + 1024 * i + stg_lin); }
     }
+#undef SC_ISSUE
 }
 
 
@@ -1174,6 +1210,151 @@
 #undef LB_ISSUE
     for (; item < N_CITEMS + 64; item += gridDim.x) { const int si = item - N_CITEMS; lru_sample_item(ws, out, lds, j, si & 7, si >> 3, tid, wave); }
 }
+
+constexpr size_t SC_LAGG = 0;
+__device__ __forceinline__ void lru_phase_ab(unsigned char* ws, float* out, LAS unsigned char* lds, int j, int tid0, int wave) {
+    const bf16* G = (const bf16*)(ws + WS_ZX); const bf16* XRAW = G + (size_t)T * DR; bf16* YL = (bf16*)(ws + WS_YN);
+    const bf16* WAX = (const bf16*)(ws + WS_W) + WE_LRU0 + (size_t)j * WE_LEND + WE_LAX;
+    unsigned long long* AGG = (unsigned long long*)(ws + WS_SCR + SC_LAGG);
+    const float* LCF = (const float*)(ws + WS_LCF) + (size_t)j * DR;
+    const float* cw = arg_in(I_LCW) + (size_t)j * 4 * DR; const float* cb = arg_in(I_LCB) + (size_t)j * DR;
+    const float* ba = arg_in(I_LBA) + (size_t)j * DR; const float* bx = arg_in(I_LBX) + (size_t)j * DR;
+    LAS bf16* WL = (LAS bf16*)lds;
+    LAS bf16* XR = WL + 256 * XS;
+    LAS bf16* GL = XR + 128 * XS;
+    LAS float* WSUM = (LAS float*)(GL + 128 * XS);
+    LAS float* CHC = WSUM + 8 * 128 * 2;
+    const int Gd = (int)gridDim.x;
+    int li = blockIdx.x, fi = blockIdx.x, kb_staged = -1;
+#define LRU_FETCH(ok_, b_, c_, kb_) { ok_ = true; if (li < NB * NG) { b_ = li / NG; c_ = 0; kb_ = li % NG; li += Gd; } else if (fi < NB * 16 * NG) { b_ = fi / (NG * 16); c_ = 1 + (fi / NG) % 16; kb_ = fi % NG; fi += Gd; } else ok_ = false; }
+    v4u gv[4];
+auto lru_front = [&](int b, int c, int kb) { int tid = tid0; asm volatile("" : "+v"(tid)); const int Q = (c) == 0 ? NMETA : 128, row0 = (b) * LP + ((c) == 0 ? 0 : NMETA + 128 * ((c) - 1));
+    if (kb != kb_staged) { const GAS v4u* src = (const GAS v4u*)(WAX + (size_t)kb * 256 * 128); v4u wv[8];
+#pragma unroll
+        for (int i = 0; i < 8; ++i) wv[i] = src[tid + NTHR * i];
+#pragma unroll
+        for (int i = 0; i < 8; ++i) { const int e = tid + NTHR * i; *(LAS v4u*)(WL + (e >> 4) * XS + 8 * (e & 15)) = wv[i]; }
+        if (tid < 128) { CHC[tid] = LCF[kb * 128 + tid]; CHC[128 + tid] = ba[kb * 128 + tid]; CHC[256 + tid] = bx[kb * 128 + tid]; }
+        kb_staged = kb; }
+        #pragma unroll
+        for (int i = 0; i < 4; ++i) { const int e = tid + NTHR * i; if (e < Q * 16) gv[i] = *(const GAS v4u*)(G + (size_t)(row0 + (e >> 4)) * DR + (kb) * 128 + 8 * (e & 15)); }
+    {
+            const int c8 = tid & 15, rg = tid >> 4, s0 = 4 * rg, cc = kb * 128 + 8 * c8;
+            if (s0 < Q) {
+                const bf16* src = XRAW + (size_t)(row0 + s0) * DR + cc; const int tfirst = row0 - b * LP + s0;
+                v4u raw[7];
+#pragma unroll
+                for (int i = 0; i < 3; ++i) { const bool ok = tfirst >= 3 - i; const v4u t = *(const GAS v4u*)(src + (ptrdiff_t)(ok ? i - 3 : 0) * DR); raw[i] = ok ? t : (v4u){0u, 0u, 0u, 0u}; }
+#pragma unroll
+                for (int i = 0; i < 4; ++i) raw[3 + i] = *(const GAS v4u*)(src + (size_t)i * DR);
+                v4f wv[4][2], bv[2];
+#pragma unroll
+                for (int t = 0; t < 4; ++t) { wv[t][0] = *(const GAS v4f*)(cw + (size_t)t * DR + cc); wv[t][1] = *(const GAS v4f*)(cw + (size_t)t * DR + cc + 4); }
+                bv[0] = *(const GAS v4f*)(cb + cc); bv[1] = *(const GAS v4f*)(cb + cc + 4);
+                if (c == NCH - 1 && s0 + 4 == Q) { float* cso = out + O_PLC + (((size_t)j * NB + b) * 3) * DR + cc;
+#pragma unroll
+                    for (int i = 0; i < 3; ++i) { const v4u w = raw[4 + i]; float* o = cso + (size_t)i * DR;
+                        *(GAS v4f*)o = (v4f){bflo(w.x), bfhi(w.x), bflo(w.y), bfhi(w.y)}; *(GAS v4f*)(o + 4) = (v4f){bflo(w.z), bfhi(w.z), bflo(w.w), bfhi(w.w)}; } }
+                unsigned ow[4][4];
+#pragma unroll
+                for (int kp = 0; kp < 4; ++kp) { const int k = 2 * kp;
+                    const v2f w0 = (v2f){wv[0][k >> 2][k & 3], wv[0][k >> 2][(k & 3) + 1]}, w1 = (v2f){wv[1][k >> 2][k & 3], wv[1][k >> 2][(k & 3) + 1]},
+                              w2 = (v2f){wv[2][k >> 2][k & 3], wv[2][k >> 2][(k & 3) + 1]}, w3 = (v2f){wv[3][k >> 2][k & 3], wv[3][k >> 2][(k & 3) + 1]}, bb = (v2f){bv[k >> 2][k & 3], bv[k >> 2][(k & 3) + 1]};
+#define RAW2(i) ((v2f){bf_elem(raw[i], k), bf_elem(raw[i], k + 1)})
+                    v2f x0 = RAW2(0), x1 = RAW2(1), x2 = RAW2(2);
+#pragma unroll
+                    for (int i = 0; i < 4; ++i) { const v2f x3 = RAW2(3 + i); const v2f t = bb + w0 * x0 + w1 * x1 + w2 * x2 + w3 * x3; ow[i][kp] = pk2(t.x, t.y); x0 = x1; x1 = x2; x2 = x3; }
+#undef RAW2
+                }
+#pragma unroll
+                for (int i = 0; i < 4; ++i) *(LAS v4u*)(XR + (s0 + i) * XS + 8 * c8) = (v4u){ow[i][0], ow[i][1], ow[i][2], ow[i][3]};
+            }
+    }
+    };
+    bool ok; int b = 0, c = 0, kb = 0;
+    LRU_FETCH(ok, b, c, kb)
+    if (ok) { __syncthreads(); lru_front(b, c, kb); }
+    while (ok) {
+        int tid = tid0; asm volatile("" : "+v"(tid));
+        const int lane = tid & 63, fr = lane & 15, fq = lane >> 4;
+        const int Q = c == 0 ? NMETA : 128, row0 = b * LP + (c == 0 ? 0 : NMETA + 128 * (c - 1));
+        unsigned* FLG = (unsigned*)(ws + WS_CTL) + CW_LFLG + (j * NB + b) * NCH * 8;
+        __syncthreads();
+#pragma unroll
+        for (int i = 0; i < 4; ++i) { const int e = tid + NTHR * i; if (e < Q * 16) *(LAS v4u*)(GL + (e >> 4) * XS + 8 * (e & 15)) = gv[i]; }
+        const bool act = 16 * wave < Q; const int l0 = 16 * wave;
+        float aq[8][4], bq[8][4], Aex[8], Hex[8];
+        if (act) {
+            pg8::f32x4 acc[16];
+#pragma unroll
+            for (int nt = 0; nt < 16; ++nt) acc[nt] = (pg8::f32x4){0.f, 0.f, 0.f, 0.f};
+#pragma unroll
+            for (int kk = 0; kk < 4; ++kk) { const bf16x8 af = *(const LAS bf16x8*)(XR + (l0 + fr) * XS + 32 * kk + 8 * fq);
+#pragma unroll
+                for (int nt = 0; nt < 16; ++nt) { const bf16x8 wf = *(const LAS bf16x8*)(WL + (16 * nt + fr) * XS + 32 * kk + 8 * fq);
+                    acc[nt] = __builtin_amdgcn_mfma_f32_16x16x32_bf16(af, wf, acc[nt], 0, 0, 0); }
+                __builtin_amdgcn_sched_barrier(0); }
+#pragma unroll
+            for (int nt = 0; nt < 8; ++nt) { const int d = 16 * nt + fr; const float cfac = CHC[d], bav = CHC[128 + d], bxv = CHC[256 + d];
+                float A = 1.f, H = 0.f;
+#pragma unroll
+                for (int q = 0; q < 4; q += 2) { const int l = l0 + 4 * fq + q; v2f av2, bt2, la2;
+                    lru_gate2((v2f){acc[nt][q], acc[nt][q + 1]}, (v2f){acc[nt + 8][q], acc[nt + 8][q + 1]}, bav, bxv, cfac, (v2f){bf2f(XR[l * XS + d]), bf2f(XR[(l + 1) * XS + d])}, av2, bt2, la2);
+                    aq[nt][q] = av2.x; aq[nt][q + 1] = av2.y; bq[nt][q] = bt2.x; bq[nt][q + 1] = bt2.y;
+                    H = av2.x * H + bt2.x; H = av2.y * H + bt2.y; A *= av2.x * av2.y; }
+                const float Ap = xor16_f(A, lane), Hp = xor16_f(H, lane);
+                const bool odd = (fq & 1) != 0;
+                const float AT = A * Ap, HT = odd ? A * Hp + H : Ap * H + Hp;
+                const float A01 = xor32_f(AT, lane), H01 = xor32_f(HT, lane);
+                Aex[nt] = fq == 0 ? 1.f : fq == 1 ? Ap : fq == 2 ? A01 : Ap * A01; Hex[nt] = fq == 0 ? 0.f : fq == 1 ? Hp : fq == 2 ? H01 : Ap * H01 + Hp;
+                if (fq == 3) *(LAS v2f*)(WSUM + (wave * 128 + d) * 2) = (v2f){A01 * AT, AT * H01 + HT};
+                __builtin_amdgcn_sched_barrier(0); }
+        }
+        __syncthreads();
+        bool okn; int bn = 0, cn = 0, kbn = 0;
+        LRU_FETCH(okn, bn, cn, kbn)
+        v2f tot[8]; const int dg = kb * 128 + tid;
+        if (tid < 128) { const int nw = Q / 16;
+#pragma unroll
+            for (int ww = 0; ww < 8; ++ww) tot[ww] = ww < nw ? *(const LAS v2f*)(WSUM + (ww * 128 + tid) * 2) : (v2f){1.f, 0.f};
+            float A = 1.f, H = 0.f;
+#pragma unroll
+            for (int ww = 0; ww < 8; ++ww) { H = tot[ww].x * H + tot[ww].y; A *= tot[ww].x; }
+            __hip_atomic_store(AGG + (size_t)(b * NCH + c) * DR + dg, ((unsigned long long)__float_as_uint(H) << 32) | __float_as_uint(A), __ATOMIC_RELAXED, __HIP_MEMORY_SCOPE_AGENT);
+            asm volatile("s_waitcnt vmcnt(0)" ::: "memory");
+            if (lane == 0) __hip_atomic_fetch_add(FLG + c * 8 + kb, 1u, __ATOMIC_RELAXED, __HIP_MEMORY_SCOPE_AGENT);
+        }
+        if (okn) lru_front(bn, cn, kbn);
+        if (tid < 128) {
+            for (unsigned sp = 0; sp < (1u << 18); ++sp) { const unsigned f = lane < c ? __hip_atomic_load(FLG + lane * 8 + kb, __ATOMIC_RELAXED, __HIP_MEMORY_SCOPE_AGENT) : 2u;
+                if (__builtin_amdgcn_ballot_w64(f < 2u) == 0ull) break; __builtin_amdgcn_s_sleep(2); }
+            unsigned long long ag[NCH - 1];
+#pragma unroll
+            for (int cp = 0; cp < NCH - 1; ++cp) ag[cp] = __hip_atomic_load(AGG + (size_t)(b * NCH + (cp < c ? cp : 0)) * DR + dg, __ATOMIC_RELAXED, __HIP_MEMORY_SCOPE_AGENT);
+            float h = 0.f;
+#pragma unroll
+            for (int cp = 0; cp < NCH - 1; ++cp) { const float mk = cp < c ? 1.f : 0.f, ax = __uint_as_float((unsigned)ag[cp]), hx = __uint_as_float((unsigned)(ag[cp] >> 32)); h = (1.f + mk * (ax - 1.f)) * h + mk * hx; }
+#pragma unroll
+            for (int ww = 0; ww < 8; ++ww) { WSUM[(ww * 128 + tid) * 2] = h; h = tot[ww].x * h + tot[ww].y; }
+            if (c == NCH - 1) out[O_PLH + ((size_t)j * NB + b) * DR + dg] = h;
+    }
+        __syncthreads();
+        if (act) {
+#pragma unroll
+            for (int nt = 0; nt < 8; ++nt) { const int d = 16 * nt + fr; float h = Aex[nt] * WSUM[(wave * 128 + d) * 2] + Hex[nt];
+#pragma unroll
+                for (int q = 0; q < 4; ++q) { const int l = l0 + 4 * fq + q; h = aq[nt][q] * h + bq[nt][q];
+                    GL[l * XS + d] = (bf16)f2bf(h * bf2f(GL[l * XS + d])); } }
+            LDS_WAIT();
+#pragma unroll
+            for (int k = 0; k < 4; ++k) { const int ci = lane + 64 * k, rr = l0 + (ci >> 4), c16 = ci & 15;
+                *(GAS v4u*)(YL + (size_t)(row0 + rr) * DR + kb * 128 + 8 * c16) = *(const LAS v4u*)(GL + rr * XS + 8 * c16); }
+        }
+        ok = okn; b = bn; c = cn; kb = kbn;
+    }
+#undef LRU_FETCH
+    for (int si = ((int)blockIdx.x + Gd - 64 % Gd) % Gd; si < 64; si += Gd) { int tid = tid0; asm volatile("" : "+v"(tid)); lru_sample_item(ws, out, lds, j, si & 7, si >> 3, tid, wave); }
+}
 #define RLX_AGENT __ATOMIC_RELAXED, __HIP_MEMORY_SCOPE_AGENT
 #define XB_TMO      128
 #define XB_XCNT(j)  (256  + 64 * (j))
@@ -1256,8 +1437,9 @@
     const int ntiles = nrt * nct;
     v4u sa[8], sb[8];
 #define SG_ISSUE(tile_, b_) { const bf16* ap_ = A + (size_t)(32 * (rt0 + (tile_) / nct) + rs) * K + wave * KW + 128 * (b_) + 8 * c16; \
-        const bf16* bp_ = Bt + (size_t)(32 * (ct0 + (tile_) % nct) + rs) * K + wave * KW + 128 * (b_) + 8 * c16; \
-        _Pragma("unroll") for (int i = 0; i < 8; ++i) { sa[i] = *(const GAS v4u*)(ap_ + (size_t)(4 * i) * K); sb[i] = *(const GAS v4u*)(bp_ + (size_t)(4 * i) * K); } }
+          \
+        const bf16* bp_ = Bt + ((size_t)(2 * (ct0 + (tile_) % nct)) * (K / 32) + (wave * KW + 128 * (b_)) / 32 + (c16 >> 2)) * 512 + (rs * 4 + (c16 & 3)) * 8; \
+        _Pragma("unroll") for (int i = 0; i < 8; ++i) { sa[i] = *(const GAS v4u*)(ap_ + (size_t)(4 * i) * K); sb[i] = *(const GAS v4u*)(bp_ + (size_t)(i >> 2) * (K / 32) * 512 + (4 * (i & 3)) * 4 * 8); } }
     int tile = blockIdx.x;
     if (tile < ntiles) SG_ISSUE(tile, 0)
     for (; tile < ntiles; tile += gridDim.x) {
@@ -1295,10 +1477,10 @@
     for (size_t i = gthread; i < n; i += (size_t)nthreads * 4) { v4u a = q[i], b = (i + nthreads < n) ? q[i + nthreads] : a, c = (i + 2 * (size_t)nthreads < n) ? q[i + 2 * (size_t)nthreads] : a, d = (i + 3 * (size_t)nthreads < n) ? q[i + 3 * (size_t)nthreads] : a;
         asm volatile("" :: "v"(a), "v"(b), "v"(c), "v"(d)); }
 }
-template <int N, int K, class Epi>
+template <int N, int K, class Epi, bool TILED_A = false>
 __device__ __forceinline__ void run_gemm(LAS unsigned char* lds, const bf16* A, const bf16* Bt, const Epi& E) {
     pg8::Gemm g{A, Bt, TM, N, K}; pg8::StaticOrder S; S.init(TM, N, (int)gridDim.x, (int)blockIdx.x);
-    pg8::gemm_phase<Epi, pg8::StaticOrder, true, true>(lds, g, S, E);
+    pg8::gemm_phase<Epi, pg8::StaticOrder, true, true, TILED_A>(lds, g, S, E);
     small_gemm<K, 1>(lds, A, Bt, TM / 32, (T - TM) / 32, 0, N / 32, E);
     if (SUBREP & 512) { asm volatile("" ::: "memory"); small_gemm<K, 1>(lds, A, Bt, TM / 32, (T - TM) / 32, 0, N / 32, E); }
 }
@@ -1309,7 +1491,7 @@
     __syncthreads();
     const XcdBarrier bar = xcd_barrier_post((unsigned*)(args.ws + WS_CTL) + CW_BAR, (volatile LAS unsigned*)(lds + LDS_MISC_OFF));
     for (int ph = args.ph_lo, rep = 0; ph < args.ph_hi; ++ph) {
-        if (ph > 0 && ((ph - 1) / PL) % 2 == 1 && (ph - 1) % PL == 3) continue;
+        if (ph > 0 && ((ph - 1) / PL) % 2 == 1 && ((ph - 1) % PL == 3 || (ph - 1) % PL == 2)) continue;
         if (ph == args.ph_lo + 1 && rep == 0) cg::this_grid().sync();
         else if (ph > args.ph_lo || rep) xcd_barrier(bar);
         int tid = threadIdx.x; asm volatile("" : "+v"(tid));
@@ -1332,14 +1514,16 @@
         } else if (k == 5) { if (TOUCH_W) touch_region(wf, (size_t)WE_FEND * 2, blockIdx.x * NTHR + tid, G * NTHR);
             resid_phase(args, arg_in(I_NMPOST) + (size_t)i * DM, false, gw, NGW, lane);
         } else if (k == 6) { pg8::EpiFfn1 E{ZX, RS}; run_gemm<DFF, DM>(lds, XB, wf + WE_F1, E);
-        } else if (k == 7) { pg8::EpiM E{Mb, nullptr}; run_gemm<DM, DFF>(lds, ZX, wf + WE_F2, E);
+        } else if (k == 7) { pg8::EpiM E{Mb, nullptr}; run_gemm<DM, DFF, pg8::EpiM, true>(lds, ZX, wf + WE_F2, E);
         } else if (k == 8) { resid_phase(args, arg_in(I_NFPOST) + (size_t)i * DM, i == 3, gw, NGW, lane);
         }
         else if (ssd && k == 1) ssd_phase_a(ws, args.out, lds, j, tid, lane, wave);
         else if (ssd && k == 2) ssd_phase_b(ws, args.out, j, tid);
         else if (ssd && k == 3) ssd_phase_c(ws, args.out, lds, j, tid, lane, wave);
-        else if (!ssd && k == 1) lru_phase<false>(ws, args.out, lds, j, tid, lane, wave);
-        else if (!ssd && k == 2) lru_phase_b(ws, args.out, lds, j, tid, wave);
+        else if (!ssd && k == 1) lru_phase_ab(ws, args.out, lds, j, tid, wave);
+#ifdef REP_K
+        if (((REP_K >> k) & 1) && (REP_SSD < 0 || (REP_SSD == 1) == ssd)) { if (rep == 0) { rep = 1; --ph; } else rep = 0; }
+#endif
         if (REP_MASK) { const int kind = (k == 0 || k == 4 || k == 6 || k == 7) ? 0 : (ssd && k >= 1 && k <= 3) ? k : (!ssd && k >= 1 && k <= 2) ? 3 + k : 9;
             if (((REP_MASK >> kind) & 1) && rep == 0) { rep = 1; --ph; } else rep = 0; }
     }
```

After: 2.785 ms. -2.3%, faster.
